# Kernel tuning notes

Hardware: AMD Instinct MI355X
Metric: run time of the kernel (lower is better)

## Reference

```python
"""One layer of a hybrid diffusion / flow-matching backbone over latent tokens.

Inputs:
  x     (BATCH, SEQ, D_MODEL)     noisy latent tokens (flattened GRID_W-wide grid)
  c     (BATCH, D_MODEL)          per-sample conditioning vector
  ctx   (BATCH, CTX_LEN, D_MODEL) context tokens (un-noised prefix, no grid)
  c_ctx (D_MODEL,)                learned constant conditioning vector for context tokens
  + stacked per-layer parameters (leading DEPTH axis)
Output:
  (BATCH, SEQ, D_MODEL) latent stream after DEPTH layers.

Each layer: adaLN-modulated pre-RMSNorm, ONE combined input projection whose columns are
partitioned into (a) a bidirectional RWKV-7 time-mixing branch, (b) a multi-head latent
attention branch, (c) a SiLU gate path per branch, (d) per-channel merge-gate logits.
Branches are projected to D_MODEL, merged by sigmoid gates, then one output projection and
an adaLN-gated residual. Context tokens share all weights, read only context; latent tokens
read context + latent.
"""
import jax, jax.numpy as jnp
from jax import lax

D_MODEL = 2048
BATCH = 2
SEQ = 8192
DEPTH = 1

CTX_LEN = 256
GRID_W = 64

RW_HEAD = 64
RW_WIDTH = D_MODEL // 2
RW_HEADS = RW_WIDTH // RW_HEAD
DECAY_LORA = 64
AAA_LORA = 64
CONV_W = 3
GN_EPS = 64e-5

MLA_HEADS = 8
QK_NOPE = 128
QK_ROPE = 64
QK_DIM = QK_NOPE + QK_ROPE
V_HEAD = 128
MLA_WIDTH = MLA_HEADS * V_HEAD
Q_LORA = 512
KV_LORA = 256
ROPE_BASE = 10000.0
Q_BLOCK = 128

EPS = 1e-6

IN_WIDTHS = (3 * RW_WIDTH,
             RW_WIDTH,
             2 * DECAY_LORA,
             2 * AAA_LORA,
             Q_LORA,
             KV_LORA,
             QK_ROPE,
             MLA_WIDTH,
             2 * D_MODEL)
IN_WIDTH = sum(IN_WIDTHS)


f32 = jnp.float32


def rmsnorm(x, w):
    xf = x.astype(f32)
    y = xf * lax.rsqrt(jnp.mean(xf * xf, axis=-1, keepdims=True) + EPS)
    return (y * w.astype(f32)).astype(x.dtype)


def modulation(cond, w_mod, b_mod):
    m = (jax.nn.silu(cond) @ w_mod + b_mod).reshape(-1, 1, 3 * D_MODEL)
    return jnp.split(m, 3, axis=-1)


def split_in(u):
    offs, acc = [], 0
    for w in IN_WIDTHS[:-1]:
        acc += w
        offs.append(acc)
    return jnp.split(u, offs, axis=-1)


def project_stream(h, norm_w, shift, scale, w_in):
    hm = rmsnorm(h, norm_w) * (1 + scale) + shift
    return split_in(hm @ w_in)


def centred_short_conv(u, w):
    up = jnp.pad(u, ((0, 0), (1, 1), (0, 0)))
    return up[:, :-2] * w[0] + up[:, 1:-1] * w[1] + up[:, 2:] * w[2]


def rwkv_prepare(u_rkv, u_wd, u_ad, conv_w, w0, w_decay_up, a0, w_a_up, k_k, k_a):
    B, L, _ = u_rkv.shape
    r, k, v = jnp.split(centred_short_conv(u_rkv, conv_w), 3, axis=-1)
    wd = jnp.tanh(u_wd.reshape(B, L, 2, DECAY_LORA))
    w_log = (w0 + jnp.einsum("bldr,drc->bldc", wd, w_decay_up)).astype(f32)
    decay = jnp.exp(-jnp.exp(-jax.nn.softplus(-w_log) - 0.5))
    a = jax.nn.sigmoid((a0 + jnp.einsum("bldr,drc->bldc",
                                        u_ad.reshape(B, L, 2, AAA_LORA), w_a_up)).astype(f32))
    kk = (k * k_k).reshape(B, L, RW_HEADS, RW_HEAD).astype(f32)
    kk = (kk * lax.rsqrt(jnp.sum(kk * kk, -1, keepdims=True) + 1e-12)).reshape(B, L, RW_WIDTH)
    k_mod = k[:, :, None, :].astype(f32) * (1 + (a - 1) * k_a.astype(f32))
    return r, v, kk, decay, a, k_mod


def to_scan_layout(t):
    B, L = t.shape[:2]
    t = t.reshape(B, L, 2, RW_HEADS, RW_HEAD).transpose(1, 2, 0, 3, 4).astype(f32)
    return jnp.stack([t[:, 0], jnp.flip(t[:, 1], 0)], axis=1)


def rwkv7_step(S, xs):
    r, w, k, v, kk, akk = xs
    sa = jnp.einsum("dbhij,dbhj->dbhi", S, -kk)
    S = S * w[..., None, :] + sa[..., :, None] * akk[..., None, :] + v[..., :, None] * k[..., None, :]
    return S, jnp.einsum("dbhij,dbhj->dbhi", S, r)


def rwkv_scan(r, v, kk, decay, a, k_mod, S0):
    B, L, _ = r.shape
    both = lambda t: jnp.broadcast_to(t[:, :, None, :], (B, L, 2, RW_WIDTH))
    xs = (to_scan_layout(both(r)), to_scan_layout(decay), to_scan_layout(k_mod),
          to_scan_layout(both(v)), to_scan_layout(both(kk)),
          to_scan_layout(a * kk[:, :, None, :]))
    S, ys = lax.scan(rwkv7_step, S0, xs)
    y = ys[:, 0] + jnp.flip(ys[:, 1], 0)
    return S, y.transpose(1, 0, 2, 3)


def rwkv_finish(r, v, k_mod, y, z, r_k, ln_w, ln_b):
    B, L, _ = r.shape
    mu = jnp.mean(y, -1, keepdims=True)
    var = jnp.mean(jnp.square(y - mu), -1, keepdims=True)
    yn = ((y - mu) * lax.rsqrt(var + GN_EPS)).reshape(B, L, RW_WIDTH) * ln_w + ln_b
    coef = jnp.einsum("blhn,bldhn,hn->blh", r.reshape(B, L, RW_HEADS, RW_HEAD).astype(f32),
                      k_mod.reshape(B, L, 2, RW_HEADS, RW_HEAD), r_k.astype(f32))
    bonus = (coef[..., None] * v.reshape(B, L, RW_HEADS, RW_HEAD).astype(f32)).reshape(B, L, RW_WIDTH)
    return (yn + bonus).astype(z.dtype) * jax.nn.silu(z)


def axial_rope_tables(rows):
    r_pos = jnp.broadcast_to(jnp.arange(rows)[:, None], (rows, GRID_W)).reshape(-1).astype(f32)
    c_pos = jnp.broadcast_to(jnp.arange(GRID_W)[None, :], (rows, GRID_W)).reshape(-1).astype(f32)
    axis_dim = QK_ROPE // 2
    inv = jnp.power(ROPE_BASE, -jnp.arange(0, axis_dim, 2, dtype=f32) / axis_dim)
    ang_r, ang_c = r_pos[:, None] * inv, c_pos[:, None] * inv
    return jnp.cos(ang_r), jnp.sin(ang_r), jnp.cos(ang_c), jnp.sin(ang_c)


def rope_axis(x, cos, sin):
    x1, x2 = jnp.split(x, 2, axis=-1)
    cos, sin = cos[None, :, None, :], sin[None, :, None, :]
    return jnp.concatenate([x1 * cos - x2 * sin, x2 * cos + x1 * sin], axis=-1)


def apply_axial_rope(x, tables):
    cos_r, sin_r, cos_c, sin_c = tables
    nope, rot = x[..., :QK_NOPE], x[..., QK_NOPE:].astype(f32)
    xr, xc = jnp.split(rot, 2, axis=-1)
    rot = jnp.concatenate([rope_axis(xr, cos_r, sin_r), rope_axis(xc, cos_c, sin_c)], axis=-1)
    return jnp.concatenate([nope, rot.astype(x.dtype)], axis=-1)


def mla_qkv(q_dn, kv_dn, k_rope, q_norm_w, w_uq, kv_norm_w, w_ukv, q_gain, k_gain, rope):
    B, L, _ = q_dn.shape
    q = (rmsnorm(q_dn, q_norm_w) @ w_uq).reshape(B, L, MLA_HEADS, QK_DIM)
    kv = (rmsnorm(kv_dn, kv_norm_w) @ w_ukv).reshape(B, L, MLA_HEADS, QK_NOPE + V_HEAD)
    k_nope, v = kv[..., :QK_NOPE], kv[..., QK_NOPE:]
    k = jnp.concatenate([k_nope, jnp.broadcast_to(k_rope[:, :, None, :], (B, L, MLA_HEADS, QK_ROPE))], -1)
    q, k = rmsnorm(q, q_gain), rmsnorm(k, k_gain)
    if rope is not None:
        q, k = apply_axial_rope(q, rope), apply_axial_rope(k, rope)
    return q, k, v


def attend(q, k, v):
    s = jnp.einsum("bqhd,bkhd->bhqk", q, k).astype(f32) * (QK_DIM ** -0.5)
    p = jax.nn.softmax(s, axis=-1).astype(v.dtype)
    return jnp.einsum("bhqk,bkhd->bqhd", p, v)


def blocked_attend(q, k, v):
    B, L, H, Dq = q.shape
    qb = q.reshape(B, L // Q_BLOCK, Q_BLOCK, H, Dq).transpose(1, 0, 2, 3, 4)
    out = lax.map(lambda qi: attend(qi, k, v), qb)
    return out.transpose(1, 0, 2, 3, 4).reshape(B, L, H * V_HEAD)


def merge_branches(o_rwkv, o_mla, gate_logits, w_br_r, w_br_m, w_out):
    g_r, g_m = jnp.split(jax.nn.sigmoid(gate_logits), 2, axis=-1)
    return (g_r * (o_rwkv @ w_br_r) + g_m * (o_mla @ w_br_m)) @ w_out


def setup_inputs(seed: int = 0) -> dict:
    key = jax.random.key(seed)
    ks = iter(jax.random.split(key, 32))
    nrm = lambda shape, s: jax.random.normal(next(ks), shape, f32) * s
    D = D_MODEL
    conv_centre = jnp.array([0.0, 1.0, 0.0], f32)[None, :, None]
    return {
        "x": nrm((BATCH, SEQ, D), 1.0),
        "c": nrm((BATCH, D), 1.0),
        "ctx": nrm((BATCH, CTX_LEN, D), 1.0),
        "c_ctx": nrm((D,), 1.0),
        "norm_w": 1.0 + nrm((DEPTH, D), 0.05),
        "w_mod": nrm((DEPTH, D, 3 * D), 0.5 * D ** -0.5),
        "b_mod": nrm((DEPTH, 3 * D), 0.01),
        "w_in": nrm((DEPTH, D, IN_WIDTH), D ** -0.5),
        "conv_rkv": conv_centre + nrm((DEPTH, CONV_W, 3 * RW_WIDTH), 0.2),
        "w0": jax.random.uniform(next(ks), (DEPTH, 2, RW_WIDTH), f32, -4.0, 1.0),
        "w_decay_up": nrm((DEPTH, 2, DECAY_LORA, RW_WIDTH), 0.1 * DECAY_LORA ** -0.5),
        "a0": nrm((DEPTH, 2, RW_WIDTH), 0.5),
        "w_a_up": nrm((DEPTH, 2, AAA_LORA, RW_WIDTH), 0.5 * AAA_LORA ** -0.5),
        "k_k": 0.85 + nrm((DEPTH, RW_WIDTH), 0.05),
        "k_a": 1.0 + nrm((DEPTH, RW_WIDTH), 0.05),
        "r_k": nrm((DEPTH, RW_HEADS, RW_HEAD), 0.1),
        "ln_x_w": 1.0 + nrm((DEPTH, RW_WIDTH), 0.05),
        "ln_x_b": nrm((DEPTH, RW_WIDTH), 0.01),
        "q_norm_w": 1.0 + nrm((DEPTH, Q_LORA), 0.05),
        "w_uq": nrm((DEPTH, Q_LORA, MLA_HEADS * QK_DIM), Q_LORA ** -0.5),
        "kv_norm_w": 1.0 + nrm((DEPTH, KV_LORA), 0.05),
        "w_ukv": nrm((DEPTH, KV_LORA, MLA_HEADS * (QK_NOPE + V_HEAD)), KV_LORA ** -0.5),
        "q_gain": 1.0 + nrm((DEPTH, QK_DIM), 0.05),
        "k_gain": 1.0 + nrm((DEPTH, QK_DIM), 0.05),
        "w_branch_rwkv": nrm((DEPTH, RW_WIDTH, D), RW_WIDTH ** -0.5),
        "w_branch_mla": nrm((DEPTH, MLA_WIDTH, D), MLA_WIDTH ** -0.5),
        "w_out": nrm((DEPTH, D, D), D ** -0.5),
    }


def reference(x, c, ctx, c_ctx, norm_w, w_mod, b_mod, w_in, conv_rkv, w0, w_decay_up, a0,
              w_a_up, k_k, k_a, r_k, ln_x_w, ln_x_b, q_norm_w, w_uq, kv_norm_w, w_ukv,
              q_gain, k_gain, w_branch_rwkv, w_branch_mla, w_out):
    B, L, _ = x.shape
    ROWS = L // GRID_W
    rope = axial_rope_tables(ROWS)
    for i in range(DEPTH):
        last = i == DEPTH - 1
        sh_x, sc_x, g_x = modulation(c, w_mod[i], b_mod[i])
        sh_c, sc_c, g_c = modulation(c_ctx, w_mod[i], b_mod[i])
        (rkv_x, zr_x, wd_x, ad_x, qd_x, kvd_x, kr_x, zm_x, mg_x) = project_stream(x, norm_w[i], sh_x, sc_x, w_in[i])
        (rkv_c, zr_c, wd_c, ad_c, qd_c, kvd_c, kr_c, zm_c, mg_c) = project_stream(ctx, norm_w[i], sh_c, sc_c, w_in[i])

        rw = (conv_rkv[i], w0[i], w_decay_up[i], a0[i], w_a_up[i], k_k[i], k_a[i])
        r_c, v_c, kk_c, dec_c, a_c, km_c = rwkv_prepare(rkv_c, wd_c, ad_c, *rw)
        r_x, v_x, kk_x, dec_x, a_x, km_x = rwkv_prepare(rkv_x, wd_x, ad_x, *rw)
        S0 = jnp.zeros((2, B, RW_HEADS, RW_HEAD, RW_HEAD), f32)
        S_ctx, y_c = rwkv_scan(r_c, v_c, kk_c, dec_c, a_c, km_c, S0)
        _, y_x = rwkv_scan(r_x, v_x, kk_x, dec_x, a_x, km_x, S_ctx)
        o_rw_x = rwkv_finish(r_x, v_x, km_x, y_x, zr_x, r_k[i], ln_x_w[i], ln_x_b[i])

        ml = (q_norm_w[i], w_uq[i], kv_norm_w[i], w_ukv[i], q_gain[i], k_gain[i])
        q_c, k_c, v_c_att = mla_qkv(qd_c, kvd_c, kr_c, *ml, None)
        q_x, k_x, v_x_att = mla_qkv(qd_x, kvd_x, kr_x, *ml, rope)
        att_x = blocked_attend(q_x, jnp.concatenate([k_x, k_c], axis=1),
                               jnp.concatenate([v_x_att, v_c_att], axis=1))
        o_ml_x = att_x * jax.nn.silu(zm_x)

        x_new = x + g_x * merge_branches(o_rw_x, o_ml_x, mg_x, w_branch_rwkv[i], w_branch_mla[i], w_out[i])
        if not last:
            o_rw_c = rwkv_finish(r_c, v_c, km_c, y_c, zr_c, r_k[i], ln_x_w[i], ln_x_b[i])
            o_ml_c = attend(q_c, k_c, v_c_att).reshape(B, -1, MLA_WIDTH) * jax.nn.silu(zm_c)
            ctx = ctx + g_c * merge_branches(o_rw_c, o_ml_c, mg_c, w_branch_rwkv[i], w_branch_mla[i], w_out[i])
        x = x_new
    return x
```

## Files before the change

### kernel.hip

```cpp
#include <hip/hip_runtime.h>
#include <hip/hip_cooperative_groups.h>
#include <cstdio>
#include <cstdint>
namespace cg = cooperative_groups;

#ifndef MK_N_LAUNCHES
#define MK_N_LAUNCHES 1
#endif

constexpr int DM = 2048, NB = 2, SEQ = 8192, CTXL = 256;
constexpr int TX = NB * SEQ, TC = NB * CTXL, TT = TX + TC;
constexpr int RW = 1024, RH = 16, RN = 64;
constexpr int MH = 8, QKD = 192, NOPE = 128, ROPE = 64, VH = 128;
constexpr int QL = 512, KVL = 256;
constexpr int NIN = 10496;
constexpr float EPS = 1e-6f, GN_EPS = 64e-5f;
constexpr int LD_RKV = 3072, LD_Z = 2048, LD_SM = 1280, LD_MG = 4096, LD_LW = 4096, LD_Q = 1536, LD_KV = 2048, LD_KR = 512;

typedef unsigned short bf16_t;
typedef short bf16x8 __attribute__((ext_vector_type(8)));
typedef float f32x4 __attribute__((ext_vector_type(4)));
typedef float f32x2 __attribute__((ext_vector_type(2)));
typedef float f32x16 __attribute__((ext_vector_type(16)));
typedef unsigned u32x4 __attribute__((ext_vector_type(4)));
typedef unsigned u32x2 __attribute__((ext_vector_type(2)));
typedef short s16x4 __attribute__((ext_vector_type(4)));
#define LAS __attribute__((address_space(3)))

constexpr size_t MiB = 1u << 20;
constexpr size_t WS_CTL = 0;
constexpr size_t WS_MOD = 1 * MiB;
constexpr size_t WS_WUQ = 2 * MiB;
constexpr size_t WS_WUKV = WS_WUQ + (size_t)1536 * 512 * 2;
constexpr size_t WS_WLORA = WS_WUKV + (size_t)2048 * 256 * 2;
constexpr size_t WS_WBR = WS_WLORA + (size_t)4096 * 256 * 2;
constexpr size_t WS_WBM = WS_WBR + (size_t)2048 * 1024 * 2;
constexpr size_t WS_WOUT = WS_WBM + (size_t)2048 * 1024 * 2;
constexpr size_t WS_URKV = 23 * MiB;
constexpr size_t WS_UZ = 122 * MiB;
constexpr size_t WS_USM = 186 * MiB;
constexpr size_t WS_WIN = 228 * MiB;
constexpr size_t WS_HM = 269 * MiB;
constexpr size_t WS_SCAN = 228 * MiB;
constexpr size_t WS_COEF = 492 * MiB;
constexpr size_t WS_QRAW = 228 * MiB;
constexpr size_t WS_KV = 276 * MiB;
constexpr size_t WS_KR = 342 * MiB;
constexpr size_t WS_MB = 228 * MiB;
constexpr size_t WS_END = 512 * MiB;
constexpr int REC_BYTES = 4 * 8192;
static_assert(WS_WOUT + (size_t)2048 * 2048 * 2 <= WS_URKV, "weights fit");
static_assert(WS_URKV + (size_t)TT * LD_RKV * 2 <= WS_UZ && WS_UZ + (size_t)TX * 2048 * 2 <= WS_USM && WS_USM + (size_t)TT * LD_SM * 2 <= WS_WIN, "U map");
static_assert(WS_WIN + (size_t)NIN * DM * 2 <= WS_HM && WS_HM + (size_t)TT * DM * 2 <= WS_END, "P2 map");
static_assert(WS_SCAN + (size_t)64 * 132 * REC_BYTES <= WS_COEF && WS_COEF + (size_t)2 * TX * 16 * 4 <= WS_END, "scan map");
static_assert(WS_QRAW + (size_t)TX * LD_Q * 2 <= WS_KV && WS_KV + (size_t)TT * LD_KV * 2 <= WS_KR && WS_KR + (size_t)TT * LD_KR * 2 <= WS_COEF, "mla map");
static_assert(WS_MB + (size_t)TX * DM * 2 <= WS_END, "merge map");

__device__ __forceinline__ unsigned f2bf(float f) { unsigned u = __builtin_bit_cast(unsigned, f); return (u + 0x7fffu + ((u >> 16) & 1u)) >> 16; }
__device__ __forceinline__ unsigned pk2(float lo, float hi) { return f2bf(lo) | (f2bf(hi) << 16); }
__device__ __forceinline__ float bf2f(unsigned short h) { return __builtin_bit_cast(float, (unsigned)h << 16); }
__device__ __forceinline__ float bflo(unsigned w) { return __builtin_bit_cast(float, w << 16); }
__device__ __forceinline__ float bfhi(unsigned w) { return __builtin_bit_cast(float, w & 0xffff0000u); }
typedef __bf16 bf16x2_t __attribute__((ext_vector_type(2)));
__device__ __forceinline__ unsigned cvt_pk_bf16(float lo, float hi) { const f32x2 v = {lo, hi}; const bf16x2_t b = __builtin_convertvector(v, bf16x2_t); return __builtin_bit_cast(unsigned, b); }
__device__ __forceinline__ float fast_sigmoid(float x) { return __builtin_amdgcn_rcpf(1.0f + __expf(-x)); }
__device__ __forceinline__ float sigmoidf_(float x) { return 1.0f / (1.0f + __expf(-x)); }
__device__ __forceinline__ float siluf_(float x) { return x / (1.0f + __expf(-x)); }
__device__ __forceinline__ float wave_sum(float v) {
#pragma unroll
    for (int o = 1; o < 64; o <<= 1) v += __shfl_xor(v, o);
    return v;
}
#define LDS_WAIT() asm volatile("s_waitcnt lgkmcnt(0)" ::: "memory")
#define VM_WAIT() asm volatile("s_waitcnt vmcnt(0)" ::: "memory")

namespace pg8 {
constexpr int BM = 256, BK = 64, HALF = 128, HTB = HALF * BK * 2  , STAGE_BYTES = 8 * HTB, NXCD = 8, WGM = 8;
__host__ __device__ __forceinline__ int lds_byte(int r, int c) { const int st = (r >> 4) * 2 + (c >> 5), rr = r & 15, cc = c & 31, ob = rr * 64 + cc * 2; return st * 1024 + (ob ^ (((ob >> 9) & 1) << 5)); }
__host__ __device__ __forceinline__ void stage_rc(int b, int& R, int& C) { const int st = b / 1024, sb = b % 1024, swz = sb ^ (((sb >> 9) & 1) << 5); R = (st >> 1) * 16 + swz / 64; C = (st & 1) * 32 + (swz % 64) / 2; }
__host__ __device__ __forceinline__ int perm32(int rho) { const int n = rho >> 4, i = rho & 15; return 8 * (i >> 2) + 4 * n + (i & 3); }

struct Unit { int pm, pn, kofs; };
struct Gemm { const bf16_t* A; const bf16_t* Bt; int M, N, K, lda, ldb; };

struct StaticOrder {
    int nM, nN, nwg, G, c;
    __host__ __device__ void init(int M, int N, int G_, int c_) { nM = M / BM; nN = N / BM; nwg = nM * nN; G = G_; c = c_; }
    __host__ __device__ bool next(int i, Unit& u) const {
        const long L = (long)i * G + c; if (L >= nwg) return false;
        int wgid = (int)L; { const int q = nwg / NXCD, r = nwg % NXCD, xcd = wgid % NXCD, off = wgid / NXCD; wgid = (xcd < r ? xcd * (q + 1) : r * (q + 1) + (xcd - r) * q) + off; }
        const int nig = WGM * nN, gid = wgid / nig, fm = gid * WGM, gsz = (nM - fm) < WGM ? (nM - fm) : WGM;
        u.pm = fm + ((wgid % nig) % gsz); u.pn = (wgid % nig) / gsz; u.kofs = 0; return true;
    }
};
struct ChainOrder { StaticOrder S; int KH;
    __host__ __device__ bool next(int i, Unit& u) const { if (!S.next(i >> 1, u)) return false; u.kofs = (i & 1) * KH; return true; } };

template <class Epi, class Sched = StaticOrder, bool ALIGN_EPI = true, bool SP2 = true>
__device__ __forceinline__ void gemm_phase(LAS unsigned char* lds, const Gemm g, const Sched& S, const Epi& E) {
    const int tid = threadIdx.x, wid = __builtin_amdgcn_readfirstlane(tid >> 6), lane = tid & 63, wr = wid >> 2, wc = wid & 3, fr = lane & 15, fq = lane >> 4;
    const int K = g.K, nt = K / BK;
    unsigned voffA[2], voffB[2];
#pragma unroll
    for (int i = 0; i < 2; ++i) { int R, C; stage_rc(tid * 16 + i * 8192, R, C); const int Rb = Epi::PERM ? ((R & ~31) + perm32(R & 31)) : R;
        voffA[i] = (unsigned)(R * g.lda + C) * 2u; voffB[i] = (unsigned)(Rb * g.ldb + C) * 2u; }
    const size_t kstep = (size_t)(BK * 2);
    const size_t hstepA = (size_t)HALF * g.lda * 2, hstepB = (size_t)HALF * g.ldb * 2;
    const size_t tstepA = 2 * hstepA, tstepB = 2 * hstepB;
    const unsigned ldsw = (unsigned)wid * 1024u;
    const int aoff = lds_byte(wr * 64 + fr, fq * 8), boff = lds_byte(wc * 32 + fr, fq * 8);
#define PG8_SA(b, h) (((b) * 2 + (h)) * HTB)
#define PG8_SB(b, h) ((4 + (b) * 2 + (h)) * HTB)
#define PG8_STAGE(bufoff, gbase, voff) do { _Pragma("unroll") for (int _i = 0; _i < 2; ++_i) \
        __builtin_amdgcn_global_load_lds((const unsigned*)((const char*)(gbase) + (voff)[_i]), (LAS unsigned*)(lds + (bufoff) + ldsw + _i * 8192), 16, 0, 0); } while (0)
#define PG8_LDA(dst, b, h) do { _Pragma("unroll") for (int m = 0; m < 4; ++m) _Pragma("unroll") for (int k = 0; k < 2; ++k) dst[m][k] = *(const LAS bf16x8*)(lds + PG8_SA(b, h) + aoff + m * 2048 + k * 1024); } while (0)
#define PG8_LDB(dst, b, h) do { _Pragma("unroll") for (int n = 0; n < 2; ++n) _Pragma("unroll") for (int k = 0; k < 2; ++k) dst[n][k] = *(const LAS bf16x8*)(lds + PG8_SB(b, h) + boff + n * 2048 + k * 1024); } while (0)
#define PG8_MMA(ai, bj, At, Bt) do { __builtin_amdgcn_s_setprio(1); _Pragma("unroll") for (int m = 0; m < 4; ++m) _Pragma("unroll") for (int n = 0; n < 2; ++n) _Pragma("unroll") for (int k = 0; k < 2; ++k) \
        acc[ai][bj][m][n] = __builtin_amdgcn_mfma_f32_16x16x32_bf16(Bt[n][k], At[m][k], acc[ai][bj][m][n], 0, 0, 0); __builtin_amdgcn_s_setprio(0); } while (0)
#define PG8_WAIT_V(n) asm volatile("s_waitcnt vmcnt(" #n ")" ::: "memory")
#define PG8_WAIT_L(n) asm volatile("s_waitcnt lgkmcnt(" #n ")" ::: "memory")
#define PG8_BAR __builtin_amdgcn_s_barrier()
#define PG8_SCHED __builtin_amdgcn_sched_barrier(0)
    Unit cur, nxt; int ui = 0;
    if (!S.next(0, cur)) return;
    f32x4 acc[2][2][4][2];
#pragma unroll
    for (int a = 0; a < 2; ++a)
#pragma unroll
        for (int b = 0; b < 2; ++b)
#pragma unroll
            for (int m = 0; m < 4; ++m)
#pragma unroll
                for (int n = 0; n < 2; ++n) acc[a][b][m][n] = (f32x4){0.f, 0.f, 0.f, 0.f};
    bf16x8 At[4][2], B0[2][2], B1[2][2];
    const char* cA = (const char*)g.A + (size_t)cur.pm * tstepA + cur.kofs * 2; const char* cB = (const char*)g.Bt + (size_t)cur.pn * tstepB + cur.kofs * 2;
    if constexpr (SP2) {
        PG8_STAGE(PG8_SB(0, 0), cB, voffB); PG8_STAGE(PG8_SB(0, 1), cB + hstepB, voffB); PG8_STAGE(PG8_SA(0, 0), cA, voffA); PG8_STAGE(PG8_SA(0, 1), cA + hstepA, voffA);
        if (wr == 1) PG8_BAR;
        PG8_WAIT_V(2); PG8_BAR;
        PG8_STAGE(PG8_SB(1, 0), cB + kstep, voffB); PG8_STAGE(PG8_SA(1, 0), cA + kstep, voffA); PG8_STAGE(PG8_SB(1, 1), cB + hstepB + kstep, voffB);
        PG8_WAIT_V(6); PG8_BAR;
    } else {
        PG8_STAGE(PG8_SB(0, 0), cB, voffB); PG8_STAGE(PG8_SA(0, 0), cA, voffA); PG8_STAGE(PG8_SB(0, 1), cB + hstepB, voffB); PG8_STAGE(PG8_SA(0, 1), cA + hstepA, voffA);
        if (wr == 1) PG8_BAR;
        PG8_WAIT_V(4); PG8_BAR;
        PG8_STAGE(PG8_SB(1, 0), cB + kstep, voffB); PG8_STAGE(PG8_SA(1, 0), cA + kstep, voffA); PG8_STAGE(PG8_SB(1, 1), cB + hstepB + kstep, voffB);
        PG8_WAIT_V(6); PG8_BAR;
    }
    for (;;) {
        const bool has_next = S.next(ui + 1, nxt);
        const char* nA = has_next ? (const char*)g.A + (size_t)nxt.pm * tstepA + nxt.kofs * 2 : cA; const char* nB = has_next ? (const char*)g.Bt + (size_t)nxt.pn * tstepB + nxt.kofs * 2 : cB;
        for (int t = 0; t < nt; t += 2) {
            const bool last = (t == nt - 2);
            const char* a1 = cA + (size_t)(t + 1) * kstep;
            const char* a2 = last ? nA : cA + (size_t)(t + 2) * kstep; const char* b2 = last ? nB : cB + (size_t)(t + 2) * kstep;
            const char* a3 = a2 + kstep; const char* b3 = b2 + kstep;
            if constexpr (SP2) {
            PG8_LDB(B0, 0, 0); PG8_LDB(B1, 0, 1); PG8_SCHED; PG8_LDA(At, 0, 0); PG8_STAGE(PG8_SA(1, 1), a1 + hstepA, voffA);
            PG8_WAIT_V(8); PG8_WAIT_L(0); PG8_BAR; PG8_MMA(0, 0, At, B0); PG8_MMA(0, 1, At, B1); PG8_BAR; PG8_SCHED;
            PG8_LDA(At, 0, 1); PG8_STAGE(PG8_SB(0, 0), b2, voffB); PG8_STAGE(PG8_SB(0, 1), b2 + hstepB, voffB); PG8_STAGE(PG8_SA(0, 0), a2, voffA);
            PG8_WAIT_V(8); PG8_WAIT_L(0); PG8_BAR; PG8_MMA(1, 0, At, B0); PG8_MMA(1, 1, At, B1); PG8_BAR; PG8_SCHED;
            PG8_LDB(B0, 1, 0); PG8_LDB(B1, 1, 1); PG8_SCHED; PG8_LDA(At, 1, 0); PG8_STAGE(PG8_SA(0, 1), a2 + hstepA, voffA);
            PG8_WAIT_V(8); PG8_WAIT_L(0); PG8_BAR; PG8_MMA(0, 0, At, B0); PG8_MMA(0, 1, At, B1); PG8_BAR; PG8_SCHED;
            PG8_LDA(At, 1, 1); PG8_STAGE(PG8_SB(1, 0), b3, voffB); PG8_STAGE(PG8_SB(1, 1), b3 + hstepB, voffB); PG8_STAGE(PG8_SA(1, 0), a3, voffA);
            PG8_WAIT_V(8); PG8_WAIT_L(0); PG8_BAR; PG8_MMA(1, 0, At, B0); PG8_MMA(1, 1, At, B1); PG8_BAR; PG8_SCHED;
            } else {
            PG8_LDB(B0, 0, 0); PG8_SCHED; PG8_LDA(At, 0, 0); PG8_STAGE(PG8_SA(1, 1), a1 + hstepA, voffA);
            PG8_WAIT_L(8); PG8_BAR; PG8_WAIT_L(0); PG8_MMA(0, 0, At, B0); PG8_BAR; PG8_SCHED;
            PG8_LDB(B1, 0, 1); PG8_STAGE(PG8_SB(0, 0), b2, voffB);
            PG8_BAR; PG8_WAIT_L(0); PG8_MMA(0, 1, At, B1); PG8_BAR;
            PG8_LDA(At, 0, 1); PG8_STAGE(PG8_SA(0, 0), a2, voffA);
            PG8_BAR; PG8_WAIT_L(0); PG8_MMA(1, 0, At, B0); PG8_BAR; PG8_SCHED;
            PG8_STAGE(PG8_SB(0, 1), b2 + hstepB, voffB);
            PG8_WAIT_V(6); PG8_BAR; PG8_MMA(1, 1, At, B1); PG8_BAR;
            PG8_LDB(B0, 1, 0); PG8_SCHED; PG8_LDA(At, 1, 0); PG8_STAGE(PG8_SA(0, 1), a2 + hstepA, voffA);
            PG8_WAIT_L(8); PG8_BAR; PG8_WAIT_L(0); PG8_MMA(0, 0, At, B0); PG8_BAR; PG8_SCHED;
            PG8_LDB(B1, 1, 1); PG8_STAGE(PG8_SB(1, 0), b3, voffB);
            PG8_BAR; PG8_WAIT_L(0); PG8_MMA(0, 1, At, B1); PG8_BAR;
            PG8_LDA(At, 1, 1); PG8_STAGE(PG8_SA(1, 0), a3, voffA);
            PG8_BAR; PG8_WAIT_L(0); PG8_MMA(1, 0, At, B0); PG8_BAR; PG8_SCHED;
            PG8_STAGE(PG8_SB(1, 1), b3 + hstepB, voffB);
            PG8_WAIT_V(6); PG8_BAR; PG8_MMA(1, 1, At, B1); PG8_BAR;
            }
        }
        if constexpr (ALIGN_EPI) { if (wr == 0) PG8_BAR; }
        bool chained = false;
        if constexpr (Epi::MID) { if (has_next && nxt.pm == cur.pm && nxt.pn == cur.pn) { E.mid(acc, cur, wr, wc, fr, fq); chained = true; } }
        if (!chained) E(acc, cur, wr, wc, fr, fq);
        if (!has_next) break;
        if (!chained) {
#pragma unroll
        for (int a = 0; a < 2; ++a)
#pragma unroll
            for (int b = 0; b < 2; ++b)
#pragma unroll
                for (int m = 0; m < 4; ++m)
#pragma unroll
                    for (int n = 0; n < 2; ++n) acc[a][b][m][n] = (f32x4){0.f, 0.f, 0.f, 0.f};
        }
        cur = nxt; cA = nA; cB = nB; ++ui;
        if constexpr (ALIGN_EPI) { if (wr == 1) PG8_BAR; }
    }
    PG8_WAIT_V(0);
    if constexpr (!ALIGN_EPI) { if (wr == 0) PG8_BAR; }
    PG8_BAR;
#undef PG8_SA
#undef PG8_SB
#undef PG8_STAGE
#undef PG8_LDA
#undef PG8_LDB
#undef PG8_MMA
#undef PG8_WAIT_V
#undef PG8_WAIT_L
#undef PG8_BAR
#undef PG8_SCHED
}

struct EpiBf16 {
    static constexpr bool PERM = true; static constexpr bool MID = false;
    bf16_t* O; int ldc;
    __device__ __forceinline__ void operator()(const f32x4 (&acc)[2][2][4][2], const Unit& u, int wr, int wc, int fr, int fq) const {
        const int row0 = u.pm * BM + wr * 64 + fr, col0 = u.pn * BM + wc * 32 + 8 * fq;
#pragma unroll
        for (int ai = 0; ai < 2; ++ai)
#pragma unroll
            for (int m = 0; m < 4; ++m) { bf16_t* rowp = O + (size_t)(row0 + ai * HALF + m * 16) * ldc + col0;
#pragma unroll
                for (int bj = 0; bj < 2; ++bj) { const f32x4 v0 = acc[ai][bj][m][0], v1 = acc[ai][bj][m][1];
                    u32x4 w; w.x = cvt_pk_bf16(v0[0], v0[1]); w.y = cvt_pk_bf16(v0[2], v0[3]); w.z = cvt_pk_bf16(v1[0], v1[1]); w.w = cvt_pk_bf16(v1[2], v1[3]);
                    *(u32x4*)(rowp + bj * HALF) = w; } }
    }
};
struct EpiInProj {
    static constexpr bool PERM = true; static constexpr bool MID = false;
    bf16_t *Urkv, *Uz, *Usm, *Umg;
    __device__ __forceinline__ void operator()(const f32x4 (&acc)[2][2][4][2], const Unit& u, int wr, int wc, int fr, int fq) const {
        bf16_t* base; int ldc, ct; const int pn = u.pn;
        if (pn < 12) { base = Urkv; ldc = LD_RKV; ct = pn; }
        else if (pn < 20) { if (u.pm >= TX / BM) return; base = Uz; ldc = LD_Z; ct = pn - 12; }
        else if (pn < 25) { base = Usm; ldc = LD_SM; ct = pn - 20; }
        else { if (u.pm >= TX / BM) return; base = Umg; ldc = LD_MG; ct = pn - 25; }
        const bool th = (pn == 23);
        const int row0 = u.pm * BM + wr * 64 + fr, col0 = ct * BM + wc * 32 + 8 * fq;
#pragma unroll
        for (int ai = 0; ai < 2; ++ai)
#pragma unroll
            for (int m = 0; m < 4; ++m) { bf16_t* rowp = base + (size_t)(row0 + ai * HALF + m * 16) * ldc + col0;
#pragma unroll
                for (int bj = 0; bj < 2; ++bj) { f32x4 v0 = acc[ai][bj][m][0], v1 = acc[ai][bj][m][1];
                    if (th && bj == 0) {
#pragma unroll
                        for (int e = 0; e < 4; ++e) { v0[e] = tanhf(v0[e]); v1[e] = tanhf(v1[e]); } }
                    u32x4 w; w.x = cvt_pk_bf16(v0[0], v0[1]); w.y = cvt_pk_bf16(v0[2], v0[3]); w.z = cvt_pk_bf16(v1[0], v1[1]); w.w = cvt_pk_bf16(v1[2], v1[3]);
                    *(u32x4*)(rowp + bj * HALF) = w; } }
    }
};
struct EpiBranchFused {
    static constexpr bool PERM = true, MID = true;
    const bf16_t* mg; bf16_t* Mb;
    __device__ __forceinline__ static float ratio(float a, float b) { a = fminf(fmaxf(a, -80.f), 80.f); b = fminf(fmaxf(b, -80.f), 80.f); return (1.0f + __expf(-b)) * __builtin_amdgcn_rcpf(1.0f + __expf(-a)); }
    __device__ __forceinline__ static float sig(float b) { b = fminf(fmaxf(b, -80.f), 80.f); return __builtin_amdgcn_rcpf(1.0f + __expf(-b)); }
    __device__ __forceinline__ void mid(f32x4 (&acc)[2][2][4][2], const Unit& u, int wr, int wc, int fr, int fq) const {
        const int row0 = u.pm * BM + wr * 64 + fr, col0 = u.pn * BM + wc * 32 + 8 * fq;
#pragma unroll
        for (int ai = 0; ai < 2; ++ai)
#pragma unroll
            for (int m = 0; m < 4; ++m) { const bf16_t* gp = mg + (size_t)(row0 + ai * HALF + m * 16) * LD_MG + col0;
#pragma unroll
                for (int bj = 0; bj < 2; ++bj) { const u32x4 ga = *(const u32x4*)(gp + bj * HALF), gb = *(const u32x4*)(gp + DM + bj * HALF);
                    f32x4& v0 = acc[ai][bj][m][0]; f32x4& v1 = acc[ai][bj][m][1];
                    v0[0] *= ratio(bflo(ga.x), bflo(gb.x)); v0[1] *= ratio(bfhi(ga.x), bfhi(gb.x)); v0[2] *= ratio(bflo(ga.y), bflo(gb.y)); v0[3] *= ratio(bfhi(ga.y), bfhi(gb.y));
                    v1[0] *= ratio(bflo(ga.z), bflo(gb.z)); v1[1] *= ratio(bfhi(ga.z), bfhi(gb.z)); v1[2] *= ratio(bflo(ga.w), bflo(gb.w)); v1[3] *= ratio(bfhi(ga.w), bfhi(gb.w)); } }
    }
    __device__ __forceinline__ void operator()(const f32x4 (&acc)[2][2][4][2], const Unit& u, int wr, int wc, int fr, int fq) const {
        const int row0 = u.pm * BM + wr * 64 + fr, col0 = u.pn * BM + wc * 32 + 8 * fq;
#pragma unroll
        for (int ai = 0; ai < 2; ++ai)
#pragma unroll
            for (int m = 0; m < 4; ++m) { const size_t row = (size_t)(row0 + ai * HALF + m * 16);
#pragma unroll
                for (int bj = 0; bj < 2; ++bj) { const int col = col0 + bj * HALF; const u32x4 gb = *(const u32x4*)(mg + row * LD_MG + DM + col);
                    f32x4 v0 = acc[ai][bj][m][0], v1 = acc[ai][bj][m][1];
                    v0[0] *= sig(bflo(gb.x)); v0[1] *= sig(bfhi(gb.x)); v0[2] *= sig(bflo(gb.y)); v0[3] *= sig(bfhi(gb.y));
                    v1[0] *= sig(bflo(gb.z)); v1[1] *= sig(bfhi(gb.z)); v1[2] *= sig(bflo(gb.w)); v1[3] *= sig(bfhi(gb.w));
                    u32x4 w; w.x = cvt_pk_bf16(v0[0], v0[1]); w.y = cvt_pk_bf16(v0[2], v0[3]); w.z = cvt_pk_bf16(v1[0], v1[1]); w.w = cvt_pk_bf16(v1[2], v1[3]);
                    *(u32x4*)(Mb + row * DM + col) = w; } }
    }
};
struct EpiOut {
    static constexpr bool PERM = false; static constexpr bool MID = false;
    const float* x; const float* mod; float* out;
    __device__ __forceinline__ void operator()(const f32x4 (&acc)[2][2][4][2], const Unit& u, int wr, int wc, int fr, int fq) const {
        const int b = (u.pm * BM) / SEQ; const float* gate = mod + (size_t)b * 6144 + 4096;
        const int col0 = u.pn * BM + wc * 32 + 4 * fq;
        f32x4 gv[2][2];
#pragma unroll
        for (int bj = 0; bj < 2; ++bj)
#pragma unroll
            for (int n = 0; n < 2; ++n) gv[bj][n] = *(const f32x4*)(gate + col0 + bj * HALF + n * 16);
#pragma unroll
        for (int ai = 0; ai < 2; ++ai)
#pragma unroll
            for (int m = 0; m < 4; ++m) { const size_t off = (size_t)(u.pm * BM + ai * HALF + wr * 64 + m * 16 + fr) * DM + col0;
#pragma unroll
                for (int bj = 0; bj < 2; ++bj)
#pragma unroll
                    for (int n = 0; n < 2; ++n) { const f32x4 xs = *(const f32x4*)(x + off + bj * HALF + n * 16);
                        *(f32x4*)(out + off + bj * HALF + n * 16) = xs + gv[bj][n] * acc[ai][bj][m][n]; } }
    }
};
}

namespace att {
constexpr int NW = 8, QBLK = 32, KVBLK = 64;
constexpr float SCALE = 0.07216878364870322f;
constexpr float THR = 8.f;
constexpr int KROW = 384;
constexpr int SHM_V = KVBLK * VH * 2, SHM_K = KVBLK * KROW;
constexpr int NQREG = 8, SHM_QR = NW * (12 - NQREG) * 1024;
constexpr int SHM_ATTN = 2 * SHM_V + 2 * SHM_K + NW * 64 * 4 + SHM_QR;
#define KSWZ(row, colB) ((row) * att::KROW + ((colB) ^ (((row) & 7) << 4)))
#define SBAR() __builtin_amdgcn_sched_barrier(0)
__device__ __forceinline__ int crow(int r, int hi) { return (r & 3) + 8 * (r >> 2) + 4 * hi; }
__device__ __forceinline__ void partialSM(f32x16& p0, f32x16& p1, float& m_reg, float& mn, float& alpha) {
  constexpr float C = SCALE * 1.4426950408889634f;
  float pmax = p0[0];
#pragma unroll
  for (int r = 1; r < 16; ++r) pmax = fmaxf(pmax, p0[r]);
#pragma unroll
  for (int r = 0; r < 16; ++r) pmax = fmaxf(pmax, p1[r]);
  { auto rr = __builtin_amdgcn_permlane32_swap(__float_as_uint(pmax), __float_as_uint(pmax), false, false);
    pmax = fmaxf(__uint_as_float(rr[0]), __uint_as_float(rr[1])); }
  if (__builtin_expect(__all(pmax - m_reg <= THR / SCALE), 1)) { mn = m_reg; alpha = 1.f; }
  else { mn = fmaxf(m_reg, pmax); alpha = __builtin_amdgcn_exp2f((m_reg - mn) * C); m_reg = mn; }
  float mnC = -mn * C;
#pragma unroll
  for (int r = 0; r < 16; ++r) p0[r] = fmaf(p0[r], C, mnC);
#pragma unroll
  for (int r = 0; r < 16; ++r) p1[r] = fmaf(p1[r], C, mnC);
#pragma unroll
  for (int r = 0; r < 16; ++r) p0[r] = __builtin_amdgcn_exp2f(p0[r]);
}
__device__ __forceinline__ void finishSM(f32x16& p0, f32x16& p1, float alpha, float& l_reg, bf16x8& pa0, bf16x8& pa1, bf16x8& pa2, bf16x8& pa3) {
#pragma unroll
  for (int r = 0; r < 16; ++r) p1[r] = __builtin_amdgcn_exp2f(p1[r]);
  float ps = 0;
#pragma unroll
  for (int r = 0; r < 16; ++r) ps += p0[r];
#pragma unroll
  for (int r = 0; r < 16; ++r) ps += p1[r];
  { auto rr = __builtin_amdgcn_permlane32_swap(__float_as_uint(ps), __float_as_uint(ps), false, false);
    ps = __uint_as_float(rr[0]) + __uint_as_float(rr[1]); }
  l_reg = l_reg * alpha + ps;
#define PK4(P, BASE, OUT) do { unsigned a0 = cvt_pk_bf16(P[BASE + 0], P[BASE + 1]), a1 = cvt_pk_bf16(P[BASE + 2], P[BASE + 3]);   \
    unsigned b0 = cvt_pk_bf16(P[BASE + 4], P[BASE + 5]), b1 = cvt_pk_bf16(P[BASE + 6], P[BASE + 7]);                              \
    auto r0 = __builtin_amdgcn_permlane32_swap(a0, b0, false, false); auto r1 = __builtin_amdgcn_permlane32_swap(a1, b1, false, false); \
    u32x4 w = {r0[0], r1[0], r0[1], r1[1]}; OUT = *reinterpret_cast<bf16x8*>(&w); } while (0)
  PK4(p0, 0, pa0); PK4(p0, 8, pa1); PK4(p1, 0, pa2); PK4(p1, 8, pa3);
#undef PK4
}
__device__ __forceinline__ void qkt(f32x16& p0, f32x16& p1, const char* Ks, const bf16x8* qr, const char* qrl, int r32, int hi) {
  p0 = f32x16{}; p1 = f32x16{};
#pragma unroll
  for (int d0 = 0; d0 < 12; ++d0) { const int cb = (d0 * 16 + hi * 8) * 2;
    bf16x8 b0 = *reinterpret_cast<const bf16x8*>(Ks + KSWZ(r32, cb));
    bf16x8 b1 = *reinterpret_cast<const bf16x8*>(Ks + KSWZ(32 + r32, cb));
    const bf16x8 qf = d0 < NQREG ? qr[d0 < NQREG ? d0 : 0] : *reinterpret_cast<const bf16x8*>(qrl + (d0 - NQREG) * 1024);
    p0 = __builtin_amdgcn_mfma_f32_32x32x16_bf16(b0, qf, p0, 0, 0, 0);
    p1 = __builtin_amdgcn_mfma_f32_32x32x16_bf16(b1, qf, p1, 0, 0, 0); }
}
__device__ __forceinline__ int v_st(int k, int c) { const int kk = (k & ~0xC) | ((k & 4) << 1) | ((k & 8) >> 1); return ((kk >> 3) * 4 + (c >> 5)) * 512 + ((kk & 7) * 32 + (c & 31)) * 2; }
__device__ __forceinline__ int v_rd_base(int lane) { return ((lane & 3) << 3) | (((lane >> 2) & 3) << 6) | (((lane >> 4) & 1) << 5) | (((lane >> 5) & 1) << 8); }
constexpr int v_rd_off(int d0, int ks, int half) { return d0 * 512 + ks * 4096 + half * 2048; }
template <int OFF> __device__ __forceinline__ s16x4 tr_read(int vb) {
  s16x4 r; asm volatile("ds_read_b64_tr_b16 %0, %1 offset:%2" : "=&v"(r) : "v"(vb), "i"(OFF) : "memory"); return r;
}
template <int D0> __device__ __forceinline__ void pv_one(f32x16& od, int vb, bf16x8 pa0, bf16x8 pa1, bf16x8 pa2, bf16x8 pa3) {
  const s16x4 l0 = tr_read<v_rd_off(D0, 0, 0)>(vb), h0 = tr_read<v_rd_off(D0, 0, 1)>(vb), l1 = tr_read<v_rd_off(D0, 1, 0)>(vb), h1 = tr_read<v_rd_off(D0, 1, 1)>(vb);
  const s16x4 l2 = tr_read<v_rd_off(D0, 2, 0)>(vb), h2 = tr_read<v_rd_off(D0, 2, 1)>(vb), l3 = tr_read<v_rd_off(D0, 3, 0)>(vb), h3 = tr_read<v_rd_off(D0, 3, 1)>(vb);
  asm volatile("s_waitcnt lgkmcnt(0)" ::: "memory"); SBAR();
#define PK(L, H) (bf16x8){L[0], L[1], L[2], L[3], H[0], H[1], H[2], H[3]}
  od = __builtin_amdgcn_mfma_f32_32x32x16_bf16(pa0, PK(l0, h0), od, 0, 0, 0);
  od = __builtin_amdgcn_mfma_f32_32x32x16_bf16(pa1, PK(l1, h1), od, 0, 0, 0);
  od = __builtin_amdgcn_mfma_f32_32x32x16_bf16(pa2, PK(l2, h2), od, 0, 0, 0);
  od = __builtin_amdgcn_mfma_f32_32x32x16_bf16(pa3, PK(l3, h3), od, 0, 0, 0);
#undef PK
}
__device__ __forceinline__ void pv_d0(f32x16* o, int vb, bf16x8 pa0, bf16x8 pa1, bf16x8 pa2, bf16x8 pa3) {
  pv_one<0>(o[0], vb, pa0, pa1, pa2, pa3); pv_one<1>(o[1], vb, pa0, pa1, pa2, pa3); pv_one<2>(o[2], vb, pa0, pa1, pa2, pa3); pv_one<3>(o[3], vb, pa0, pa1, pa2, pa3);
}

__device__ __forceinline__ void attn_unit(int b, int h, int qb, const bf16_t* __restrict__ Q, const bf16_t* __restrict__ KV, const bf16_t* __restrict__ KR,
                                          const bf16_t* __restrict__ Uz, bf16_t* __restrict__ Oml, char* lds) {
  const int tid = threadIdx.x, wid = tid >> 6, lane = tid & 63, r32 = lane & 31, hi = lane >> 5;
  char* V_lds = lds; char* K_lds = lds + 2 * SHM_V;
  float* ws = (float*)(lds + 2 * SHM_V + 2 * SHM_K) + wid * 64; float* li_l = ws; float* al_l = ws + 32;
  float m_reg = -1e30f, l_reg = 0; f32x16 o[4] = {}; bf16x8 qr[NQREG];
  char* qrl = lds + 2 * SHM_V + 2 * SHM_K + NW * 64 * 4 + wid * ((12 - NQREG) * 1024) + lane * 16;
  const long qrow0 = (long)b * SEQ + (long)qb * 256;
  const bf16_t* Qw = Q + (qrow0 + wid * QBLK + r32) * LD_Q + h * QKD + hi * 8;
#pragma unroll
  for (int d0 = 0; d0 < NQREG; ++d0) qr[d0] = *reinterpret_cast<const bf16x8*>(Qw + d0 * 16);
#pragma unroll
  for (int d0 = NQREG; d0 < 12; ++d0) *reinterpret_cast<bf16x8*>(qrl + (d0 - NQREG) * 1024) = *reinterpret_cast<const bf16x8*>(Qw + d0 * 16);
  const int sr = tid >> 4, sc = (tid & 15) * 8, vst0 = v_st(sr, sc), vst1 = v_st(32 + sr, sc);
  const int rr_ = tid >> 3, rc_ = (tid & 7) * 8;
  const int vb0 = (int)(uintptr_t)V_lds + v_rd_base(lane);
  const unsigned offk = (unsigned)((sr * LD_KV + h * 256 + sc) * 2), offr = (unsigned)((rr_ * LD_KR + h * 64 + rc_) * 2);
  struct { bf16x8 vs0, vs1, ks0, ks1, kr; } sr_[1];
#define TROW(t) ((t) < 128 ? (long)b * SEQ + (long)(t) * KVBLK : (long)TX + (long)b * CTXL + (long)((t) - 128) * KVBLK)
#define SLOAD(i, t) do { const char* kvt_ = (const char*)KV + (size_t)TROW(t) * (LD_KV * 2); const char* krt_ = (const char*)KR + (size_t)TROW(t) * (LD_KR * 2); \
    sr_[i].vs0 = *reinterpret_cast<const bf16x8*>(kvt_ + offk + 256u); sr_[i].vs1 = *reinterpret_cast<const bf16x8*>(kvt_ + offk + (unsigned)(32 * LD_KV * 2 + 256)); \
    sr_[i].ks0 = *reinterpret_cast<const bf16x8*>(kvt_ + offk); sr_[i].ks1 = *reinterpret_cast<const bf16x8*>(kvt_ + offk + (unsigned)(32 * LD_KV * 2)); \
    sr_[i].kr = *reinterpret_cast<const bf16x8*>(krt_ + offr); } while (0)
#define SWRITE(bb, i) do { *(bf16x8*)(V_lds + (bb) * SHM_V + vst0) = sr_[i].vs0;          \
    *(bf16x8*)(V_lds + (bb) * SHM_V + vst1) = sr_[i].vs1; const int kc = sc * 2;               \
    *(bf16x8*)(K_lds + (bb) * SHM_K + KSWZ(sr, kc)) = sr_[i].ks0;                       \
    *(bf16x8*)(K_lds + (bb) * SHM_K + KSWZ(32 + sr, kc)) = sr_[i].ks1;                  \
    *(bf16x8*)(K_lds + (bb) * SHM_K + KSWZ(rr_, 256 + rc_ * 2)) = sr_[i].kr; } while (0)
#define SWAIT() asm volatile("s_waitcnt vmcnt(0)" ::: "memory")
#define RESC(a) do { if (__any((a) < 1.f)) { if (hi == 0) al_l[r32] = (a); asm volatile("s_waitcnt lgkmcnt(0)" ::: "memory"); \
    _Pragma("unroll") for (int d = 0; d < 4; ++d) _Pragma("unroll") for (int r = 0; r < 16; ++r) o[d][r] *= al_l[crow(r, hi)]; } } while (0)
  f32x16 pA0, pA1, pB0, pB1; float mnA, mnB, alA, alB; bf16x8 pa0, pa1, pa2, pa3; constexpr int NT = (SEQ + CTXL) / KVBLK;
  constexpr int SE = 0, SO = 0;
  SLOAD(SE, 0); asm volatile("s_waitcnt vmcnt(0)" ::: "memory"); SWRITE(0, SE); __syncthreads();
  qkt(pA0, pA1, K_lds, qr, qrl, r32, hi); partialSM(pA0, pA1, m_reg, mnA, alA);
  SLOAD(SO, 1);
  SWAIT(); SWRITE(1, SO); __syncthreads();
  for (int j = 1; j + 1 < NT; j += 2) {
    SBAR(); qkt(pB0, pB1, K_lds + SHM_K, qr, qrl, r32, hi);
    finishSM(pA0, pA1, alA, l_reg, pa0, pa1, pa2, pa3); SBAR();
    SLOAD(SO, j + 1); SBAR();
    pv_d0(o, vb0, pa0, pa1, pa2, pa3); partialSM(pB0, pB1, m_reg, mnB, alB);
    __syncthreads(); SWAIT(); SWRITE(0, SE);
    RESC(alB); __syncthreads();
    SBAR(); qkt(pA0, pA1, K_lds, qr, qrl, r32, hi);
    finishSM(pB0, pB1, alB, l_reg, pa0, pa1, pa2, pa3); SBAR();
    SLOAD(SE, j + 2); SBAR();
    pv_d0(o, vb0 + SHM_V, pa0, pa1, pa2, pa3); partialSM(pA0, pA1, m_reg, mnA, alA);
    __syncthreads(); SWAIT(); SWRITE(1, SO);
    RESC(alA); __syncthreads();
  }
  SBAR(); qkt(pB0, pB1, K_lds + SHM_K, qr, qrl, r32, hi);
  finishSM(pA0, pA1, alA, l_reg, pa0, pa1, pa2, pa3); SBAR();
  pv_d0(o, vb0, pa0, pa1, pa2, pa3); partialSM(pB0, pB1, m_reg, mnB, alB);
  __syncthreads(); RESC(alB);
  finishSM(pB0, pB1, alB, l_reg, pa0, pa1, pa2, pa3); SBAR();
  pv_d0(o, vb0 + SHM_V, pa0, pa1, pa2, pa3);
  if (hi == 0) li_l[r32] = l_reg; asm volatile("s_waitcnt lgkmcnt(0)" ::: "memory");
  float rli[16];
#pragma unroll
  for (int r = 0; r < 16; ++r) rli[r] = __builtin_amdgcn_rcpf(li_l[crow(r, hi)]);
  const long orow0 = qrow0 + wid * QBLK;
#pragma unroll
  for (int r = 0; r < 16; ++r) { const long row = orow0 + crow(r, hi);
#pragma unroll
    for (int d0 = 0; d0 < 4; ++d0) { const int col = h * VH + d0 * 32 + r32;
      const float z = bf2f(Oml[row * LD_Z + col]);
      Oml[row * LD_Z + col] = (bf16_t)f2bf(o[d0][r] * rli[r] * siluf_(z)); } }
  __syncthreads();
#undef TROW
#undef SLOAD
#undef SWRITE
#undef SWAIT
#undef RESC
}
#undef SBAR
}

constexpr int NWAVES = 8, NTHREADS = 512;
constexpr int LDS_BYTES = 147456;
struct Args { const float* in[27]; float* out; unsigned char* ws; int ph_lo, ph_hi; };


__device__ __forceinline__ const float* kin(int i) {
    unsigned long long v; const unsigned long long ka = (unsigned long long)__builtin_amdgcn_kernarg_segment_ptr();
    asm volatile("s_load_dwordx2 %0, %1, %2\n\ts_waitcnt lgkmcnt(0)" : "=s"(v) : "s"(ka), "n"(i * 8) : "memory");
    return (const float*)(const __attribute__((address_space(1))) float*)v;
}

__device__ __forceinline__ void tr_item(const float* __restrict__ W, int ldw, int k0, int n0, bf16_t* __restrict__ WT, int ldd, int drow0, int dcol0,
                                        const float* __restrict__ ksc, LAS float* scr, int lane) {
    float wv[32];
#pragma unroll
    for (int i = 0; i < 32; ++i) wv[i] = W[(size_t)(k0 + 2 * i + (lane >> 5)) * ldw + n0 + (lane & 31)];
#pragma unroll
    for (int i = 0; i < 32; ++i) { const int kk = 2 * i + (lane >> 5); float v = wv[i]; if (ksc) v *= ksc[k0 + kk]; scr[kk * 33 + (lane & 31)] = v; }
    LDS_WAIT(); asm volatile("" ::: "memory");
    const int c = lane & 7;
#pragma unroll
    for (int j = 0; j < 4; ++j) { const int n = (lane >> 3) + 8 * j; const LAS float* s = scr + (8 * c) * 33 + n;
        u32x4 o; o.x = pk2(s[0 * 33], s[1 * 33]); o.y = pk2(s[2 * 33], s[3 * 33]); o.z = pk2(s[4 * 33], s[5 * 33]); o.w = pk2(s[6 * 33], s[7 * 33]);
        *(u32x4*)(WT + (size_t)(drow0 + n) * ldd + dcol0 + k0 + 8 * c) = o; }
    LDS_WAIT(); asm volatile("" ::: "memory");
}
__device__ __forceinline__ int inproj_dst(int n) {
    if (n < 3072) return n;
    if (n < 4096) return n;
    if (n < 4224) return 5888 + (n - 4096);
    if (n < 4352) return 6016 + (n - 4224);
    if (n < 4864) return 5120 + (n - 4352);
    if (n < 5120) return 5632 + (n - 4864);
    if (n < 5184) return 6144 + (n - 5120);
    if (n < 6208) return 4096 + (n - 5184);
    return 6400 + (n - 6208);
}
template <bool LATE> __device__ __forceinline__ void p0_weights(const Args& a, LAS unsigned char* lds, int gw, int NGW, int wave, int lane) {
    LAS float* scr = (LAS float*)(lds + wave * 16384);
    unsigned char* ws = a.ws;
    constexpr int I_IN = 32 * 322, I_PAD = 192, I_UQ = 8 * 48, I_UKV = 4 * 64, I_BR = 16 * 64, I_OUT = 32 * 64, I_LORA = 128;
    constexpr int NITEMS = I_IN + I_PAD + I_UQ + I_UKV + 2 * I_BR + I_OUT + I_LORA;
    constexpr int N_EARLY = I_IN + I_PAD + I_LORA, N_LATE = I_UQ + I_UKV + 2 * I_BR + I_OUT;
    for (int it = gw; it < (LATE ? N_LATE : N_EARLY); it += NGW) {
        int r = LATE ? it + I_IN + I_PAD : (it < I_IN + I_PAD ? it : it + N_LATE);
        if (r < I_IN) { const int kb = r / 322, nb = r % 322; tr_item(kin(7), 10304, 64 * kb, 32 * nb, (bf16_t*)(ws + WS_WIN), DM, inproj_dst(32 * nb), 0, nullptr, scr, lane); continue; } r -= I_IN;
        if (r < I_PAD) {
            const int kb = r / 6, nb = r % 6; bf16_t* d = (bf16_t*)(ws + WS_WIN) + (size_t)(6208 + 32 * nb) * DM + 64 * kb;
#pragma unroll
            for (int j = 0; j < 4; ++j) { const int n = (lane >> 3) + 8 * j; *(u32x4*)(d + (size_t)n * DM + 8 * (lane & 7)) = (u32x4){0u, 0u, 0u, 0u}; }
            continue; } r -= I_PAD;
        if (r < I_UQ) { const int kb = r / 48, nb = r % 48; tr_item(kin(19), 1536, 64 * kb, 32 * nb, (bf16_t*)(ws + WS_WUQ), 512, 32 * nb, 0, kin(18), scr, lane); continue; } r -= I_UQ;
        if (r < I_UKV) { const int kb = r / 64, nb = r % 64; tr_item(kin(21), 2048, 64 * kb, 32 * nb, (bf16_t*)(ws + WS_WUKV), 256, 32 * nb, 0, kin(20), scr, lane); continue; } r -= I_UKV;
        if (r < I_BR) { const int kb = r / 64, nb = r % 64; tr_item(kin(24), 2048, 64 * kb, 32 * nb, (bf16_t*)(ws + WS_WBR), 2048, 32 * nb, 0, nullptr, scr, lane); continue; } r -= I_BR;
        if (r < I_BR) { const int kb = r / 64, nb = r % 64; tr_item(kin(25), 2048, 64 * kb, 32 * nb, (bf16_t*)(ws + WS_WBR), 2048, 32 * nb, 1024, nullptr, scr, lane); continue; } r -= I_BR;
        if (r < I_OUT) { const int kb = r / 64, nb = r % 64; tr_item(kin(26), 2048, 64 * kb, 32 * nb, (bf16_t*)(ws + WS_WOUT), 2048, 32 * nb, 0, nullptr, scr, lane); continue; } r -= I_OUT;
        {
            const int g = r / 32, nb = r % 32; const float* src = (g < 2 ? kin(10) : kin(12)) + (size_t)(g & 1) * 64 * 1024;
            bf16_t* WT = (bf16_t*)(ws + WS_WLORA);
            for (int q = lane; q < 768; q += 64) { const int n = q / 24, ch = q % 24, kc = (ch < g * 8) ? ch : ch + 8;
                *(u32x4*)(WT + (size_t)(g * 1024 + 32 * nb + n) * 256 + kc * 8) = (u32x4){0u, 0u, 0u, 0u}; }
            tr_item(src, 1024, 0, 32 * nb, WT, 256, g * 1024 + 32 * nb, g * 64, nullptr, scr, lane);
        }
    }
}
__device__ __forceinline__ void p0_mod(const Args& a, LAS unsigned char* lds, int vb, int tid) {
    if (vb >= 192) return;
    const float* c = kin(1); const float* cc = kin(3); const float* wm = kin(5); const float* bm = kin(6);
    float* mod = (float*)(a.ws + WS_MOD);
    const int n0 = vb * 32, g = tid & 7, ks = tid >> 3;
    f32x4 acc0 = {0, 0, 0, 0}, acc1 = {0, 0, 0, 0}, acc2 = {0, 0, 0, 0};
#pragma unroll 8
    for (int i = 0; i < 32; ++i) { const int k = ks * 32 + i;
        const f32x4 w = *(const f32x4*)(wm + (size_t)k * 6144 + n0 + 4 * g);
        const float s0 = siluf_(c[k]), s1 = siluf_(c[2048 + k]), s2 = siluf_(cc[k]);
        acc0 += w * s0; acc1 += w * s1; acc2 += w * s2; }
    LAS float* red = (LAS float*)lds;
    *(LAS f32x4*)(red + (ks * 3 + 0) * 32 + 4 * g) = acc0; *(LAS f32x4*)(red + (ks * 3 + 1) * 32 + 4 * g) = acc1; *(LAS f32x4*)(red + (ks * 3 + 2) * 32 + 4 * g) = acc2;
    __syncthreads();
    if (tid < 96) { const int v = tid >> 5, col = tid & 31; float s = 0.f;
        for (int k = 0; k < 64; ++k) s += red[(k * 3 + v) * 32 + col];
        mod[v * 6144 + n0 + col] = s + bm[n0 + col]; }
    __syncthreads();
}
__device__ __forceinline__ void p1_hm(const Args& a, LAS unsigned char* lds, int gw, int NGW, int lane) {
    const float* nw = kin(4); const float* mod = (const float*)(a.ws + WS_MOD); bf16_t* hm = (bf16_t*)(a.ws + WS_HM);
    LAS float* tab = (LAS float*)lds; const float* xin = kin(0); const float* cin_ = kin(2);
    for (int i = threadIdx.x; i < 3 * 2048; i += NTHREADS) { const int v = i >> 11, c = i & 2047; tab[(v * 2) * 2048 + c] = nw[c] * (1.0f + mod[v * 6144 + 2048 + c]); tab[(v * 2 + 1) * 2048 + c] = mod[v * 6144 + c]; }
    __syncthreads();
    for (int m = gw; m < TT; m += NGW) {
        const float* xr; int v;
        if (m < TX) { xr = xin + (size_t)m * DM; v = m / SEQ; } else { xr = cin_ + (size_t)(m - TX) * DM; v = 2; }
        f32x4 xv[8]; float ss = 0.f;
#pragma unroll
        for (int j = 0; j < 8; ++j) { xv[j] = *(const f32x4*)(xr + 4 * (lane + 64 * j)); ss += (xv[j][0] * xv[j][0] + xv[j][1] * xv[j][1]) + (xv[j][2] * xv[j][2] + xv[j][3] * xv[j][3]); }
        const float rstd = rsqrtf(wave_sum(ss) * (1.f / DM) + EPS);
#pragma unroll
        for (int j = 0; j < 8; ++j) { const int c0 = 4 * (lane + 64 * j);
            const f32x4 gn = *(const LAS f32x4*)(tab + (v * 2) * 2048 + c0), sh = *(const LAS f32x4*)(tab + (v * 2 + 1) * 2048 + c0);
            const f32x4 y = (xv[j] * rstd) * gn + sh;
            u32x2 o; o.x = cvt_pk_bf16(y[0], y[1]); o.y = cvt_pk_bf16(y[2], y[3]);
            *(u32x2*)(hm + (size_t)m * DM + c0) = o; }
    }
}

__device__ __forceinline__ void unpack8(const u32x4 w, float* f) { f[0] = bflo(w.x); f[1] = bfhi(w.x); f[2] = bflo(w.y); f[3] = bfhi(w.y); f[4] = bflo(w.z); f[5] = bfhi(w.z); f[6] = bflo(w.w); f[7] = bfhi(w.w); }
__device__ __forceinline__ u32x4 pack8(const float* f) { u32x4 w; w.x = pk2(f[0], f[1]); w.y = pk2(f[2], f[3]); w.z = pk2(f[4], f[5]); w.w = pk2(f[6], f[7]); return w; }
__device__ __forceinline__ u32x4 pack8c(const float* f) { u32x4 w; w.x = cvt_pk_bf16(f[0], f[1]); w.y = cvt_pk_bf16(f[2], f[3]); w.z = cvt_pk_bf16(f[4], f[5]); w.w = cvt_pk_bf16(f[6], f[7]); return w; }
__device__ __forceinline__ float sum8sq(const float* f) { return ((f[0] * f[0] + f[1] * f[1]) + (f[2] * f[2] + f[3] * f[3])) + ((f[4] * f[4] + f[5] * f[5]) + (f[6] * f[6] + f[7] * f[7])); }
__device__ __forceinline__ float red8(float v) { v += __shfl_xor(v, 1); v += __shfl_xor(v, 2); v += __shfl_xor(v, 4); return v; }

namespace cs {
constexpr int RS = 144, SLOT = 64 * RS, NCHUNK = 132, NSEG = 4, CPS = NCHUNK / NSEG;
enum { S_KKD = 0, S_RD = 1, S_KINV = 2, S_AKINV = 3, S_NAKBT = 4, S_KKDT = 5, S_KBART = 6, S_VT = 7, S_AAKT = 8, S_AQK = 9, S_NAQA = 10, S_N = 11, S_NT = 12, S_F2 = 13, S_ST = 14,
       S_NB = 0, S_NBT = 2, S_F1 = 3, S_G1 = 11, S_G2 = 12, S_P = 0, S_RW = 2, S_M2 = 13, S_M4 = 3, S_PACC = 9 };
constexpr int OFF_WTOT = 15 * SLOT, OFF_GC = OFF_WTOT + 8 * 64 * 4, OFF_RN = OFF_GC + 256, OFF_LWW = S_N * SLOT, OFF_LWA = S_KKD * SLOT, OFF_RED1 = S_KINV * SLOT, OFF_RED2 = S_NAKBT * SLOT;
static_assert(OFF_RN + 8 * 8 * 4 <= 147456 - 256, "chunk scan LDS map");
#define CS_AR(s) (lds + (s) * cs::SLOT)
#define CS_BAR() asm volatile("s_waitcnt lgkmcnt(0)\n\ts_barrier" ::: "memory")

template <int KS0, int KS1> __device__ __forceinline__ f32x16 tile_nt(f32x16 acc, const LAS unsigned char* X, int m0, const LAS unsigned char* Y, int n0, int r32, int hi) {
#pragma unroll
    for (int ks = KS0; ks < KS1; ++ks) {
        const bf16x8 a = *(const LAS bf16x8*)(X + (m0 + r32) * RS + ks * 32 + hi * 16);
        const bf16x8 b = *(const LAS bf16x8*)(Y + (n0 + r32) * RS + ks * 32 + hi * 16);
        acc = __builtin_amdgcn_mfma_f32_32x32x16_bf16(a, b, acc, 0, 0, 0);
    }
    return acc;
}
__device__ __forceinline__ f32x16 tile_rng(int range, f32x16 acc, const LAS unsigned char* X, int m0, const LAS unsigned char* Y, int n0, int r32, int hi) {
    if (range == 0) return tile_nt<0, 4>(acc, X, m0, Y, n0, r32, hi);
    if (range == 1) return tile_nt<0, 2>(acc, X, m0, Y, n0, r32, hi);
    return tile_nt<2, 4>(acc, X, m0, Y, n0, r32, hi);
}
__device__ __forceinline__ void tile2_nt(f32x16& a0, const LAS unsigned char* X0, int m00, const LAS unsigned char* Y0, int n00, f32x16& a1, const LAS unsigned char* X1, int m01, const LAS unsigned char* Y1, int n01, int r32, int hi) {
#pragma unroll
    for (int ks = 0; ks < 4; ++ks) {
        const bf16x8 xa = *(const LAS bf16x8*)(X0 + (m00 + r32) * RS + ks * 32 + hi * 16), ya = *(const LAS bf16x8*)(Y0 + (n00 + r32) * RS + ks * 32 + hi * 16);
        const bf16x8 xb = *(const LAS bf16x8*)(X1 + (m01 + r32) * RS + ks * 32 + hi * 16), yb = *(const LAS bf16x8*)(Y1 + (n01 + r32) * RS + ks * 32 + hi * 16);
        a0 = __builtin_amdgcn_mfma_f32_32x32x16_bf16(xa, ya, a0, 0, 0, 0); a1 = __builtin_amdgcn_mfma_f32_32x32x16_bf16(xb, yb, a1, 0, 0, 0);
    }
}
__device__ __forceinline__ void tile3_nt(f32x16& a0, const LAS unsigned char* X0, const LAS unsigned char* Y0, f32x16& a1, const LAS unsigned char* X1, const LAS unsigned char* Y1,
                                         f32x16& a2, const LAS unsigned char* X2, const LAS unsigned char* Y2, int m0, int n0, int r32, int hi) {
#pragma unroll
    for (int ks = 0; ks < 4; ++ks) { const int xo = (m0 + r32) * RS + ks * 32 + hi * 16, yo = (n0 + r32) * RS + ks * 32 + hi * 16;
        a0 = __builtin_amdgcn_mfma_f32_32x32x16_bf16(*(const LAS bf16x8*)(X0 + xo), *(const LAS bf16x8*)(Y0 + yo), a0, 0, 0, 0);
        a1 = __builtin_amdgcn_mfma_f32_32x32x16_bf16(*(const LAS bf16x8*)(X1 + xo), *(const LAS bf16x8*)(Y1 + yo), a1, 0, 0, 0);
        a2 = __builtin_amdgcn_mfma_f32_32x32x16_bf16(*(const LAS bf16x8*)(X2 + xo), *(const LAS bf16x8*)(Y2 + yo), a2, 0, 0, 0); }
}
__device__ __forceinline__ void tile_diag_pair(f32x16& a0, f32x16& a1, const LAS unsigned char* X, const LAS unsigned char* Y, int r32, int hi) {
#pragma unroll
    for (int ks = 0; ks < 2; ++ks) {
        a0 = __builtin_amdgcn_mfma_f32_32x32x16_bf16(*(const LAS bf16x8*)(X + r32 * RS + ks * 32 + hi * 16), *(const LAS bf16x8*)(Y + r32 * RS + ks * 32 + hi * 16), a0, 0, 0, 0);
        a1 = __builtin_amdgcn_mfma_f32_32x32x16_bf16(*(const LAS bf16x8*)(X + (32 + r32) * RS + (ks + 2) * 32 + hi * 16), *(const LAS bf16x8*)(Y + (32 + r32) * RS + (ks + 2) * 32 + hi * 16), a1, 0, 0, 0);
    }
}
__device__ __forceinline__ void store_nat(LAS unsigned char* E, int m0, int n0, const f32x16& d, int r32, int hi) {
#pragma unroll
    for (int g = 0; g < 4; ++g) { u32x2 w; w.x = cvt_pk_bf16(d[4 * g], d[4 * g + 1]); w.y = cvt_pk_bf16(d[4 * g + 2], d[4 * g + 3]);
        *(LAS u32x2*)(E + (n0 + r32) * RS + (m0 + 8 * g + 4 * hi) * 2) = w; }
}
__device__ __forceinline__ void store_nat_g(bf16_t* E, int m0, int n0, const f32x16& d, int r32, int hi) {
#pragma unroll
    for (int g = 0; g < 4; ++g) { u32x2 w; w.x = cvt_pk_bf16(d[4 * g], d[4 * g + 1]); w.y = cvt_pk_bf16(d[4 * g + 2], d[4 * g + 3]);
        *(u32x2*)(E + (n0 + r32) * 64 + (m0 + 8 * g + 4 * hi)) = w; }
}
__device__ __forceinline__ void store_zero(LAS unsigned char* E, int m0, int n0, int r32, int hi) {
#pragma unroll
    for (int g = 0; g < 4; ++g) *(LAS u32x2*)(E + (n0 + r32) * RS + (m0 + 8 * g + 4 * hi) * 2) = (u32x2){0u, 0u};
}
__device__ __forceinline__ void add_nat(f32x16& d, const LAS unsigned char* E, int m0, int n0, int r32, int hi) {
#pragma unroll
    for (int g = 0; g < 4; ++g) { const u32x2 w = *(const LAS u32x2*)(E + (n0 + r32) * RS + (m0 + 8 * g + 4 * hi) * 2);
        d[4 * g] += bflo(w.x); d[4 * g + 1] += bfhi(w.x); d[4 * g + 2] += bflo(w.y); d[4 * g + 3] += bfhi(w.y); }
}
template <int MODE, bool NEG> __device__ __forceinline__ void mask_tile(f32x16& d, int m0, int n0, int r32, int hi) {
    const int n = n0 + r32;
#pragma unroll
    for (int r = 0; r < 16; ++r) { const int m = m0 + (r & 3) + 8 * (r >> 2) + 4 * hi;
        const bool keep = MODE == 0 ? (n < m) : (MODE == 1 ? (m <= n) : (m < n));
        d[r] = keep ? (NEG ? -d[r] : d[r]) : 0.f; }
}
template <int CTRL> __device__ __forceinline__ float dpp_addf(float v) { return v + __int_as_float(__builtin_amdgcn_update_dpp(0, __float_as_int(v), CTRL, 0xF, 0xF, true)); }
__device__ __forceinline__ float sum_oct(float v) { v = dpp_addf<0xB1>(v); v = dpp_addf<0x4E>(v); v = dpp_addf<0x141>(v); return v; }

__device__ __forceinline__ void g2l(LAS unsigned char* slot, const bf16_t* g, int tid) { *(LAS u32x4*)(slot + (tid >> 3) * RS + (tid & 7) * 16) = *(const u32x4*)(g + (tid >> 3) * 64 + (tid & 7) * 8); }
__device__ __forceinline__ void l2g(bf16_t* g, const LAS unsigned char* slot, int tid) { *(u32x4*)(g + (tid >> 3) * 64 + (tid & 7) * 8) = *(const LAS u32x4*)(slot + (tid >> 3) * RS + (tid & 7) * 16); }

struct Chain { int d, b, h; };
struct ChainConst { float cw[3][3], w0c, a0c, kkc, kac, rkc; bf16x8 wl[4]; };
struct Prefetch { u32x4 xq[4]; bf16x8 lx[4]; };
__device__ __forceinline__ int tok_row(const Chain& ch, int c, int t) {
    const int s = c * 64 + t;
    if (s < CTXL) return TX + ch.b * CTXL + (ch.d ? (CTXL - 1 - s) : s);
    const int u = s - CTXL; return ch.b * SEQ + (ch.d ? (SEQ - 1 - u) : u);
}
__device__ __forceinline__ void wave_geom(const Chain& ch, int c, int wave, int& rowbase, int& seqlen, int& tmin) {
    const int s0 = c * 64 + wave * 8; int tfirst;
    if (s0 < CTXL) { seqlen = CTXL; rowbase = TX + ch.b * CTXL; tfirst = ch.d ? (CTXL - 1 - s0) : s0; }
    else { const int u = s0 - CTXL; seqlen = SEQ; rowbase = ch.b * SEQ; tfirst = ch.d ? (SEQ - 1 - u) : u; }
    tmin = ch.d ? tfirst - 7 : tfirst;
}
__device__ __forceinline__ void pf_issue(Prefetch& pf, unsigned char* ws, const Chain& ch, int c, int wave, int lane) {
    const bf16_t* Urkv = (const bf16_t*)(ws + WS_URKV); const bf16_t* Usm = (const bf16_t*)(ws + WS_USM);
    int rowbase, seqlen, tmin; wave_geom(ch, c, wave, rowbase, seqlen, tmin);
#pragma unroll
    for (int k = 0; k < 4; ++k) { const int q = lane + 64 * k, i = q / 24, rem = q - 24 * i, e = rem >> 3, c8 = rem & 7;
        const int t = tmin - 1 + i; const bool ok = (t >= 0) && (t < seqlen);
        if (q < 240) pf.xq[k] = *(const u32x4*)(Urkv + (size_t)(rowbase + (ok ? t : tmin)) * LD_RKV + e * 1024 + ch.h * 64 + c8 * 8); }
    const int type = wave >> 2, mi = (wave >> 1) & 1, r32 = lane & 31, hi = lane >> 5;
    const bf16_t* xp = Usm + (size_t)tok_row(ch, c, 32 * mi + r32) * LD_SM + 768 + type * 128 + ch.d * 64 + hi * 8;
#pragma unroll
    for (int ks = 0; ks < 4; ++ks) pf.lx[ks] = *(const bf16x8*)(xp + ks * 16);
}

__device__ __forceinline__ void chunk(LAS unsigned char* lds, unsigned char* ws, const Chain ch, const ChainConst& cc, Prefetch& pf, int c, int c_end, int tid, int wave_, int lane_) {
    constexpr bool PASSB = true;
    int wave = wave_, lane = lane_; asm volatile("" : "+v"(wave), "+v"(lane));
    const int r32 = lane & 31, hi = lane >> 5;
    const bool latent = c >= CTXL / 64;
    {
        const int type = wave >> 2, mi = (wave >> 1) & 1, ni = wave & 1;
        f32x16 acc = {};
#pragma unroll
        for (int ks = 0; ks < 4; ++ks) acc = __builtin_amdgcn_mfma_f32_32x32x16_bf16(pf.lx[ks], cc.wl[ks], acc, 0, 0, 0);
        LAS float* o = (LAS float*)(lds + (type ? OFF_LWA : OFF_LWW));
#pragma unroll
        for (int r = 0; r < 16; ++r) o[(32 * mi + (r & 3) + 8 * (r >> 2) + 4 * hi) * 64 + 32 * ni + r32] = acc[r];
    }
    float rr[8], kkv[8], kmv[8], akv[8], vv[8], lgw[8], cum[8];
    int rowbase, seqlen, tmin; wave_geom(ch, c, wave, rowbase, seqlen, tmin);
    {
        LAS float* red1 = (LAS float*)(lds + OFF_RED1) + wave * 512; LAS float* red2 = (LAS float*)(lds + OFF_RED2) + wave * 512;
        LAS unsigned char* stg = lds + S_KBART * SLOT + wave * 3840;
#pragma unroll
        for (int k = 0; k < 4; ++k) if (lane + 64 * k < 240) *(LAS u32x4*)(stg + (lane + 64 * k) * 16) = pf.xq[k];
        asm volatile("s_waitcnt lgkmcnt(0)" ::: "memory");
        float x[10][3];
#pragma unroll
        for (int i = 0; i < 10; ++i)
#pragma unroll
            for (int e = 0; e < 3; ++e) x[i][e] = bf2f(*(const LAS bf16_t*)(stg + ((i * 3 + e) * 64 + lane) * 2));
        if (tmin == 0) { x[0][0] = 0.f; x[0][1] = 0.f; x[0][2] = 0.f; }
        if (tmin + 8 == seqlen) { x[9][0] = 0.f; x[9][1] = 0.f; x[9][2] = 0.f; }
#pragma unroll
        for (int jj = 0; jj < 8; ++jj) {
            rr[jj] = cc.cw[0][0] * x[jj][0] + cc.cw[1][0] * x[jj + 1][0] + cc.cw[2][0] * x[jj + 2][0];
            const float k = cc.cw[0][1] * x[jj][1] + cc.cw[1][1] * x[jj + 1][1] + cc.cw[2][1] * x[jj + 2][1];
            vv[jj] = cc.cw[0][2] * x[jj][2] + cc.cw[1][2] * x[jj + 1][2] + cc.cw[2][2] * x[jj + 2][2];
            kmv[jj] = k; kkv[jj] = k * cc.kkc; red1[jj * 64 + lane] = kkv[jj] * kkv[jj];
        }
        CS_BAR();
        const LAS float* lww = (const LAS float*)(lds + OFF_LWW); const LAS float* lwa = (const LAS float*)(lds + OFF_LWA);
#pragma unroll
        for (int jj = 0; jj < 8; ++jj) {
            const int tl = wave * 8 + (ch.d ? 7 - jj : jj);
            lgw[jj] = -0.6065306597126334f * fast_sigmoid(cc.w0c + lww[tl * 64 + lane]);
            const float a = fast_sigmoid(cc.a0c + lwa[tl * 64 + lane]);
            const float k = kmv[jj]; kmv[jj] = k * (1.0f + (a - 1.0f) * cc.kac); akv[jj] = a * kkv[jj];
            if (PASSB) red2[jj * 64 + lane] = rr[jj] * kmv[jj] * cc.rkc;
        }
        asm volatile("s_waitcnt lgkmcnt(0)" ::: "memory");
        { const int tk = lane >> 3, cg = lane & 7; const f32x4 q0 = *(const LAS f32x4*)(red1 + tk * 64 + cg * 8), q1 = *(const LAS f32x4*)(red1 + tk * 64 + cg * 8 + 4);
          const float ss = sum_oct(((q0[0] + q0[1]) + (q0[2] + q0[3])) + ((q1[0] + q1[1]) + (q1[2] + q1[3])));
          LAS float* rnl = (LAS float*)(lds + OFF_RN) + wave * 8; if (cg == 0) rnl[tk] = rsqrtf(ss + 1e-12f);
          if (PASSB && latent) { const f32x4 p0 = *(const LAS f32x4*)(red2 + tk * 64 + cg * 8), p1 = *(const LAS f32x4*)(red2 + tk * 64 + cg * 8 + 4);
              const float cf = sum_oct(((p0[0] + p0[1]) + (p0[2] + p0[3])) + ((p1[0] + p1[1]) + (p1[2] + p1[3])));
              if (cg == 0) ((float*)(ws + WS_COEF))[((size_t)ch.d * TX + rowbase + tmin + tk) * 16 + ch.h] = cf; }
          asm volatile("s_waitcnt lgkmcnt(0)" ::: "memory");
          const f32x4 n0 = *(const LAS f32x4*)rnl, n1 = *(const LAS f32x4*)(rnl + 4);
#pragma unroll
          for (int jj = 0; jj < 8; ++jj) { const float rn = jj < 4 ? n0[jj & 3] : n1[jj & 3]; kkv[jj] *= rn; akv[jj] *= rn; } }
        if (ch.d) { float s = 0.f;
#pragma unroll
            for (int jj = 7; jj >= 0; --jj) { s += lgw[jj]; cum[jj] = s; } ((LAS float*)(lds + OFF_WTOT))[wave * 64 + lane] = s; }
        else { float s = 0.f;
#pragma unroll
            for (int jj = 0; jj < 8; ++jj) { s += lgw[jj]; cum[jj] = s; } ((LAS float*)(lds + OFF_WTOT))[wave * 64 + lane] = s; }
    }
    CS_BAR();
    {
        const LAS float* wt = (const LAS float*)(lds + OFF_WTOT);
        float pre = 0.f, tot = 0.f;
#pragma unroll
        for (int w = 0; w < 8; ++w) { const float v = wt[w * 64 + lane]; tot += v; pre += (w < wave) ? v : 0.f; }
        if (wave == 0) ((LAS float*)(lds + OFF_GC))[lane] = __expf(tot);
        float kkdT[8], nakT[8], kbT[8], vT[8];
#pragma unroll
        for (int jj = 0; jj < 8; ++jj) {
            const int i = ch.d ? 7 - jj : jj, t = wave * 8 + i;
            const float cm = pre + cum[jj], e1 = __expf(cm - lgw[jj]), e2 = __expf(cm), e3 = __expf(-cm), e4 = __expf(tot - cm);
            const float kkd = kkv[jj] * e1;
            *(LAS bf16_t*)(CS_AR(S_KKD) + t * RS + lane * 2) = (bf16_t)cvt_pk_bf16(kkd, 0.f);
            *(LAS bf16_t*)(CS_AR(S_RD) + t * RS + lane * 2) = (bf16_t)cvt_pk_bf16(rr[jj] * e2, 0.f);
            *(LAS bf16_t*)(CS_AR(S_KINV) + t * RS + lane * 2) = (bf16_t)cvt_pk_bf16(kmv[jj] * e3, 0.f);
            *(LAS bf16_t*)(CS_AR(S_AKINV) + t * RS + lane * 2) = (bf16_t)cvt_pk_bf16(akv[jj] * e3, 0.f);
            if (ch.d) { kkdT[7 - jj] = kkd; nakT[7 - jj] = -akv[jj] * e4; kbT[7 - jj] = kmv[jj] * e4; vT[7 - jj] = vv[jj]; }
            else { kkdT[jj] = kkd; nakT[jj] = -akv[jj] * e4; kbT[jj] = kmv[jj] * e4; vT[jj] = vv[jj]; }
        }
        *(LAS u32x4*)(CS_AR(S_KKDT) + lane * RS + wave * 16) = pack8c(kkdT); *(LAS u32x4*)(CS_AR(S_NAKBT) + lane * RS + wave * 16) = pack8c(nakT);
        *(LAS u32x4*)(CS_AR(S_KBART) + lane * RS + wave * 16) = pack8c(kbT); *(LAS u32x4*)(CS_AR(S_VT) + lane * RS + wave * 16) = pack8c(vT);
    }
    if (c + 1 < c_end) pf_issue(pf, ws, ch, c + 1, wave, lane);
    CS_BAR();
    {
        constexpr int NTASK = PASSB ? 15 : 9;
        int pA, kA, pB, kB; { const int t0 = 2 * wave, t1 = 2 * wave + 1; pA = t0 / 3; kA = t0 % 3; pB = t1 / 3; kB = t1 % 3; if (!PASSB) { if (pA >= 1) pA += 2; if (pB >= 1) pB += 2; } }
        const bool doA = 2 * wave < NTASK, doB = 2 * wave + 1 < NTASK;
#define S1_GEOM(p, k, m0, n0, sx, sy, so) const bool lw_##m0 = ((p) == 0 || (p) == 4); const int m0 = (k) == 0 ? 0 : ((k) == 1 ? 32 : (lw_##m0 ? 32 : 0)), n0 = (k) == 0 ? 0 : ((k) == 1 ? 32 : (lw_##m0 ? 0 : 32)); \
        const int sx = ((p) == 0 || (p) == 4) ? S_KKD : ((p) == 1 ? S_KINV : S_AKINV), sy = (p) == 0 ? S_KINV : ((p) == 4 ? S_AKINV : ((p) == 3 ? S_KKD : S_RD)), so = (p) == 0 ? S_AAKT : ((p) == 1 ? S_AQK : ((p) == 2 ? S_NAQA : ((p) == 3 ? S_N : S_NT)));
#define S1_FIN(p, acc, m0, n0, so) do { if ((p) == 0) mask_tile<0, false>(acc, m0, n0, r32, hi); else if ((p) == 1) mask_tile<1, false>(acc, m0, n0, r32, hi); else if ((p) == 2) mask_tile<1, true>(acc, m0, n0, r32, hi); \
            else if ((p) == 3) mask_tile<2, true>(acc, m0, n0, r32, hi); else mask_tile<0, true>(acc, m0, n0, r32, hi); \
            store_nat(CS_AR(so), m0, n0, acc, r32, hi); if ((p) == 4) store_nat(CS_AR(S_F2), m0, n0, acc, r32, hi); } while (0)
        if (doA) {
            S1_GEOM(pA, kA, mA, nA, sxA, syA, soA) S1_GEOM(pB, kB, mB, nB, sxB, syB, soB)
            f32x16 a0 = {}, a1 = {};
            if (doB) { tile2_nt(a0, CS_AR(sxA), mA, CS_AR(syA), nA, a1, CS_AR(sxB), mB, CS_AR(syB), nB, r32, hi); S1_FIN(pA, a0, mA, nA, soA); S1_FIN(pB, a1, mB, nB, soB); }
            else { a0 = tile_nt<0, 4>(a0, CS_AR(sxA), mA, CS_AR(syA), nA, r32, hi); S1_FIN(pA, a0, mA, nA, soA); }
        }
        if (wave == 7) {
            store_zero(CS_AR(S_AAKT), 0, 32, r32, hi); store_zero(CS_AR(S_N), 32, 0, r32, hi); store_zero(CS_AR(S_NT), 0, 32, r32, hi); store_zero(CS_AR(S_F2), 0, 32, r32, hi);
            if (PASSB) { store_zero(CS_AR(S_AQK), 32, 0, r32, hi); store_zero(CS_AR(S_NAQA), 32, 0, r32, hi); } }
#undef S1_GEOM
#undef S1_FIN
    }
    CS_BAR();
    if (wave < 2) {
        const int r0 = 32 * wave, k0 = 2 * wave;
#define T32(acc, X, xr, xk, Y, yr, yk) do { _Pragma("unroll") for (int ks = 0; ks < 2; ++ks) acc = __builtin_amdgcn_mfma_f32_32x32x16_bf16( \
            *(const LAS bf16x8*)(CS_AR(X) + ((xr) + r32) * RS + ((xk) + ks) * 32 + hi * 16), *(const LAS bf16x8*)(CS_AR(Y) + ((yr) + r32) * RS + ((yk) + ks) * 32 + hi * 16), acc, 0, 0, 0); } while (0)
#define ADD_I(acc) do { _Pragma("unroll") for (int r = 0; r < 16; ++r) if ((r & 3) + 8 * (r >> 2) + 4 * hi == r32) acc[r] += 1.0f; } while (0)
#define WWAIT() asm volatile("s_waitcnt lgkmcnt(0)" ::: "memory")
#define INV_IT(XN, XNT, ON, ONT, DOSQ, PN, PNT, FI, FO, EI, EIr, EIk, EO, DOF, LASTI) do { \
            f32x16 d1 = {}, d2 = {}, df = {}, de = {}; \
            if (DOSQ) { T32(d1, XN, r0, k0, XNT, r0, k0); T32(d2, XNT, r0, k0, XN, r0, k0); } \
            if (DOF) { T32(df, PN, r0, k0, FI, r0, k0); add_nat(df, CS_AR(FI), r0, r0, r32, hi); add_nat(df, CS_AR(PNT), r0, r0, r32, hi); if (LASTI) ADD_I(df); \
                if (wave == 1) { T32(de, PNT, r0, k0, EI, EIr, EIk); add_nat(de, CS_AR(EI), 16 * (EIk), EIr, r32, hi); add_nat(de, CS_AR(PN), r0, r0, r32, hi); if (LASTI) ADD_I(de); } } \
            if (DOSQ) { store_nat(CS_AR(ONT), r0, r0, d1, r32, hi); store_nat(CS_AR(ON), r0, r0, d2, r32, hi); } \
            if (DOF) { store_nat(CS_AR(FO), r0, r0, df, r32, hi); if (wave == 1) store_nat(CS_AR(EO), 0, 32, de, r32, hi); } \
            WWAIT(); } while (0)
        INV_IT(S_N, S_NT, S_NB, S_NBT, true, 0, 0, 0, 0, 0, 0, 0, 0, false, false);
        INV_IT(S_NB, S_NBT, S_N, S_NT, true, S_NB, S_NBT, S_F2, S_F1, S_N, 32, 2, S_NB, true, false);
        INV_IT(S_N, S_NT, S_NB, S_NBT, true, S_N, S_NT, S_F1, S_F2, S_NB, 32, 0, S_NBT, true, false);
        INV_IT(S_NB, S_NBT, S_N, S_NT, true, S_NB, S_NBT, S_F2, S_F1, S_NBT, 32, 0, S_NB, true, false);
        INV_IT(0, 0, 0, 0, false, S_N, S_NT, S_F1, S_F2, S_NB, 32, 0, S_NBT, true, true);
    }
    CS_BAR();
    if (wave == 1) {
        f32x16 z = {}; T32(z, S_N, 32, 0, S_F2, 0, 0); store_nat(CS_AR(S_F1), 32, 0, z, r32, hi); WWAIT();
        f32x16 t = {}; T32(t, S_NBT, 32, 0, S_F1, 0, 2); store_nat(CS_AR(S_F2), 32, 0, t, r32, hi);
    }
    CS_BAR();
#undef T32
#undef ADD_I
#undef WWAIT
#undef INV_IT
    { const int p = wave >> 2, m0 = ((wave >> 1) & 1) * 32, n0 = (wave & 1) * 32; f32x16 acc = {};
      if (p == 0) { acc = tile_nt<0, 4>(acc, CS_AR(S_F2), m0, CS_AR(S_NAKBT), n0, r32, hi); store_nat(CS_AR(S_G1), m0, n0, acc, r32, hi); }
      else if (PASSB) { if (m0 == 32 && n0 == 0) store_zero(CS_AR(S_G2), m0, n0, r32, hi);
          else { acc = tile_nt<0, 4>(acc, CS_AR(S_F2), m0, CS_AR(S_NAQA), n0, r32, hi); store_nat(CS_AR(S_G2), m0, n0, acc, r32, hi); } } }
    CS_BAR();
    bf16_t* rec = (bf16_t*)(ws + WS_SCAN) + ((size_t)((ch.d * 2 + ch.b) * 16 + ch.h) * NCHUNK + c) * (4 * 4096);
    { const int q = wave >> 2, m0 = ((wave >> 1) & 1) * 32, n0 = (wave & 1) * 32;
      if (q == 0) {
          f32x16 a0 = {}, a1 = {}; tile2_nt(a0, CS_AR(S_KKDT), m0, CS_AR(S_G1), n0, a1, CS_AR(S_AAKT), m0, CS_AR(S_G1), n0, r32, hi);
          if (m0 == n0) { const float gc = ((const LAS float*)(lds + OFF_GC))[n0 + r32];
#pragma unroll
              for (int r = 0; r < 16; ++r) if ((r & 3) + 8 * (r >> 2) + 4 * hi == r32) a0[r] += gc; }
          store_nat_g(rec, m0, n0, a0, r32, hi); store_nat(CS_AR(S_M2), m0, n0, a1, r32, hi);
      } else if (PASSB) {
          f32x16 a0 = {}, a1 = {}; tile2_nt(a0, CS_AR(S_KKDT), m0, CS_AR(S_G2), n0, a1, CS_AR(S_AAKT), m0, CS_AR(S_G2), n0, r32, hi);
          add_nat(a0, CS_AR(S_RD), m0, n0, r32, hi); store_nat_g(rec + 4096, m0, n0, a0, r32, hi); store_nat(CS_AR(S_M4), m0, n0, a1, r32, hi);
      } }
    CS_BAR();
    { const int p = wave >> 2, m0 = ((wave >> 1) & 1) * 32, n0 = (wave & 1) * 32; f32x16 a0 = {}, a1 = {};
      if (p == 0) {
          tile2_nt(a0, CS_AR(S_KBART), m0, CS_AR(S_VT), n0, a1, CS_AR(S_M2), m0, CS_AR(S_VT), n0, r32, hi); a0 = a0 + a1;
          store_nat_g(rec + 8192, m0, n0, a0, r32, hi);
      } else if (latent) {
          tile2_nt(a0, CS_AR(S_AQK), m0, CS_AR(S_VT), n0, a1, CS_AR(S_M4), m0, CS_AR(S_VT), n0, r32, hi); a0 = a0 + a1;
          store_nat_g(rec + 12288, m0, n0, a0, r32, hi);
      } }
    CS_BAR();
}

__device__ __forceinline__ void scan_stage1(LAS unsigned char* lds, unsigned char* ws, int unit, int tid, int wave, int lane) {
    const int chain = (unit & 7) * 8 + ((unit >> 3) >> 2), seg = (unit >> 3) & 3;
    const Chain ch{chain >> 5, (chain >> 4) & 1, chain & 15};
    const int r32 = lane & 31, hi = lane >> 5;
    ChainConst cc;
    { const int chn = ch.h * 64 + lane; const float* cwp = kin(8);
#pragma unroll
      for (int t = 0; t < 3; ++t)
#pragma unroll
          for (int e = 0; e < 3; ++e) cc.cw[t][e] = cwp[t * 3072 + e * 1024 + chn];
      cc.w0c = kin(9)[ch.d * 1024 + chn]; cc.a0c = kin(11)[ch.d * 1024 + chn]; cc.kkc = kin(13)[chn]; cc.kac = kin(14)[chn]; cc.rkc = kin(15)[chn];
      const int type = wave >> 2, ni = wave & 1, g = type * 2 + ch.d;
      const bf16_t* yp = (const bf16_t*)(ws + WS_WLORA) + (size_t)(g * 1024 + ch.h * 64 + 32 * ni + r32) * 256 + g * 64 + hi * 8;
#pragma unroll
      for (int ks = 0; ks < 4; ++ks) cc.wl[ks] = *(const bf16x8*)(yp + ks * 16); }
    Prefetch pf; pf_issue(pf, ws, ch, seg * CPS, wave, lane);
    for (int c = seg * CPS; c < (seg + 1) * CPS; ++c) chunk(lds, ws, ch, cc, pf, c, (seg + 1) * CPS, tid, wave, lane);
}

__device__ __forceinline__ void scan_stage2(LAS unsigned char* lds, unsigned char* ws, int chain, int iq, int tid, int wave, int lane) {
    unsigned char* recs = ws + WS_SCAN + (size_t)chain * NCHUNK * REC_BYTES;
    constexpr int RSLOT = 20480, NRING = 5, AHEAD = 4, OFF_HB = NRING * RSLOT;
    const int r32 = lane & 31, hi = lane >> 5, qr = 16 * iq + (r32 & 15), sw = (qr >> 1) & 7;
#define FRAG(M, rowb, s) ({ const int row_ = (rowb) + r32, k_ = (row_ >> 1) & 7; const u32x2 lo_ = *(const LAS u32x2*)((M) + row_ * 128 + (((2 * (s)) ^ k_) << 4) + 8 * hi); \
            const u32x2 hi_ = *(const LAS u32x2*)((M) + row_ * 128 + (((2 * (s) + 1) ^ k_) << 4) + 8 * hi); const u32x4 w_ = {lo_.x, lo_.y, hi_.x, hi_.y}; __builtin_bit_cast(bf16x8, w_); })
    if (wave >= 2) {
        if (wave < 7) {
        const int lw = wave - 2;
        unsigned soff[4];
#pragma unroll
        for (int k = 0; k < 4; ++k) { const int i = lw * 4 + k;
            const int mat = i < 16 ? (i >> 3) : (i < 18 ? 2 : 3), prow = (i < 16 ? (i & 7) : (i & 1)) * 8 + (lane >> 3), row = prow + (i < 16 ? 0 : 16 * iq), cp = lane & 7;
            soff[k] = (unsigned)(mat * 8192 + row * 128 + ((cp ^ ((row >> 1) & 7)) << 4)); }
#define DMA_CHUNK(c_) do { const unsigned char* rp_ = recs + (size_t)(c_) * REC_BYTES; LAS unsigned char* dp_ = lds + ((c_) % NRING) * RSLOT + lw * 4096; \
            _Pragma("unroll") for (int k = 0; k < 4; ++k) __builtin_amdgcn_global_load_lds((const unsigned*)(rp_ + soff[k]), (LAS unsigned*)(dp_ + k * 1024), 16, 0, 0); } while (0)
        DMA_CHUNK(0); DMA_CHUNK(1); DMA_CHUNK(2); DMA_CHUNK(3);
        asm volatile("s_waitcnt vmcnt(12)\n\ts_barrier" ::: "memory");
        for (int c = 0; c < NCHUNK; ++c) {
            if (c + AHEAD < NCHUNK) { DMA_CHUNK(c + AHEAD); asm volatile("s_waitcnt vmcnt(12)\n\ts_barrier" ::: "memory"); }
            else asm volatile("s_waitcnt vmcnt(0)\n\ts_barrier" ::: "memory");
        }
#undef DMA_CHUNK
        } else { for (int c = 0; c <= NCHUNK; ++c) asm volatile("s_barrier" ::: "memory"); }
    } else if (wave == 0) {
        f32x16 h0 = {}, h1 = {};
        bf16x8 hb[4];
#pragma unroll
        for (int s4 = 0; s4 < 4; ++s4) { const u32x4 z = {0u, 0u, 0u, 0u}; hb[s4] = __builtin_bit_cast(bf16x8, z); *(LAS u32x4*)(lds + OFF_HB + s4 * 1024 + lane * 16) = z; }
        CS_BAR();
        for (int c = 0; c < NCHUNK; ++c) {
            const LAS unsigned char* Pm = lds + (c % NRING) * RSLOT; const LAS unsigned char* Qm = Pm + 16384 - 16 * iq * 128;
            bf16x8 pa[2][4]; u32x2 qv[2][4];
#pragma unroll
            for (int s4 = 0; s4 < 4; ++s4) { pa[0][s4] = FRAG(Pm, 0, s4); pa[1][s4] = FRAG(Pm, 32, s4); }
#pragma unroll
            for (int g = 0; g < 4; ++g) { qv[0][g] = *(const LAS u32x2*)(Qm + qr * 128 + ((g ^ sw) << 4) + 8 * hi); qv[1][g] = *(const LAS u32x2*)(Qm + qr * 128 + (((4 + g) ^ sw) << 4) + 8 * hi); }
            asm volatile("s_waitcnt lgkmcnt(0)" ::: "memory"); __builtin_amdgcn_sched_barrier(0);
            f32x16 n0, n1;
#pragma unroll
            for (int g = 0; g < 4; ++g) { n0[4 * g] = bflo(qv[0][g].x); n0[4 * g + 1] = bfhi(qv[0][g].x); n0[4 * g + 2] = bflo(qv[0][g].y); n0[4 * g + 3] = bfhi(qv[0][g].y);
                n1[4 * g] = bflo(qv[1][g].x); n1[4 * g + 1] = bfhi(qv[1][g].x); n1[4 * g + 2] = bflo(qv[1][g].y); n1[4 * g + 3] = bfhi(qv[1][g].y); }
#pragma unroll
            for (int s4 = 0; s4 < 4; ++s4) { n0 = __builtin_amdgcn_mfma_f32_32x32x16_bf16(pa[0][s4], hb[s4], n0, 0, 0, 0); n1 = __builtin_amdgcn_mfma_f32_32x32x16_bf16(pa[1][s4], hb[s4], n1, 0, 0, 0); }
            h0 = n0; h1 = n1;
            LAS unsigned char* hbw = lds + OFF_HB + ((c + 1) & 1) * 4096 + lane * 16;
#pragma unroll
            for (int s4 = 0; s4 < 4; ++s4) { const f32x16& hs = (s4 < 2) ? h0 : h1; const int o = 8 * (s4 & 1);
                u32x4 w; w.x = cvt_pk_bf16(hs[o], hs[o + 1]); w.y = cvt_pk_bf16(hs[o + 2], hs[o + 3]); w.z = cvt_pk_bf16(hs[o + 4], hs[o + 5]); w.w = cvt_pk_bf16(hs[o + 6], hs[o + 7]);
                hb[s4] = __builtin_bit_cast(bf16x8, w); *(LAS u32x4*)(hbw + s4 * 1024) = w; }
            CS_BAR();
        }
    } else {
        CS_BAR();
        for (int c = 0; c < NCHUNK; ++c) {
            const LAS unsigned char* Pm = lds + (c % NRING) * RSLOT; const LAS unsigned char* Rm = Pm + 8192; const LAS unsigned char* Ym = Pm + 18432 - 16 * iq * 128;
            if (c >= CTXL / 64) {
                bf16x8 ra[2][4], hb[4]; u32x2 yv[2][4];
                const LAS unsigned char* hbr = lds + OFF_HB + (c & 1) * 4096 + lane * 16;
#pragma unroll
                for (int s4 = 0; s4 < 4; ++s4) { ra[0][s4] = FRAG(Rm, 0, s4); ra[1][s4] = FRAG(Rm, 32, s4); hb[s4] = *(const LAS bf16x8*)(hbr + s4 * 1024); }
#pragma unroll
                for (int g = 0; g < 4; ++g) { yv[0][g] = *(const LAS u32x2*)(Ym + qr * 128 + ((g ^ sw) << 4) + 8 * hi); yv[1][g] = *(const LAS u32x2*)(Ym + qr * 128 + (((4 + g) ^ sw) << 4) + 8 * hi); }
                asm volatile("s_waitcnt lgkmcnt(0)" ::: "memory"); __builtin_amdgcn_sched_barrier(0);
                f32x16 y0, y1;
#pragma unroll
                for (int g = 0; g < 4; ++g) { y0[4 * g] = bflo(yv[0][g].x); y0[4 * g + 1] = bfhi(yv[0][g].x); y0[4 * g + 2] = bflo(yv[0][g].y); y0[4 * g + 3] = bfhi(yv[0][g].y);
                    y1[4 * g] = bflo(yv[1][g].x); y1[4 * g + 1] = bfhi(yv[1][g].x); y1[4 * g + 2] = bflo(yv[1][g].y); y1[4 * g + 3] = bfhi(yv[1][g].y); }
#pragma unroll
                for (int s4 = 0; s4 < 4; ++s4) { y0 = __builtin_amdgcn_mfma_f32_32x32x16_bf16(ra[0][s4], hb[s4], y0, 0, 0, 0); y1 = __builtin_amdgcn_mfma_f32_32x32x16_bf16(ra[1][s4], hb[s4], y1, 0, 0, 0); }
                unsigned char* yo = recs + (size_t)c * REC_BYTES + 24576 + qr * 128 + 8 * hi;
#pragma unroll
                for (int g = 0; g < 4; ++g) { u32x2 w0, w1; w0.x = cvt_pk_bf16(y0[4 * g], y0[4 * g + 1]); w0.y = cvt_pk_bf16(y0[4 * g + 2], y0[4 * g + 3]); w1.x = cvt_pk_bf16(y1[4 * g], y1[4 * g + 1]); w1.y = cvt_pk_bf16(y1[4 * g + 2], y1[4 * g + 3]);
                    if (r32 < 16) { *(u32x2*)(yo + 16 * g) = w0; *(u32x2*)(yo + 64 + 16 * g) = w1; } }
            }
            CS_BAR();
        }
    }
#undef FRAG
}
#undef CS_BAR
#undef CS_AR
}

__device__ __forceinline__ void p5_finish(LAS unsigned char* lds, unsigned char* ws, int vb, int G) {
    const int tid = threadIdx.x, tk = tid >> 3, cg = tid & 7;
    const bf16_t* Urkv = (const bf16_t*)(ws + WS_URKV); bf16_t* Z = (bf16_t*)(ws + WS_UZ);
    const float* cff = (const float*)(ws + WS_COEF); const float* cfb = cff + (size_t)TX * 16;
    const float* cwp = kin(8); const float* lnw = kin(16); const float* lnb = kin(17);
    constexpr int NU = NB * RH * (SEQ / 64);
    struct In { u32x4 yf, yb, x0, x1, x2, zw; float cf; };
#define P5_LOAD(I, u_) do { const int cf_ = (u_) & 127, h_ = ((u_) >> 7) & 15, b_ = (u_) >> 11; \
        const unsigned char* rf_ = ws + WS_SCAN + ((size_t)((0 * 2 + b_) * 16 + h_) * cs::NCHUNK + 4 + cf_) * REC_BYTES + 24576; \
        const unsigned char* rb_ = ws + WS_SCAN + ((size_t)((1 * 2 + b_) * 16 + h_) * cs::NCHUNK + 4 + (127 - cf_)) * REC_BYTES + 24576; \
        I.yf = *(const u32x4*)(rf_ + tid * 16); I.yb = *(const u32x4*)(rb_ + tid * 16); \
        const int m_ = b_ * SEQ + cf_ * 64 + tk, tl_ = cf_ * 64 + tk; const bf16_t* p_ = Urkv + (size_t)m_ * LD_RKV + 2048 + h_ * 64 + cg * 8; \
        I.x0 = *(const u32x4*)(p_ - (tl_ > 0 ? LD_RKV : 0)); I.x1 = *(const u32x4*)p_; I.x2 = *(const u32x4*)(p_ + (tl_ < SEQ - 1 ? LD_RKV : 0)); \
        I.zw = *(const u32x4*)(Z + (size_t)m_ * LD_Z + h_ * 64 + cg * 8); I.cf = cff[(size_t)m_ * 16 + h_] + cfb[(size_t)m_ * 16 + h_]; } while (0)
    In cur, nxt;
    for (int ub = vb; ub < NU / 16; ub += G) {
    const int u0 = ub * 16, u1 = u0 + 16;
    float pc0[8], pc1[8], pc2[8], plw[8], plb[8];
    if (u0 < NU) { const int chn0 = ((u0 >> 7) & 15) * 64 + cg * 8;
#pragma unroll
        for (int e = 0; e < 8; ++e) { pc0[e] = cwp[2048 + chn0 + e]; pc1[e] = cwp[3072 + 2048 + chn0 + e]; pc2[e] = cwp[2 * 3072 + 2048 + chn0 + e]; plw[e] = lnw[chn0 + e]; plb[e] = lnb[chn0 + e]; }
        P5_LOAD(cur, u0); }
    for (int u = u0; u < u1; ++u) {
        const int cf = u & 127, h = (u >> 7) & 15, b = u >> 11;
        __syncthreads();
        *(LAS u32x4*)(lds + (tid >> 3) * 144 + (tid & 7) * 16) = cur.yf;
        *(LAS u32x4*)(lds + 9216 + (tid >> 3) * 144 + (tid & 7) * 16) = cur.yb;
        const int m = b * SEQ + cf * 64 + tk, tl = cf * 64 + tk, ch0 = h * 64 + cg * 8;
        float xa[8], xb[8], xc[8], z[8], y[8];
        unpack8(cur.x0, xa); unpack8(cur.x1, xb); unpack8(cur.x2, xc); unpack8(cur.zw, z);
        const float cf_ = cur.cf; const float wl = tl > 0 ? 1.f : 0.f, wr = tl < SEQ - 1 ? 1.f : 0.f;
        if (u + 1 < u1) P5_LOAD(nxt, u + 1);
        __syncthreads();
        float sy = 0.f;
#pragma unroll
        for (int e = 0; e < 8; ++e) { const int i = cg * 8 + e; y[e] = bf2f(*(const LAS bf16_t*)(lds + i * 144 + tk * 2)) + bf2f(*(const LAS bf16_t*)(lds + 9216 + i * 144 + (63 - tk) * 2)); sy += y[e]; }
        const float mu = cs::sum_oct(sy) * (1.f / 64.f);
        float sv = 0.f;
#pragma unroll
        for (int e = 0; e < 8; ++e) { y[e] -= mu; sv += y[e] * y[e]; }
        const float rstd = rsqrtf(cs::sum_oct(sv) * (1.f / 64.f) + GN_EPS);
        float o[8];
#pragma unroll
        for (int e = 0; e < 8; ++e) { const float v = pc0[e] * (wl * xa[e]) + pc1[e] * xb[e] + pc2[e] * (wr * xc[e]);
            o[e] = (y[e] * rstd * plw[e] + plb[e] + cf_ * v) * siluf_(z[e]); }
        *(u32x4*)(Z + (size_t)m * LD_Z + ch0) = pack8c(o);
        cur = nxt;
    }
    }
#undef P5_LOAD
}

__device__ __forceinline__ void p7_mla(const Args& a, int gw, int NGW, int lane) {
    const bf16_t* Usm = (const bf16_t*)(a.ws + WS_USM); bf16_t* Q = (bf16_t*)(a.ws + WS_QRAW); bf16_t* KV = (bf16_t*)(a.ws + WS_KV); bf16_t* KR = (bf16_t*)(a.ws + WS_KR);
    const float* qg = kin(22); const float* kg = kin(23);
    const int h = lane >> 3, j = lane & 7;
    float inv[8];
#pragma unroll
    for (int e = 0; e < 8; ++e) inv[e] = exp2f(-(float)(8 * (j & 1) + e) * 0.8304820237218406f);
    for (int m = gw; m < TT; m += NGW) {
        const bool latent = m < TX; const int tl = m % SEQ;
        const float pos = (float)((j < 4) ? (tl >> 6) : (tl & 63));
        float cs[8], sn[8];
#pragma unroll
        for (int e = 0; e < 8; ++e) { const float ang = pos * inv[e]; float t = ang * 0.15915494309189535f; t -= floorf(t); sn[e] = __builtin_amdgcn_sinf(t); cs[e] = __builtin_amdgcn_cosf(t); }
        float f[8];
        unpack8(*(const u32x4*)(Usm + (size_t)m * LD_SM + 8 * lane), f); const float s_q = rsqrtf(wave_sum(sum8sq(f)) * (1.f / QL) + EPS);
        { const u32x2 w = *(const u32x2*)(Usm + (size_t)m * LD_SM + 512 + 4 * lane); const float t0 = bflo(w.x), t1 = bfhi(w.x), t2 = bflo(w.y), t3 = bfhi(w.y); f[0] = (t0 * t0 + t1 * t1) + (t2 * t2 + t3 * t3); }
        const float s_kv = rsqrtf(wave_sum(f[0]) * (1.f / KVL) + EPS);
        float kr[8]; unpack8(*(const u32x4*)(Usm + (size_t)m * LD_SM + 1024 + 8 * j), kr);
        if (latent) {
            bf16_t* qp = Q + (size_t)m * LD_Q + h * QKD + 8 * j;
            float q0[8], q1[8], q2[8];
            unpack8(*(const u32x4*)(qp), q0); unpack8(*(const u32x4*)(qp + 64), q1); unpack8(*(const u32x4*)(qp + 128), q2);
#pragma unroll
            for (int e = 0; e < 8; ++e) { q0[e] *= s_q; q1[e] *= s_q; q2[e] *= s_q; }
            const float rq = rsqrtf(red8(sum8sq(q0) + sum8sq(q1) + sum8sq(q2)) * (1.f / QKD) + EPS);
#pragma unroll
            for (int e = 0; e < 8; ++e) { q0[e] *= rq * qg[8 * j + e]; q1[e] *= rq * qg[64 + 8 * j + e]; q2[e] *= rq * qg[128 + 8 * j + e]; }
#pragma unroll
            for (int e = 0; e < 8; ++e) { const float pr = __shfl_xor(q2[e], 2); q2[e] = (j & 2) ? (q2[e] * cs[e] + pr * sn[e]) : (q2[e] * cs[e] - pr * sn[e]); }
            *(u32x4*)(qp) = pack8(q0); *(u32x4*)(qp + 64) = pack8(q1); *(u32x4*)(qp + 128) = pack8(q2);
        }
        {
            bf16_t* kp = KV + (size_t)m * LD_KV + h * 256 + 8 * j;
            float k0[8], k1[8], v0[8], v1[8];
            unpack8(*(const u32x4*)(kp), k0); unpack8(*(const u32x4*)(kp + 64), k1); unpack8(*(const u32x4*)(kp + 128), v0); unpack8(*(const u32x4*)(kp + 192), v1);
#pragma unroll
            for (int e = 0; e < 8; ++e) { k0[e] *= s_kv; k1[e] *= s_kv; v0[e] *= s_kv; v1[e] *= s_kv; }
            const float rk = rsqrtf(red8(sum8sq(k0) + sum8sq(k1) + sum8sq(kr)) * (1.f / QKD) + EPS);
            float ro[8];
#pragma unroll
            for (int e = 0; e < 8; ++e) { k0[e] *= rk * kg[8 * j + e]; k1[e] *= rk * kg[64 + 8 * j + e]; ro[e] = kr[e] * rk * kg[128 + 8 * j + e]; }
#pragma unroll
            for (int e = 0; e < 8; ++e) { const float pr = __shfl_xor(ro[e], 2); if (latent) ro[e] = (j & 2) ? (ro[e] * cs[e] + pr * sn[e]) : (ro[e] * cs[e] - pr * sn[e]); }
            *(u32x4*)(kp) = pack8(k0); *(u32x4*)(kp + 64) = pack8(k1); *(u32x4*)(kp + 128) = pack8(v0); *(u32x4*)(kp + 192) = pack8(v1);
            *(u32x4*)(KR + (size_t)m * LD_KR + h * 64 + 8 * j) = pack8(ro);
        }
    }
}


#define XB_TMO      128
#define XB_XCNT(j)  (256  + 64 * (j))
#define XB_XSUB(j)  (1280 + 64 * (j))
#define XB_XGEN(j)  (2304 + 64 * (j))
#define XB_TOP      3328
#define XB_TOPGEN   3392
#define XCD_BAR_WORDS 3456
#define XB_SPIN_CAP (1u << 18)
__device__ __forceinline__ unsigned xb_ld(unsigned* p)              { return __hip_atomic_load(p, __ATOMIC_RELAXED, __HIP_MEMORY_SCOPE_AGENT); }
__device__ __forceinline__ unsigned xb_add(unsigned* p, unsigned v) { return __hip_atomic_fetch_add(p, v, __ATOMIC_RELAXED, __HIP_MEMORY_SCOPE_AGENT); }
__device__ __forceinline__ unsigned xb_xcc_id() { return (unsigned)__builtin_amdgcn_s_getreg((3 << 11) | 20) & 0xFu; }
#define XB_SPIN(cond, bar) do { unsigned _sp = 0; while (cond) { __builtin_amdgcn_s_sleep(1); \
    if ((++_sp & 255u) == 0u) { if (xb_ld(&(bar)[XB_TMO])) break; if (_sp > XB_SPIN_CAP) { atomicAdd(&(bar)[XB_TMO], 1u); break; } } } } while (0)
struct XcdBarrier { unsigned* bar; unsigned x; volatile LAS unsigned* st; };
__device__ __forceinline__ XcdBarrier xcd_barrier_post(unsigned* bar, volatile LAS unsigned* st) {
    XcdBarrier b; b.bar = bar; b.x = xb_xcc_id(); b.st = st;
    if (threadIdx.x == 0) (void)xb_add(&bar[XB_XCNT(b.x)], 1u);
    return b;
}
__device__ __forceinline__ void xcd_barrier_complete(unsigned* bar, unsigned x, unsigned& nloc, unsigned& nx) {
    const unsigned G = gridDim.x * gridDim.y * gridDim.z;
    unsigned sum, cnt, mine, sp = 0u;
    for (;;) {
        sum = 0u; cnt = 0u; mine = 0u;
#pragma unroll
        for (unsigned j = 0; j < 16; ++j) { const unsigned c = xb_ld(&bar[XB_XCNT(j)]); sum += c; cnt += (c > 0u) ? 1u : 0u; mine = (j == x) ? c : mine; }
        if (sum == G) break;
        __builtin_amdgcn_s_sleep(1);
        if ((++sp & 255u) == 0u) { if (xb_ld(&bar[XB_TMO])) break; if (sp > XB_SPIN_CAP) { atomicAdd(&bar[XB_TMO], 1u); break; } }
    }
    nloc = mine > 0u ? mine : 1u; nx = cnt > 0u ? cnt : 1u;
}
__device__ __forceinline__ void xcd_barrier(const XcdBarrier& b) {
    asm volatile("s_waitcnt vmcnt(0)" ::: "memory");
    __syncthreads();
    if (threadIdx.x == 0) {
        unsigned* bar = b.bar;
        __builtin_amdgcn_s_waitcnt(0);
        unsigned nloc = b.st[0], nx = b.st[1];
        if (nloc == 0u) { xcd_barrier_complete(bar, b.x, nloc, nx); b.st[0] = nloc; b.st[1] = nx; }
        const unsigned old = xb_add(&bar[XB_XSUB(b.x)], 1u);
        const unsigned gen = old / nloc;
        if (old + 1u == (gen + 1u) * nloc) {
            __builtin_amdgcn_fence(__ATOMIC_RELEASE, "agent");
            asm volatile("s_waitcnt vmcnt(0)" ::: "memory");
            const unsigned og = xb_add(&bar[XB_TOP], 1u);
            const unsigned tg = og / nx;
            if (og + 1u == (tg + 1u) * nx) xb_add(&bar[XB_TOPGEN], 1u);
            else XB_SPIN(xb_ld(&bar[XB_TOPGEN]) == tg, bar);
            __builtin_amdgcn_fence(__ATOMIC_ACQUIRE, "agent");
            xb_add(&bar[XB_XGEN(b.x)], 1u);
            asm volatile("s_waitcnt vmcnt(0)" ::: "memory");
        } else {
            XB_SPIN(xb_ld(&bar[XB_XGEN(b.x)]) == gen, bar);
            __builtin_amdgcn_fence(__ATOMIC_ACQUIRE, "agent");
            asm volatile("s_waitcnt vmcnt(0)" ::: "memory");
        }
    }
    __syncthreads();
}

constexpr int NPH = 11;
__global__ void __launch_bounds__(NTHREADS, 2) mega_fwd(Args args) {
    extern __shared__ __attribute__((aligned(16))) unsigned char lds_raw[];
    LAS unsigned char* lds = (LAS unsigned char*)lds_raw;
    cg::grid_group grid = cg::this_grid();
    const int tid = threadIdx.x, lane = tid & 63, wave = __builtin_amdgcn_readfirstlane(tid >> 6);
    const int G = gridDim.x, bx = blockIdx.x;
    const int vcu = (G % 8 == 0) ? (bx % 8) * (G / 8) + bx / 8 : bx;
    const int gw = vcu * NWAVES + wave, NGW = G * NWAVES;
    unsigned char* ws = args.ws;
    const int lo = args.ph_lo, hi = args.ph_hi;
    { volatile LAS unsigned* z = (volatile LAS unsigned*)(lds + LDS_BYTES - 256); if (tid < 64) z[tid] = 0u; }
    __syncthreads();
    XcdBarrier xbar = xcd_barrier_post((unsigned*)(ws + WS_CTL), (volatile LAS unsigned*)(lds + LDS_BYTES - 256 + 64));
#ifndef PHMASK
#define PHMASK 0x7ff
#endif
#ifndef PROBE_DUP
#define PROBE_DUP 0
#endif
#define DUP(k) for (int rep_ = 0; rep_ < (((PROBE_DUP >> (k)) & 1) ? 2 : 1); ++rep_)
#define IN(k) (((PHMASK >> (k)) & 1) && lo <= (k) && (k) < hi)
#define SEAM(k) do { if (IN(k) && IN((k) + 1)) { if ((k) == 0) grid.sync(); else xcd_barrier(xbar); } } while (0)

    if (IN(0)) DUP(0) p0_mod(args, lds, bx, tid);
    SEAM(0);
    if (IN(1)) DUP(1) { p1_hm(args, lds, gw, NGW, lane); __syncthreads(); p0_weights<false>(args, lds, gw, NGW, wave, lane); }
    SEAM(1);
    if (IN(2)) DUP(2) {
        pg8::Gemm g{(const bf16_t*)(ws + WS_HM), (const bf16_t*)(ws + WS_WIN), TT, NIN, DM, DM, DM}; pg8::StaticOrder S; S.init(TT, NIN, G, bx);
        pg8::EpiInProj E{(bf16_t*)(ws + WS_URKV), (bf16_t*)(ws + WS_UZ), (bf16_t*)(ws + WS_USM), (bf16_t*)args.out};
        pg8::gemm_phase<pg8::EpiInProj>(lds, g, S, E);
    }
    SEAM(2);
    if (IN(3)) DUP(3) { for (int u = bx; u < 256; u += G) cs::scan_stage1(lds, ws, u, tid, wave, lane); }
    SEAM(3);
    if (IN(4)) DUP(4) {
        for (int u = bx; u < 256; u += G) cs::scan_stage2(lds, ws, (u & 7) * 8 + ((u >> 3) >> 2), (u >> 3) & 3, tid, wave, lane); }
    SEAM(4);
    if (IN(5)) DUP(5) { p5_finish(lds, ws, vcu, G); __syncthreads(); p0_weights<true>(args, lds, gw, NGW, wave, lane); }
    SEAM(5);
    if (IN(6)) DUP(6) {
        { pg8::Gemm g{(const bf16_t*)(ws + WS_USM), (const bf16_t*)(ws + WS_WUQ), TX, 1536, 512, LD_SM, 512}; pg8::StaticOrder S; S.init(TX, 1536, G, bx);
          pg8::EpiBf16 E{(bf16_t*)(ws + WS_QRAW), LD_Q}; pg8::gemm_phase<pg8::EpiBf16>(lds, g, S, E); }
        { pg8::Gemm g{(const bf16_t*)(ws + WS_USM) + 512, (const bf16_t*)(ws + WS_WUKV), TT, 2048, 256, LD_SM, 256}; pg8::StaticOrder S; S.init(TT, 2048, G, G - 1 - bx);
          pg8::EpiBf16 E{(bf16_t*)(ws + WS_KV), LD_KV}; pg8::gemm_phase<pg8::EpiBf16>(lds, g, S, E); }
    }
    SEAM(6);
    if (IN(7)) DUP(7) p7_mla(args, gw, NGW, lane);
    SEAM(7);
    if (IN(8)) DUP(8) {
        for (int u = vcu; u < NB * MH * (SEQ / 256); u += G) { const int bh = (u >> 5), qb = u & 31;
            att::attn_unit(bh / MH, bh % MH, qb, (const bf16_t*)(ws + WS_QRAW), (const bf16_t*)(ws + WS_KV), (const bf16_t*)(ws + WS_KR), nullptr, (bf16_t*)(ws + WS_UZ) + 1024, (char*)lds_raw); }
    }
    SEAM(8);
    if (IN(9)) DUP(9) {
        pg8::Gemm g{(const bf16_t*)(ws + WS_UZ), (const bf16_t*)(ws + WS_WBR), TX, DM, 1024, LD_Z, DM}; pg8::ChainOrder S; S.S.init(TX, DM, G, bx); S.KH = 1024;
        pg8::EpiBranchFused E{(const bf16_t*)args.out, (bf16_t*)(ws + WS_MB)}; pg8::gemm_phase<pg8::EpiBranchFused, pg8::ChainOrder>(lds, g, S, E);
    }
    SEAM(9);
    if (IN(10)) DUP(10) {
        pg8::Gemm g{(const bf16_t*)(ws + WS_MB), (const bf16_t*)(ws + WS_WOUT), TX, DM, DM, DM, DM}; pg8::StaticOrder S; S.init(TX, DM, G, bx);
        pg8::EpiOut E{kin(0), (const float*)(ws + WS_MOD), args.out};
        pg8::gemm_phase<pg8::EpiOut>(lds, g, S, E);
    }
#undef IN
#undef SEAM
}

extern "C" void kernel_launch(void* const* d_in, const int* in_sizes, int n_in, void* d_out, int out_size, void* d_ws, size_t ws_size, hipStream_t stream) {
    static int grid = 0;
    if (grid == 0) {
        if (n_in != 27 || out_size != TX * DM || ws_size < WS_END) { fprintf(stderr, "kernel_launch: unexpected shapes (n_in %d out %d ws %zu)\n", n_in, out_size, ws_size); grid = -1; return; }
        int dev = 0, cus = 0, per_cu = 0;
        hipGetDevice(&dev); hipDeviceGetAttribute(&cus, hipDeviceAttributeMultiprocessorCount, dev);
        hipFuncSetAttribute((const void*)mega_fwd, hipFuncAttributeMaxDynamicSharedMemorySize, LDS_BYTES);
        hipOccupancyMaxActiveBlocksPerMultiprocessor(&per_cu, (const void*)mega_fwd, NTHREADS, LDS_BYTES);
        (void)hipGetLastError();
        if (per_cu < 1) { fprintf(stderr, "kernel_launch: occupancy query says %d blocks per CU\n", per_cu); grid = -1; return; }
        grid = cus;
    }
    if (grid < 0) return;
    if (hipMemsetAsync((char*)d_ws + WS_CTL, 0, 16384, stream) != hipSuccess) { fprintf(stderr, "kernel_launch: memset failed\n"); return; }
    Args a{};
    for (int i = 0; i < 27; ++i) a.in[i] = (const float*)d_in[i];
    a.out = (float*)d_out; a.ws = (unsigned char*)d_ws;
#if MK_N_LAUNCHES == 1
    a.ph_lo = 0; a.ph_hi = NPH;
    void* kargs[] = {&a};
    hipError_t e = hipLaunchCooperativeKernel((const void*)mega_fwd, dim3(grid), dim3(NTHREADS), kargs, LDS_BYTES, stream);
    if (e != hipSuccess) fprintf(stderr, "cooperative launch failed: %s (grid %d)\n", hipGetErrorString(e), grid);
#else
    for (int p = 0; p < NPH; ++p) { a.ph_lo = p; a.ph_hi = p + 1; hipLaunchKernelGGL(mega_fwd, dim3(grid), dim3(NTHREADS), LDS_BYTES, stream, a); }
#endif
}
```

Baseline: 2.446 ms.

## Overlap weight transposes with idle phases, fuse MLA up-projections, prefetch epilogue loads

```diff
diff --git a/kernel.hip b/kernel.hip
--- a/kernel.hip
+++ b/kernel.hip
@@ -31,8 +31,9 @@
 constexpr size_t WS_CTL = 0;
 constexpr size_t WS_MOD = 1 * MiB;
 constexpr size_t WS_WUQ = 2 * MiB;
-constexpr size_t WS_WUKV = WS_WUQ + (size_t)1536 * 512 * 2;
-constexpr size_t WS_WLORA = WS_WUKV + (size_t)2048 * 256 * 2;
+constexpr size_t WS_WUKV = 494 * MiB;
+constexpr size_t WS_WUKV_OLD = WS_WUQ + (size_t)1536 * 512 * 2;
+constexpr size_t WS_WLORA = WS_WUKV_OLD + (size_t)2048 * 256 * 2;
 constexpr size_t WS_WBR = WS_WLORA + (size_t)4096 * 256 * 2;
 constexpr size_t WS_WBM = WS_WBR + (size_t)2048 * 1024 * 2;
 constexpr size_t WS_WOUT = WS_WBM + (size_t)2048 * 1024 * 2;
@@ -80,26 +81,29 @@
 __host__ __device__ __forceinline__ void stage_rc(int b, int& R, int& C) { const int st = b / 1024, sb = b % 1024, swz = sb ^ (((sb >> 9) & 1) << 5); R = (st >> 1) * 16 + swz / 64; C = (st & 1) * 32 + (swz % 64) / 2; }
 __host__ __device__ __forceinline__ int perm32(int rho) { const int n = rho >> 4, i = rho & 15; return 8 * (i >> 2) + 4 * n + (i & 3); }
 
-struct Unit { int pm, pn, kofs; };
+struct Unit { int pm, pn, kofs, kind; };
 struct Gemm { const bf16_t* A; const bf16_t* Bt; int M, N, K, lda, ldb; };
 
 struct StaticOrder {
+    static constexpr bool HETERO = false;
     int nM, nN, nwg, G, c;
     __host__ __device__ void init(int M, int N, int G_, int c_) { nM = M / BM; nN = N / BM; nwg = nM * nN; G = G_; c = c_; }
     __host__ __device__ bool next(int i, Unit& u) const {
         const long L = (long)i * G + c; if (L >= nwg) return false;
         int wgid = (int)L; { const int q = nwg / NXCD, r = nwg % NXCD, xcd = wgid % NXCD, off = wgid / NXCD; wgid = (xcd < r ? xcd * (q + 1) : r * (q + 1) + (xcd - r) * q) + off; }
         const int nig = WGM * nN, gid = wgid / nig, fm = gid * WGM, gsz = (nM - fm) < WGM ? (nM - fm) : WGM;
-        u.pm = fm + ((wgid % nig) % gsz); u.pn = (wgid % nig) / gsz; u.kofs = 0; return true;
+        u.pm = fm + ((wgid % nig) % gsz); u.pn = (wgid % nig) / gsz; u.kofs = 0; u.kind = 0; return true;
     }
 };
-struct ChainOrder { StaticOrder S; int KH;
+struct DualOrder { static constexpr bool HETERO = true; StaticOrder S0, S1; const bf16_t* A1; const bf16_t* B1; int nt1, n0;
+    __host__ __device__ bool next(int i, Unit& u) const { if (i < n0) return S0.next(i, u); if (!S1.next(i - n0, u)) return false; u.kind = 1; return true; } };
+struct ChainOrder { static constexpr bool HETERO = false; StaticOrder S; int KH;
     __host__ __device__ bool next(int i, Unit& u) const { if (!S.next(i >> 1, u)) return false; u.kofs = (i & 1) * KH; return true; } };
 
 template <class Epi, class Sched = StaticOrder, bool ALIGN_EPI = true, bool SP2 = true>
 __device__ __forceinline__ void gemm_phase(LAS unsigned char* lds, const Gemm g, const Sched& S, const Epi& E) {
     const int tid = threadIdx.x, wid = __builtin_amdgcn_readfirstlane(tid >> 6), lane = tid & 63, wr = wid >> 2, wc = wid & 3, fr = lane & 15, fq = lane >> 4;
-    const int K = g.K, nt = K / BK;
+    const int K = g.K, nt0 = K / BK;
     unsigned voffA[2], voffB[2];
 #pragma unroll
     for (int i = 0; i < 2; ++i) { int R, C; stage_rc(tid * 16 + i * 8192, R, C); const int Rb = Epi::PERM ? ((R & ~31) + perm32(R & 31)) : R;
@@ -133,7 +137,10 @@
 #pragma unroll
                 for (int n = 0; n < 2; ++n) acc[a][b][m][n] = (f32x4){0.f, 0.f, 0.f, 0.f};
     bf16x8 At[4][2], B0[2][2], B1[2][2];
-    const char* cA = (const char*)g.A + (size_t)cur.pm * tstepA + cur.kofs * 2; const char* cB = (const char*)g.Bt + (size_t)cur.pn * tstepB + cur.kofs * 2;
+    auto baseA = [&](const Unit& u) { const char* a_ = (const char*)g.A; if constexpr (Sched::HETERO) { if (u.kind) a_ = (const char*)S.A1; } return a_ + (size_t)u.pm * tstepA + u.kofs * 2; };
+    auto baseB = [&](const Unit& u) { const char* b_ = (const char*)g.Bt; if constexpr (Sched::HETERO) { if (u.kind) b_ = (const char*)S.B1; } return b_ + (size_t)u.pn * tstepB + u.kofs * 2; };
+    auto nt_of = [&](const Unit& u) { if constexpr (Sched::HETERO) { return u.kind ? S.nt1 : nt0; } else { return nt0; } };
+    const char* cA = baseA(cur); const char* cB = baseB(cur); int nt = nt_of(cur);
     if constexpr (SP2) {
         PG8_STAGE(PG8_SB(0, 0), cB, voffB); PG8_STAGE(PG8_SB(0, 1), cB + hstepB, voffB); PG8_STAGE(PG8_SA(0, 0), cA, voffA); PG8_STAGE(PG8_SA(0, 1), cA + hstepA, voffA);
         if (wr == 1) PG8_BAR;
@@ -149,7 +156,7 @@
     }
     for (;;) {
         const bool has_next = S.next(ui + 1, nxt);
-        const char* nA = has_next ? (const char*)g.A + (size_t)nxt.pm * tstepA + nxt.kofs * 2 : cA; const char* nB = has_next ? (const char*)g.Bt + (size_t)nxt.pn * tstepB + nxt.kofs * 2 : cB;
+        const char* nA = has_next ? baseA(nxt) : cA; const char* nB = has_next ? baseB(nxt) : cB;
         for (int t = 0; t < nt; t += 2) {
             const bool last = (t == nt - 2);
             const char* a1 = cA + (size_t)(t + 1) * kstep;
@@ -198,7 +205,7 @@
 #pragma unroll
                     for (int n = 0; n < 2; ++n) acc[a][b][m][n] = (f32x4){0.f, 0.f, 0.f, 0.f};
         }
-        cur = nxt; cA = nA; cB = nB; ++ui;
+        cur = nxt; cA = nA; cB = nB; ++ui; nt = nt_of(cur);
         if constexpr (ALIGN_EPI) { if (wr == 1) PG8_BAR; }
     }
     PG8_WAIT_V(0);
@@ -231,6 +238,22 @@
                     *(u32x4*)(rowp + bj * HALF) = w; } }
     }
 };
+struct EpiP6 {
+    static constexpr bool PERM = true; static constexpr bool MID = false;
+    bf16_t* Oq; bf16_t* Okv;
+    __device__ __forceinline__ void operator()(const f32x4 (&acc)[2][2][4][2], const Unit& u, int wr, int wc, int fr, int fq) const {
+        bf16_t* O = u.kind ? Okv : Oq; const int ldc = u.kind ? LD_KV : LD_Q;
+        const int row0 = u.pm * BM + wr * 64 + fr, col0 = u.pn * BM + wc * 32 + 8 * fq;
+#pragma unroll
+        for (int ai = 0; ai < 2; ++ai)
+#pragma unroll
+            for (int m = 0; m < 4; ++m) { bf16_t* rowp = O + (size_t)(row0 + ai * HALF + m * 16) * ldc + col0;
+#pragma unroll
+                for (int bj = 0; bj < 2; ++bj) { const f32x4 v0 = acc[ai][bj][m][0], v1 = acc[ai][bj][m][1];
+                    u32x4 w; w.x = cvt_pk_bf16(v0[0], v0[1]); w.y = cvt_pk_bf16(v0[2], v0[3]); w.z = cvt_pk_bf16(v1[0], v1[1]); w.w = cvt_pk_bf16(v1[2], v1[3]);
+                    *(u32x4*)(rowp + bj * HALF) = w; } }
+    }
+};
 struct EpiInProj {
     static constexpr bool PERM = true; static constexpr bool MID = false;
     bf16_t *Urkv, *Uz, *Usm, *Umg;
@@ -261,30 +284,47 @@
     __device__ __forceinline__ static float ratio(float a, float b) { a = fminf(fmaxf(a, -80.f), 80.f); b = fminf(fmaxf(b, -80.f), 80.f); return (1.0f + __expf(-b)) * __builtin_amdgcn_rcpf(1.0f + __expf(-a)); }
     __device__ __forceinline__ static float sig(float b) { b = fminf(fmaxf(b, -80.f), 80.f); return __builtin_amdgcn_rcpf(1.0f + __expf(-b)); }
     __device__ __forceinline__ void mid(f32x4 (&acc)[2][2][4][2], const Unit& u, int wr, int wc, int fr, int fq) const {
-        const int row0 = u.pm * BM + wr * 64 + fr, col0 = u.pn * BM + wc * 32 + 8 * fq;
-#pragma unroll
-        for (int ai = 0; ai < 2; ++ai)
-#pragma unroll
-            for (int m = 0; m < 4; ++m) { const bf16_t* gp = mg + (size_t)(row0 + ai * HALF + m * 16) * LD_MG + col0;
-#pragma unroll
-                for (int bj = 0; bj < 2; ++bj) { const u32x4 ga = *(const u32x4*)(gp + bj * HALF), gb = *(const u32x4*)(gp + DM + bj * HALF);
-                    f32x4& v0 = acc[ai][bj][m][0]; f32x4& v1 = acc[ai][bj][m][1];
-                    v0[0] *= ratio(bflo(ga.x), bflo(gb.x)); v0[1] *= ratio(bfhi(ga.x), bfhi(gb.x)); v0[2] *= ratio(bflo(ga.y), bflo(gb.y)); v0[3] *= ratio(bfhi(ga.y), bfhi(gb.y));
-                    v1[0] *= ratio(bflo(ga.z), bflo(gb.z)); v1[1] *= ratio(bfhi(ga.z), bfhi(gb.z)); v1[2] *= ratio(bflo(ga.w), bflo(gb.w)); v1[3] *= ratio(bfhi(ga.w), bfhi(gb.w)); } }
+        const bf16_t* gp0 = mg + (size_t)(u.pm * BM + wr * 64 + fr) * LD_MG + u.pn * BM + wc * 32 + 8 * fq;
+        u32x4 ga[2][2][2], gb[2][2][2];
+#define EBF_LOADM(q) do { _Pragma("unroll") for (int j_ = 0; j_ < 2; ++j_) { const int g_ = 2 * (q) + j_; const bf16_t* gp = gp0 + (size_t)((g_ >> 2) * HALF + (g_ & 3) * 16) * LD_MG; \
+            _Pragma("unroll") for (int bj = 0; bj < 2; ++bj) { ga[(q) & 1][j_][bj] = *(const u32x4*)(gp + bj * HALF); gb[(q) & 1][j_][bj] = *(const u32x4*)(gp + DM + bj * HALF); } } } while (0)
+        EBF_LOADM(0);
+#pragma unroll
+        for (int q = 0; q < 4; ++q) {
+            if (q + 1 < 4) EBF_LOADM(q + 1);
+            __builtin_amdgcn_sched_barrier(0);
+#pragma unroll
+            for (int j = 0; j < 2; ++j) { const int g = 2 * q + j;
+#pragma unroll
+                for (int bj = 0; bj < 2; ++bj) { const u32x4 a_ = ga[q & 1][j][bj], b_ = gb[q & 1][j][bj];
+                    f32x4& v0 = acc[g >> 2][bj][g & 3][0]; f32x4& v1 = acc[g >> 2][bj][g & 3][1];
+                    v0[0] *= ratio(bflo(a_.x), bflo(b_.x)); v0[1] *= ratio(bfhi(a_.x), bfhi(b_.x)); v0[2] *= ratio(bflo(a_.y), bflo(b_.y)); v0[3] *= ratio(bfhi(a_.y), bfhi(b_.y));
+                    v1[0] *= ratio(bflo(a_.z), bflo(b_.z)); v1[1] *= ratio(bfhi(a_.z), bfhi(b_.z)); v1[2] *= ratio(bflo(a_.w), bflo(b_.w)); v1[3] *= ratio(bfhi(a_.w), bfhi(b_.w)); } }
+            __builtin_amdgcn_sched_barrier(0);
+        }
+#undef EBF_LOADM
     }
     __device__ __forceinline__ void operator()(const f32x4 (&acc)[2][2][4][2], const Unit& u, int wr, int wc, int fr, int fq) const {
-        const int row0 = u.pm * BM + wr * 64 + fr, col0 = u.pn * BM + wc * 32 + 8 * fq;
-#pragma unroll
-        for (int ai = 0; ai < 2; ++ai)
-#pragma unroll
-            for (int m = 0; m < 4; ++m) { const size_t row = (size_t)(row0 + ai * HALF + m * 16);
-#pragma unroll
-                for (int bj = 0; bj < 2; ++bj) { const int col = col0 + bj * HALF; const u32x4 gb = *(const u32x4*)(mg + row * LD_MG + DM + col);
-                    f32x4 v0 = acc[ai][bj][m][0], v1 = acc[ai][bj][m][1];
-                    v0[0] *= sig(bflo(gb.x)); v0[1] *= sig(bfhi(gb.x)); v0[2] *= sig(bflo(gb.y)); v0[3] *= sig(bfhi(gb.y));
-                    v1[0] *= sig(bflo(gb.z)); v1[1] *= sig(bfhi(gb.z)); v1[2] *= sig(bflo(gb.w)); v1[3] *= sig(bfhi(gb.w));
+        const size_t row00 = (size_t)(u.pm * BM + wr * 64 + fr); const int col0 = u.pn * BM + wc * 32 + 8 * fq;
+        u32x4 gq[2][4][2];
+#define EBF_LOADF(q) do { _Pragma("unroll") for (int j_ = 0; j_ < 4; ++j_) { const int g_ = 4 * (q) + j_; const bf16_t* gp = mg + (row00 + (size_t)((g_ >> 2) * HALF + (g_ & 3) * 16)) * LD_MG + DM + col0; \
+            _Pragma("unroll") for (int bj = 0; bj < 2; ++bj) gq[(q) & 1][j_][bj] = *(const u32x4*)(gp + bj * HALF); } } while (0)
+        EBF_LOADF(0); EBF_LOADF(1);
+#pragma unroll
+        for (int q = 0; q < 2; ++q) {
+            __builtin_amdgcn_sched_barrier(0);
+#pragma unroll
+            for (int j = 0; j < 4; ++j) { const int g = 4 * q + j; const size_t row = row00 + (size_t)((g >> 2) * HALF + (g & 3) * 16);
+#pragma unroll
+                for (int bj = 0; bj < 2; ++bj) { const u32x4 b_ = gq[q & 1][j][bj];
+                    f32x4 v0 = acc[g >> 2][bj][g & 3][0], v1 = acc[g >> 2][bj][g & 3][1];
+                    v0[0] *= sig(bflo(b_.x)); v0[1] *= sig(bfhi(b_.x)); v0[2] *= sig(bflo(b_.y)); v0[3] *= sig(bfhi(b_.y));
+                    v1[0] *= sig(bflo(b_.z)); v1[1] *= sig(bfhi(b_.z)); v1[2] *= sig(bflo(b_.w)); v1[3] *= sig(bfhi(b_.w));
                     u32x4 w; w.x = cvt_pk_bf16(v0[0], v0[1]); w.y = cvt_pk_bf16(v0[2], v0[3]); w.z = cvt_pk_bf16(v1[0], v1[1]); w.w = cvt_pk_bf16(v1[2], v1[3]);
-                    *(u32x4*)(Mb + row * DM + col) = w; } }
+                    *(u32x4*)(Mb + row * DM + col0 + bj * HALF) = w; } }
+            __builtin_amdgcn_sched_barrier(0);
+        }
+#undef EBF_LOADF
     }
 };
 struct EpiOut {
@@ -298,15 +338,23 @@
         for (int bj = 0; bj < 2; ++bj)
 #pragma unroll
             for (int n = 0; n < 2; ++n) gv[bj][n] = *(const f32x4*)(gate + col0 + bj * HALF + n * 16);
-#pragma unroll
-        for (int ai = 0; ai < 2; ++ai)
-#pragma unroll
-            for (int m = 0; m < 4; ++m) { const size_t off = (size_t)(u.pm * BM + ai * HALF + wr * 64 + m * 16 + fr) * DM + col0;
-#pragma unroll
-                for (int bj = 0; bj < 2; ++bj)
-#pragma unroll
-                    for (int n = 0; n < 2; ++n) { const f32x4 xs = *(const f32x4*)(x + off + bj * HALF + n * 16);
-                        *(f32x4*)(out + off + bj * HALF + n * 16) = xs + gv[bj][n] * acc[ai][bj][m][n]; } }
+        const size_t off0 = (size_t)(u.pm * BM + wr * 64 + fr) * DM + col0;
+        f32x4 xq[3][2][2];
+#define EPO_LOAD(g) do { const size_t off_ = off0 + (size_t)(((g) >> 2) * HALF + ((g) & 3) * 16) * DM; _Pragma("unroll") for (int bj = 0; bj < 2; ++bj) _Pragma("unroll") for (int n = 0; n < 2; ++n) \
+            xq[(g) % 3][bj][n] = *(const f32x4*)(x + off_ + bj * HALF + n * 16); } while (0)
+        EPO_LOAD(0); EPO_LOAD(1);
+#pragma unroll
+        for (int g = 0; g < 8; ++g) {
+            if (g + 2 < 8) EPO_LOAD(g + 2);
+            __builtin_amdgcn_sched_barrier(0);
+            const size_t off = off0 + (size_t)((g >> 2) * HALF + (g & 3) * 16) * DM;
+#pragma unroll
+            for (int bj = 0; bj < 2; ++bj)
+#pragma unroll
+                for (int n = 0; n < 2; ++n) *(f32x4*)(out + off + bj * HALF + n * 16) = xq[g % 3][bj][n] + gv[bj][n] * acc[g >> 2][bj][g & 3][n];
+            __builtin_amdgcn_sched_barrier(0);
+        }
+#undef EPO_LOAD
     }
 };
 }
@@ -317,9 +365,9 @@
 constexpr float THR = 8.f;
 constexpr int KROW = 384;
 constexpr int SHM_V = KVBLK * VH * 2, SHM_K = KVBLK * KROW;
-constexpr int NQREG = 8, SHM_QR = NW * (12 - NQREG) * 1024;
+constexpr int NQREG = 10, SHM_QR = NW * (12 - NQREG) * 1024;
 constexpr int SHM_ATTN = 2 * SHM_V + 2 * SHM_K + NW * 64 * 4 + SHM_QR;
-#define KSWZ(row, colB) ((row) * att::KROW + ((colB) ^ (((row) & 7) << 4)))
+#define KSWZ(row, colB) ((row) * att::KROW + ((colB) ^ ((((row) >> 1) & 7) << 4)))
 #define SBAR() __builtin_amdgcn_sched_barrier(0)
 __device__ __forceinline__ int crow(int r, int hi) { return (r & 3) + 8 * (r >> 2) + 4 * hi; }
 __device__ __forceinline__ void partialSM(f32x16& p0, f32x16& p1, float& m_reg, float& mn, float& alpha) {
@@ -483,7 +531,7 @@
                                         const float* __restrict__ ksc, LAS float* scr, int lane) {
     float wv[32];
 #pragma unroll
-    for (int i = 0; i < 32; ++i) wv[i] = W[(size_t)(k0 + 2 * i + (lane >> 5)) * ldw + n0 + (lane & 31)];
+    for (int i = 0; i < 32; ++i) wv[i] = __builtin_nontemporal_load(W + (size_t)(k0 + 2 * i + (lane >> 5)) * ldw + n0 + (lane & 31));
 #pragma unroll
     for (int i = 0; i < 32; ++i) { const int kk = 2 * i + (lane >> 5); float v = wv[i]; if (ksc) v *= ksc[k0 + kk]; scr[kk * 33 + (lane & 31)] = v; }
     LDS_WAIT(); asm volatile("" ::: "memory");
@@ -505,13 +553,13 @@
     if (n < 6208) return 4096 + (n - 5184);
     return 6400 + (n - 6208);
 }
-template <bool LATE> __device__ __forceinline__ void p0_weights(const Args& a, LAS unsigned char* lds, int gw, int NGW, int wave, int lane) {
+template <bool LATE> __device__ __forceinline__ void p0_weights(const Args& a, LAS unsigned char* lds, int gw, int NGW, int wave, int lane, int it_lo = 0, int it_hi = 1 << 30) {
     LAS float* scr = (LAS float*)(lds + wave * 16384);
     unsigned char* ws = a.ws;
     constexpr int I_IN = 32 * 322, I_PAD = 192, I_UQ = 8 * 48, I_UKV = 4 * 64, I_BR = 16 * 64, I_OUT = 32 * 64, I_LORA = 128;
     constexpr int NITEMS = I_IN + I_PAD + I_UQ + I_UKV + 2 * I_BR + I_OUT + I_LORA;
     constexpr int N_EARLY = I_IN + I_PAD + I_LORA, N_LATE = I_UQ + I_UKV + 2 * I_BR + I_OUT;
-    for (int it = gw; it < (LATE ? N_LATE : N_EARLY); it += NGW) {
+    for (int it = it_lo + gw; it < ((LATE ? N_LATE : N_EARLY) < it_hi ? (LATE ? N_LATE : N_EARLY) : it_hi); it += NGW) {
         int r = LATE ? it + I_IN + I_PAD : (it < I_IN + I_PAD ? it : it + N_LATE);
         if (r < I_IN) { const int kb = r / 322, nb = r % 322; tr_item(kin(7), 10304, 64 * kb, 32 * nb, (bf16_t*)(ws + WS_WIN), DM, inproj_dst(32 * nb), 0, nullptr, scr, lane); continue; } r -= I_IN;
         if (r < I_PAD) {
@@ -520,7 +568,7 @@
             for (int j = 0; j < 4; ++j) { const int n = (lane >> 3) + 8 * j; *(u32x4*)(d + (size_t)n * DM + 8 * (lane & 7)) = (u32x4){0u, 0u, 0u, 0u}; }
             continue; } r -= I_PAD;
         if (r < I_UQ) { const int kb = r / 48, nb = r % 48; tr_item(kin(19), 1536, 64 * kb, 32 * nb, (bf16_t*)(ws + WS_WUQ), 512, 32 * nb, 0, kin(18), scr, lane); continue; } r -= I_UQ;
-        if (r < I_UKV) { const int kb = r / 64, nb = r % 64; tr_item(kin(21), 2048, 64 * kb, 32 * nb, (bf16_t*)(ws + WS_WUKV), 256, 32 * nb, 0, kin(20), scr, lane); continue; } r -= I_UKV;
+        if (r < I_UKV) { const int kb = r / 64, nb = r % 64; tr_item(kin(21), 2048, 64 * kb, 32 * nb, (bf16_t*)(ws + WS_WUKV), 512, 32 * nb, 0, kin(20), scr, lane); continue; } r -= I_UKV;
         if (r < I_BR) { const int kb = r / 64, nb = r % 64; tr_item(kin(24), 2048, 64 * kb, 32 * nb, (bf16_t*)(ws + WS_WBR), 2048, 32 * nb, 0, nullptr, scr, lane); continue; } r -= I_BR;
         if (r < I_BR) { const int kb = r / 64, nb = r % 64; tr_item(kin(25), 2048, 64 * kb, 32 * nb, (bf16_t*)(ws + WS_WBR), 2048, 32 * nb, 1024, nullptr, scr, lane); continue; } r -= I_BR;
         if (r < I_OUT) { const int kb = r / 64, nb = r % 64; tr_item(kin(26), 2048, 64 * kb, 32 * nb, (bf16_t*)(ws + WS_WOUT), 2048, 32 * nb, 0, nullptr, scr, lane); continue; } r -= I_OUT;
@@ -539,9 +587,9 @@
     float* mod = (float*)(a.ws + WS_MOD);
     const int n0 = vb * 32, g = tid & 7, ks = tid >> 3;
     f32x4 acc0 = {0, 0, 0, 0}, acc1 = {0, 0, 0, 0}, acc2 = {0, 0, 0, 0};
-#pragma unroll 8
+#pragma unroll 16
     for (int i = 0; i < 32; ++i) { const int k = ks * 32 + i;
-        const f32x4 w = *(const f32x4*)(wm + (size_t)k * 6144 + n0 + 4 * g);
+        const f32x4 w = __builtin_nontemporal_load((const f32x4*)(wm + (size_t)k * 6144 + n0 + 4 * g));
         const float s0 = siluf_(c[k]), s1 = siluf_(c[2048 + k]), s2 = siluf_(cc[k]);
         acc0 += w * s0; acc1 += w * s1; acc2 += w * s2; }
     LAS float* red = (LAS float*)lds;
@@ -555,14 +603,20 @@
 __device__ __forceinline__ void p1_hm(const Args& a, LAS unsigned char* lds, int gw, int NGW, int lane) {
     const float* nw = kin(4); const float* mod = (const float*)(a.ws + WS_MOD); bf16_t* hm = (bf16_t*)(a.ws + WS_HM);
     LAS float* tab = (LAS float*)lds; const float* xin = kin(0); const float* cin_ = kin(2);
-    for (int i = threadIdx.x; i < 3 * 2048; i += NTHREADS) { const int v = i >> 11, c = i & 2047; tab[(v * 2) * 2048 + c] = nw[c] * (1.0f + mod[v * 6144 + 2048 + c]); tab[(v * 2 + 1) * 2048 + c] = mod[v * 6144 + c]; }
+    { float tn[4], ts[12], th[12];
+#pragma unroll
+      for (int q = 0; q < 4; ++q) tn[q] = nw[threadIdx.x + q * NTHREADS];
+#pragma unroll
+      for (int q = 0; q < 12; ++q) { const int i = threadIdx.x + q * NTHREADS, v = i >> 11, c = i & 2047; ts[q] = mod[v * 6144 + 2048 + c]; th[q] = mod[v * 6144 + c]; }
+#pragma unroll
+      for (int q = 0; q < 12; ++q) { const int i = threadIdx.x + q * NTHREADS, v = i >> 11, c = i & 2047; tab[(v * 2) * 2048 + c] = tn[q & 3] * (1.0f + ts[q]); tab[(v * 2 + 1) * 2048 + c] = th[q]; } }
     __syncthreads();
     for (int m = gw; m < TT; m += NGW) {
         const float* xr; int v;
         if (m < TX) { xr = xin + (size_t)m * DM; v = m / SEQ; } else { xr = cin_ + (size_t)(m - TX) * DM; v = 2; }
         f32x4 xv[8]; float ss = 0.f;
 #pragma unroll
-        for (int j = 0; j < 8; ++j) { xv[j] = *(const f32x4*)(xr + 4 * (lane + 64 * j)); ss += (xv[j][0] * xv[j][0] + xv[j][1] * xv[j][1]) + (xv[j][2] * xv[j][2] + xv[j][3] * xv[j][3]); }
+        for (int j = 0; j < 8; ++j) { xv[j] = __builtin_nontemporal_load((const f32x4*)(xr + 4 * (lane + 64 * j))); ss += (xv[j][0] * xv[j][0] + xv[j][1] * xv[j][1]) + (xv[j][2] * xv[j][2] + xv[j][3] * xv[j][3]); }
         const float rstd = rsqrtf(wave_sum(ss) * (1.f / DM) + EPS);
 #pragma unroll
         for (int j = 0; j < 8; ++j) { const int c0 = 4 * (lane + 64 * j);
@@ -684,20 +738,28 @@
     for (int ks = 0; ks < 4; ++ks) pf.lx[ks] = *(const bf16x8*)(xp + ks * 16);
 }
 
-__device__ __forceinline__ void chunk(LAS unsigned char* lds, unsigned char* ws, const Chain ch, const ChainConst& cc, Prefetch& pf, int c, int c_end, int tid, int wave_, int lane_) {
+__device__ __forceinline__ void l0_lora(LAS unsigned char* lds, const Prefetch& pf, const ChainConst& cc, int wave, int lane) {
+    const int r32 = lane & 31, hi = lane >> 5, type = wave >> 2, mi = (wave >> 1) & 1, ni = wave & 1;
+    f32x16 acc = {};
+#pragma unroll
+    for (int ks = 0; ks < 4; ++ks) acc = __builtin_amdgcn_mfma_f32_32x32x16_bf16(pf.lx[ks], cc.wl[ks], acc, 0, 0, 0);
+    LAS float* o = (LAS float*)(lds + (type ? OFF_LWA : OFF_LWW));
+#pragma unroll
+    for (int r = 0; r < 16; ++r) o[(32 * mi + (r & 3) + 8 * (r >> 2) + 4 * hi) * 64 + 32 * ni + r32] = acc[r];
+}
+
+__device__ __forceinline__ void s1_factors(float (&f)[16], int p, int k, int r32, int hi) {
+    const bool lw = (p == 0 || p == 4); const int m0 = k == 0 ? 0 : (k == 1 ? 32 : (lw ? 32 : 0)), n0 = k == 0 ? 0 : (k == 1 ? 32 : (lw ? 0 : 32));
+    const int a = (p == 0 || p == 4) ? 1 : -1, b = (p == 1 || p == 2) ? 1 : 0; const float sg = (p == 0 || p == 1) ? 1.0f : -1.0f; const int n = n0 + r32;
+#pragma unroll
+    for (int r = 0; r < 16; ++r) { const int m = m0 + (r & 3) + 8 * (r >> 2) + 4 * hi; int t = a * (m - n) + b; t = t < 0 ? 0 : (t > 1 ? 1 : t); f[r] = sg * (float)t; }
+}
+template <int DD> __device__ __forceinline__ void chunk(LAS unsigned char* lds, unsigned char* ws, const Chain ch_, const ChainConst& cc, Prefetch& pf, int c, int c_end, int tid, int wave_, int lane_, const float (&mfa)[16], const float (&mfb)[16], const float (&dfac)[16]) {
+    Chain ch = ch_; ch.d = DD;
     constexpr bool PASSB = true;
-    int wave = wave_, lane = lane_; asm volatile("" : "+v"(wave), "+v"(lane));
+    int wave = wave_, lane = lane_; asm volatile("" : "+s"(wave), "+v"(lane));
     const int r32 = lane & 31, hi = lane >> 5;
     const bool latent = c >= CTXL / 64;
-    {
-        const int type = wave >> 2, mi = (wave >> 1) & 1, ni = wave & 1;
-        f32x16 acc = {};
-#pragma unroll
-        for (int ks = 0; ks < 4; ++ks) acc = __builtin_amdgcn_mfma_f32_32x32x16_bf16(pf.lx[ks], cc.wl[ks], acc, 0, 0, 0);
-        LAS float* o = (LAS float*)(lds + (type ? OFF_LWA : OFF_LWW));
-#pragma unroll
-        for (int r = 0; r < 16; ++r) o[(32 * mi + (r & 3) + 8 * (r >> 2) + 4 * hi) * 64 + 32 * ni + r32] = acc[r];
-    }
     float rr[8], kkv[8], kmv[8], akv[8], vv[8], lgw[8], cum[8];
     int rowbase, seqlen, tmin; wave_geom(ch, c, wave, rowbase, seqlen, tmin);
     {
@@ -720,7 +782,6 @@
             vv[jj] = cc.cw[0][2] * x[jj][2] + cc.cw[1][2] * x[jj + 1][2] + cc.cw[2][2] * x[jj + 2][2];
             kmv[jj] = k; kkv[jj] = k * cc.kkc; red1[jj * 64 + lane] = kkv[jj] * kkv[jj];
         }
-        CS_BAR();
         const LAS float* lww = (const LAS float*)(lds + OFF_LWW); const LAS float* lwa = (const LAS float*)(lds + OFF_LWA);
 #pragma unroll
         for (int jj = 0; jj < 8; ++jj) {
@@ -756,10 +817,13 @@
         for (int w = 0; w < 8; ++w) { const float v = wt[w * 64 + lane]; tot += v; pre += (w < wave) ? v : 0.f; }
         if (wave == 0) ((LAS float*)(lds + OFF_GC))[lane] = __expf(tot);
         float kkdT[8], nakT[8], kbT[8], vT[8];
+        float e2v[8]; const float epre = __expf(pre), etot = __expf(tot);
+#pragma unroll
+        for (int jj = 0; jj < 8; ++jj) e2v[jj] = __expf(pre + cum[jj]);
 #pragma unroll
         for (int jj = 0; jj < 8; ++jj) {
             const int i = ch.d ? 7 - jj : jj, t = wave * 8 + i;
-            const float cm = pre + cum[jj], e1 = __expf(cm - lgw[jj]), e2 = __expf(cm), e3 = __expf(-cm), e4 = __expf(tot - cm);
+            const float e2 = e2v[jj], e1 = ch.d ? (jj == 7 ? epre : e2v[jj == 7 ? 7 : jj + 1]) : (jj == 0 ? epre : e2v[jj == 0 ? 0 : jj - 1]), e3 = __builtin_amdgcn_rcpf(e2), e4 = etot * e3;
             const float kkd = kkv[jj] * e1;
             *(LAS bf16_t*)(CS_AR(S_KKD) + t * RS + lane * 2) = (bf16_t)cvt_pk_bf16(kkd, 0.f);
             *(LAS bf16_t*)(CS_AR(S_RD) + t * RS + lane * 2) = (bf16_t)cvt_pk_bf16(rr[jj] * e2, 0.f);
@@ -779,14 +843,14 @@
         const bool doA = 2 * wave < NTASK, doB = 2 * wave + 1 < NTASK;
 #define S1_GEOM(p, k, m0, n0, sx, sy, so) const bool lw_##m0 = ((p) == 0 || (p) == 4); const int m0 = (k) == 0 ? 0 : ((k) == 1 ? 32 : (lw_##m0 ? 32 : 0)), n0 = (k) == 0 ? 0 : ((k) == 1 ? 32 : (lw_##m0 ? 0 : 32)); \
         const int sx = ((p) == 0 || (p) == 4) ? S_KKD : ((p) == 1 ? S_KINV : S_AKINV), sy = (p) == 0 ? S_KINV : ((p) == 4 ? S_AKINV : ((p) == 3 ? S_KKD : S_RD)), so = (p) == 0 ? S_AAKT : ((p) == 1 ? S_AQK : ((p) == 2 ? S_NAQA : ((p) == 3 ? S_N : S_NT)));
-#define S1_FIN(p, acc, m0, n0, so) do { if ((p) == 0) mask_tile<0, false>(acc, m0, n0, r32, hi); else if ((p) == 1) mask_tile<1, false>(acc, m0, n0, r32, hi); else if ((p) == 2) mask_tile<1, true>(acc, m0, n0, r32, hi); \
-            else if ((p) == 3) mask_tile<2, true>(acc, m0, n0, r32, hi); else mask_tile<0, true>(acc, m0, n0, r32, hi); \
-            store_nat(CS_AR(so), m0, n0, acc, r32, hi); if ((p) == 4) store_nat(CS_AR(S_F2), m0, n0, acc, r32, hi); } while (0)
+#define S1_FIN(p, acc, m0, n0, so, F) do { _Pragma("unroll") for (int r_ = 0; r_ < 16; ++r_) acc[r_] *= F[r_];         \
+            store_nat(CS_AR(so), m0, n0, acc, r32, hi); if ((p) == 4) store_nat(CS_AR(S_F2), m0, n0, acc, r32, hi); \
+            if ((p) == 3 && (m0) == 32 && (n0) == 32) store_nat(CS_AR(S_ST), 0, 32, acc, r32, hi); } while (0)
         if (doA) {
             S1_GEOM(pA, kA, mA, nA, sxA, syA, soA) S1_GEOM(pB, kB, mB, nB, sxB, syB, soB)
             f32x16 a0 = {}, a1 = {};
-            if (doB) { tile2_nt(a0, CS_AR(sxA), mA, CS_AR(syA), nA, a1, CS_AR(sxB), mB, CS_AR(syB), nB, r32, hi); S1_FIN(pA, a0, mA, nA, soA); S1_FIN(pB, a1, mB, nB, soB); }
-            else { a0 = tile_nt<0, 4>(a0, CS_AR(sxA), mA, CS_AR(syA), nA, r32, hi); S1_FIN(pA, a0, mA, nA, soA); }
+            if (doB) { tile2_nt(a0, CS_AR(sxA), mA, CS_AR(syA), nA, a1, CS_AR(sxB), mB, CS_AR(syB), nB, r32, hi); S1_FIN(pA, a0, mA, nA, soA, mfa); S1_FIN(pB, a1, mB, nB, soB, mfb); }
+            else { a0 = tile_nt<0, 4>(a0, CS_AR(sxA), mA, CS_AR(syA), nA, r32, hi); S1_FIN(pA, a0, mA, nA, soA, mfa); }
         }
         if (wave == 7) {
             store_zero(CS_AR(S_AAKT), 0, 32, r32, hi); store_zero(CS_AR(S_N), 32, 0, r32, hi); store_zero(CS_AR(S_NT), 0, 32, r32, hi); store_zero(CS_AR(S_F2), 0, 32, r32, hi);
@@ -795,27 +859,26 @@
 #undef S1_FIN
     }
     CS_BAR();
-    if (wave < 2) {
-        const int r0 = 32 * wave, k0 = 2 * wave;
+    {
+        const int bI = wave >> 2, jI = wave & 3, r0 = 32 * bI, k0 = 2 * bI;
 #define T32(acc, X, xr, xk, Y, yr, yk) do { _Pragma("unroll") for (int ks = 0; ks < 2; ++ks) acc = __builtin_amdgcn_mfma_f32_32x32x16_bf16( \
             *(const LAS bf16x8*)(CS_AR(X) + ((xr) + r32) * RS + ((xk) + ks) * 32 + hi * 16), *(const LAS bf16x8*)(CS_AR(Y) + ((yr) + r32) * RS + ((yk) + ks) * 32 + hi * 16), acc, 0, 0, 0); } while (0)
-#define ADD_I(acc) do { _Pragma("unroll") for (int r = 0; r < 16; ++r) if ((r & 3) + 8 * (r >> 2) + 4 * hi == r32) acc[r] += 1.0f; } while (0)
+#define ADD_I(acc) do { _Pragma("unroll") for (int r = 0; r < 16; ++r) acc[r] += dfac[r]; } while (0)
 #define WWAIT() asm volatile("s_waitcnt lgkmcnt(0)" ::: "memory")
 #define INV_IT(XN, XNT, ON, ONT, DOSQ, PN, PNT, FI, FO, EI, EIr, EIk, EO, DOF, LASTI) do { \
-            f32x16 d1 = {}, d2 = {}, df = {}, de = {}; \
-            if (DOSQ) { T32(d1, XN, r0, k0, XNT, r0, k0); T32(d2, XNT, r0, k0, XN, r0, k0); } \
-            if (DOF) { T32(df, PN, r0, k0, FI, r0, k0); add_nat(df, CS_AR(FI), r0, r0, r32, hi); add_nat(df, CS_AR(PNT), r0, r0, r32, hi); if (LASTI) ADD_I(df); \
-                if (wave == 1) { T32(de, PNT, r0, k0, EI, EIr, EIk); add_nat(de, CS_AR(EI), 16 * (EIk), EIr, r32, hi); add_nat(de, CS_AR(PN), r0, r0, r32, hi); if (LASTI) ADD_I(de); } } \
-            if (DOSQ) { store_nat(CS_AR(ONT), r0, r0, d1, r32, hi); store_nat(CS_AR(ON), r0, r0, d2, r32, hi); } \
-            if (DOF) { store_nat(CS_AR(FO), r0, r0, df, r32, hi); if (wave == 1) store_nat(CS_AR(EO), 0, 32, de, r32, hi); } \
-            WWAIT(); } while (0)
+            if (DOSQ && jI == 0) { f32x16 d1 = {}; T32(d1, XN, r0, k0, XNT, r0, k0); store_nat(CS_AR(ONT), r0, r0, d1, r32, hi); } \
+            if (DOSQ && jI == 1) { f32x16 d2 = {}; T32(d2, XNT, r0, k0, XN, r0, k0); store_nat(CS_AR(ON), r0, r0, d2, r32, hi); } \
+            if (DOF && jI == 2) { f32x16 df = {}; T32(df, PN, r0, k0, FI, r0, k0); add_nat(df, CS_AR(FI), r0, r0, r32, hi); add_nat(df, CS_AR(PNT), r0, r0, r32, hi); if (LASTI) ADD_I(df); \
+                store_nat(CS_AR(FO), r0, r0, df, r32, hi); } \
+            if (DOF && wave == 7) { f32x16 de = {}; T32(de, PNT, r0, k0, EI, EIr, EIk); add_nat(de, CS_AR(EI), 16 * (EIk), EIr, r32, hi); add_nat(de, CS_AR(PN), r0, r0, r32, hi); if (LASTI) ADD_I(de); \
+                store_nat(CS_AR(EO), 0, 32, de, r32, hi); } \
+            CS_BAR(); } while (0)
         INV_IT(S_N, S_NT, S_NB, S_NBT, true, 0, 0, 0, 0, 0, 0, 0, 0, false, false);
-        INV_IT(S_NB, S_NBT, S_N, S_NT, true, S_NB, S_NBT, S_F2, S_F1, S_N, 32, 2, S_NB, true, false);
+        INV_IT(S_NB, S_NBT, S_N, S_NT, true, S_NB, S_NBT, S_F2, S_F1, S_ST, 32, 0, S_NB, true, false);
         INV_IT(S_N, S_NT, S_NB, S_NBT, true, S_N, S_NT, S_F1, S_F2, S_NB, 32, 0, S_NBT, true, false);
         INV_IT(S_NB, S_NBT, S_N, S_NT, true, S_NB, S_NBT, S_F2, S_F1, S_NBT, 32, 0, S_NB, true, false);
         INV_IT(0, 0, 0, 0, false, S_N, S_NT, S_F1, S_F2, S_NB, 32, 0, S_NBT, true, true);
     }
-    CS_BAR();
     if (wave == 1) {
         f32x16 z = {}; T32(z, S_N, 32, 0, S_F2, 0, 0); store_nat(CS_AR(S_F1), 32, 0, z, r32, hi); WWAIT();
         f32x16 t = {}; T32(t, S_NBT, 32, 0, S_F1, 0, 2); store_nat(CS_AR(S_F2), 32, 0, t, r32, hi);
@@ -831,12 +894,13 @@
           else { acc = tile_nt<0, 4>(acc, CS_AR(S_F2), m0, CS_AR(S_NAQA), n0, r32, hi); store_nat(CS_AR(S_G2), m0, n0, acc, r32, hi); } } }
     CS_BAR();
     bf16_t* rec = (bf16_t*)(ws + WS_SCAN) + ((size_t)((ch.d * 2 + ch.b) * 16 + ch.h) * NCHUNK + c) * (4 * 4096);
+    asm volatile("" :: "v"(pf.xq[0]), "v"(pf.xq[1]), "v"(pf.xq[2]), "v"(pf.xq[3]), "v"(pf.lx[0]), "v"(pf.lx[1]), "v"(pf.lx[2]), "v"(pf.lx[3]));
     { const int q = wave >> 2, m0 = ((wave >> 1) & 1) * 32, n0 = (wave & 1) * 32;
       if (q == 0) {
           f32x16 a0 = {}, a1 = {}; tile2_nt(a0, CS_AR(S_KKDT), m0, CS_AR(S_G1), n0, a1, CS_AR(S_AAKT), m0, CS_AR(S_G1), n0, r32, hi);
           if (m0 == n0) { const float gc = ((const LAS float*)(lds + OFF_GC))[n0 + r32];
 #pragma unroll
-              for (int r = 0; r < 16; ++r) if ((r & 3) + 8 * (r >> 2) + 4 * hi == r32) a0[r] += gc; }
+              for (int r = 0; r < 16; ++r) a0[r] += gc * dfac[r]; }
           store_nat_g(rec, m0, n0, a0, r32, hi); store_nat(CS_AR(S_M2), m0, n0, a1, r32, hi);
       } else if (PASSB) {
           f32x16 a0 = {}, a1 = {}; tile2_nt(a0, CS_AR(S_KKDT), m0, CS_AR(S_G2), n0, a1, CS_AR(S_AAKT), m0, CS_AR(S_G2), n0, r32, hi);
@@ -851,12 +915,13 @@
           tile2_nt(a0, CS_AR(S_AQK), m0, CS_AR(S_VT), n0, a1, CS_AR(S_M4), m0, CS_AR(S_VT), n0, r32, hi); a0 = a0 + a1;
           store_nat_g(rec + 12288, m0, n0, a0, r32, hi);
       } }
+    if (c + 1 < c_end) l0_lora(lds, pf, cc, wave, lane);
     CS_BAR();
 }
 
-__device__ __forceinline__ void scan_stage1(LAS unsigned char* lds, unsigned char* ws, int unit, int tid, int wave, int lane) {
+template <int DD> __device__ __forceinline__ void scan_stage1_dir(LAS unsigned char* lds, unsigned char* ws, int unit, int tid, int wave, int lane) {
     const int chain = (unit & 7) * 8 + ((unit >> 3) >> 2), seg = (unit >> 3) & 3;
-    const Chain ch{chain >> 5, (chain >> 4) & 1, chain & 15};
+    const Chain ch{DD, (chain >> 4) & 1, chain & 15};
     const int r32 = lane & 31, hi = lane >> 5;
     ChainConst cc;
     { const int chn = ch.h * 64 + lane; const float* cwp = kin(8);
@@ -870,7 +935,16 @@
 #pragma unroll
       for (int ks = 0; ks < 4; ++ks) cc.wl[ks] = *(const bf16x8*)(yp + ks * 16); }
     Prefetch pf; pf_issue(pf, ws, ch, seg * CPS, wave, lane);
-    for (int c = seg * CPS; c < (seg + 1) * CPS; ++c) chunk(lds, ws, ch, cc, pf, c, (seg + 1) * CPS, tid, wave, lane);
+    l0_lora(lds, pf, cc, wave, lane); CS_BAR();
+    float mfa[16], mfb[16], dfac[16];
+    { const int t0 = 2 * wave, t1 = 2 * wave + 1; s1_factors(mfa, t0 / 3, t0 % 3, r32, hi); s1_factors(mfb, t1 / 3, t1 % 3, r32, hi);
+#pragma unroll
+      for (int r = 0; r < 16; ++r) { int t = (r & 3) + 8 * (r >> 2) + 4 * hi - r32; t = t < 0 ? -t : t; t = 1 - (t > 1 ? 1 : t); dfac[r] = (float)t; } }
+    for (int c = seg * CPS; c < (seg + 1) * CPS; ++c) chunk<DD>(lds, ws, ch, cc, pf, c, (seg + 1) * CPS, tid, wave, lane, mfa, mfb, dfac);
+}
+__device__ __forceinline__ void scan_stage1(LAS unsigned char* lds, unsigned char* ws, int unit, int tid, int wave, int lane) {
+    const int chain = (unit & 7) * 8 + ((unit >> 3) >> 2);
+    if (chain >> 5) scan_stage1_dir<1>(lds, ws, unit, tid, wave, lane); else scan_stage1_dir<0>(lds, ws, unit, tid, wave, lane);
 }
 
 __device__ __forceinline__ void scan_stage2(LAS unsigned char* lds, unsigned char* ws, int chain, int iq, int tid, int wave, int lane) {
@@ -958,41 +1032,52 @@
 }
 
 __device__ __forceinline__ void p5_finish(LAS unsigned char* lds, unsigned char* ws, int vb, int G) {
-    const int tid = threadIdx.x, tk = tid >> 3, cg = tid & 7;
+    const int tid = threadIdx.x, tk = tid >> 3, cg = tid & 7, wv = __builtin_amdgcn_readfirstlane(tid >> 6);
     const bf16_t* Urkv = (const bf16_t*)(ws + WS_URKV); bf16_t* Z = (bf16_t*)(ws + WS_UZ);
     const float* cff = (const float*)(ws + WS_COEF); const float* cfb = cff + (size_t)TX * 16;
     const float* cwp = kin(8); const float* lnw = kin(16); const float* lnb = kin(17);
     constexpr int NU = NB * RH * (SEQ / 64);
-    struct In { u32x4 yf, yb, x0, x1, x2, zw; float cf; };
-#define P5_LOAD(I, u_) do { const int cf_ = (u_) & 127, h_ = ((u_) >> 7) & 15, b_ = (u_) >> 11; \
+    constexpr int P5_YF = 0, P5_YB = 8192, P5_X0 = 16384, P5_X1 = 24576, P5_X2 = 32768, P5_ZW = 40960, P5_CF = 49152, P5_IMG = 53248;
+    const unsigned yoff = (unsigned)((tid >> 3) * 128 + (((tid & 7) ^ wv) << 4));
+#define P5_DMA(B_, u_) do { const int cf_ = (u_) & 127, h_ = ((u_) >> 7) & 15, b_ = (u_) >> 11; LAS unsigned char* img_ = lds + (B_) * P5_IMG; \
         const unsigned char* rf_ = ws + WS_SCAN + ((size_t)((0 * 2 + b_) * 16 + h_) * cs::NCHUNK + 4 + cf_) * REC_BYTES + 24576; \
         const unsigned char* rb_ = ws + WS_SCAN + ((size_t)((1 * 2 + b_) * 16 + h_) * cs::NCHUNK + 4 + (127 - cf_)) * REC_BYTES + 24576; \
-        I.yf = *(const u32x4*)(rf_ + tid * 16); I.yb = *(const u32x4*)(rb_ + tid * 16); \
         const int m_ = b_ * SEQ + cf_ * 64 + tk, tl_ = cf_ * 64 + tk; const bf16_t* p_ = Urkv + (size_t)m_ * LD_RKV + 2048 + h_ * 64 + cg * 8; \
-        I.x0 = *(const u32x4*)(p_ - (tl_ > 0 ? LD_RKV : 0)); I.x1 = *(const u32x4*)p_; I.x2 = *(const u32x4*)(p_ + (tl_ < SEQ - 1 ? LD_RKV : 0)); \
-        I.zw = *(const u32x4*)(Z + (size_t)m_ * LD_Z + h_ * 64 + cg * 8); I.cf = cff[(size_t)m_ * 16 + h_] + cfb[(size_t)m_ * 16 + h_]; } while (0)
-    In cur, nxt;
+        __builtin_amdgcn_global_load_lds((const unsigned*)(rf_ + yoff), (LAS unsigned*)(img_ + P5_YF + wv * 1024), 16, 0, 0); \
+        __builtin_amdgcn_global_load_lds((const unsigned*)(rb_ + yoff), (LAS unsigned*)(img_ + P5_YB + wv * 1024), 16, 0, 0); \
+        __builtin_amdgcn_global_load_lds((const unsigned*)(p_ - (tl_ > 0 ? LD_RKV : 0)), (LAS unsigned*)(img_ + P5_X0 + wv * 1024), 16, 0, 0); \
+        __builtin_amdgcn_global_load_lds((const unsigned*)p_, (LAS unsigned*)(img_ + P5_X1 + wv * 1024), 16, 0, 0); \
+        __builtin_amdgcn_global_load_lds((const unsigned*)(p_ + (tl_ < SEQ - 1 ? LD_RKV : 0)), (LAS unsigned*)(img_ + P5_X2 + wv * 1024), 16, 0, 0); \
+        __builtin_amdgcn_global_load_lds((const unsigned*)(Z + (size_t)m_ * LD_Z + h_ * 64 + cg * 8), (LAS unsigned*)(img_ + P5_ZW + wv * 1024), 16, 0, 0); \
+        __builtin_amdgcn_global_load_lds((const unsigned*)(cff + (size_t)m_ * 16 + h_), (LAS unsigned*)(img_ + P5_CF + wv * 256), 4, 0, 0); \
+        __builtin_amdgcn_global_load_lds((const unsigned*)(cfb + (size_t)m_ * 16 + h_), (LAS unsigned*)(img_ + P5_CF + 2048 + wv * 256), 4, 0, 0); } while (0)
     for (int ub = vb; ub < NU / 16; ub += G) {
-    const int u0 = ub * 16, u1 = u0 + 16;
+    const int u0 = ub * 16;
     float pc0[8], pc1[8], pc2[8], plw[8], plb[8];
-    if (u0 < NU) { const int chn0 = ((u0 >> 7) & 15) * 64 + cg * 8;
-#pragma unroll
-        for (int e = 0; e < 8; ++e) { pc0[e] = cwp[2048 + chn0 + e]; pc1[e] = cwp[3072 + 2048 + chn0 + e]; pc2[e] = cwp[2 * 3072 + 2048 + chn0 + e]; plw[e] = lnw[chn0 + e]; plb[e] = lnb[chn0 + e]; }
-        P5_LOAD(cur, u0); }
-    for (int u = u0; u < u1; ++u) {
-        const int cf = u & 127, h = (u >> 7) & 15, b = u >> 11;
-        __syncthreads();
-        *(LAS u32x4*)(lds + (tid >> 3) * 144 + (tid & 7) * 16) = cur.yf;
-        *(LAS u32x4*)(lds + 9216 + (tid >> 3) * 144 + (tid & 7) * 16) = cur.yb;
+    { const int chn0 = ((u0 >> 7) & 15) * 64 + cg * 8;
+#pragma unroll
+        for (int e = 0; e < 8; ++e) { pc0[e] = cwp[2048 + chn0 + e]; pc1[e] = cwp[3072 + 2048 + chn0 + e]; pc2[e] = cwp[2 * 3072 + 2048 + chn0 + e]; plw[e] = lnw[chn0 + e]; plb[e] = lnb[chn0 + e]; } }
+    asm volatile("s_waitcnt vmcnt(0)" ::: "memory");
+    __builtin_amdgcn_s_barrier();
+    P5_DMA(0, u0); P5_DMA(1, u0 + 1);
+    for (int k = 0; k < 16; ++k) {
+        const int u = u0 + k, cf = u & 127, h = (u >> 7) & 15, b = u >> 11;
+        const LAS unsigned char* img = lds + (k & 1) * P5_IMG;
+        if (k < 15) asm volatile("s_waitcnt vmcnt(8)" ::: "memory"); else asm volatile("s_waitcnt vmcnt(0)" ::: "memory");
+        __builtin_amdgcn_s_barrier();
         const int m = b * SEQ + cf * 64 + tk, tl = cf * 64 + tk, ch0 = h * 64 + cg * 8;
-        float xa[8], xb[8], xc[8], z[8], y[8];
-        unpack8(cur.x0, xa); unpack8(cur.x1, xb); unpack8(cur.x2, xc); unpack8(cur.zw, z);
-        const float cf_ = cur.cf; const float wl = tl > 0 ? 1.f : 0.f, wr = tl < SEQ - 1 ? 1.f : 0.f;
-        if (u + 1 < u1) P5_LOAD(nxt, u + 1);
-        __syncthreads();
-        float sy = 0.f;
-#pragma unroll
-        for (int e = 0; e < 8; ++e) { const int i = cg * 8 + e; y[e] = bf2f(*(const LAS bf16_t*)(lds + i * 144 + tk * 2)) + bf2f(*(const LAS bf16_t*)(lds + 9216 + i * 144 + (63 - tk) * 2)); sy += y[e]; }
+        const u32x4 qx0 = *(const LAS u32x4*)(img + P5_X0 + tid * 16), qx1 = *(const LAS u32x4*)(img + P5_X1 + tid * 16), qx2 = *(const LAS u32x4*)(img + P5_X2 + tid * 16), qzw = *(const LAS u32x4*)(img + P5_ZW + tid * 16);
+        const float cf_ = *(const LAS float*)(img + P5_CF + tid * 4) + *(const LAS float*)(img + P5_CF + 2048 + tid * 4);
+        float y[8]; float sy = 0.f; const int tb = 63 - tk;
+#pragma unroll
+        for (int e = 0; e < 8; ++e) { const int i = cg * 8 + e;
+            y[e] = bf2f(*(const LAS bf16_t*)(img + P5_YF + i * 128 + (((tk >> 3) ^ cg) << 4) + (tk & 7) * 2)) + bf2f(*(const LAS bf16_t*)(img + P5_YB + i * 128 + (((tb >> 3) ^ cg) << 4) + (tb & 7) * 2)); sy += y[e]; }
+        asm volatile("s_waitcnt lgkmcnt(0)" ::: "memory");
+        __builtin_amdgcn_s_barrier();
+        if (k + 2 < 16) P5_DMA(k & 1, u + 2);
+        float xa[8], xb[8], xc[8], z[8];
+        unpack8(qx0, xa); unpack8(qx1, xb); unpack8(qx2, xc); unpack8(qzw, z);
+        const float wl = tl > 0 ? 1.f : 0.f, wr = tl < SEQ - 1 ? 1.f : 0.f;
         const float mu = cs::sum_oct(sy) * (1.f / 64.f);
         float sv = 0.f;
 #pragma unroll
@@ -1003,59 +1088,69 @@
         for (int e = 0; e < 8; ++e) { const float v = pc0[e] * (wl * xa[e]) + pc1[e] * xb[e] + pc2[e] * (wr * xc[e]);
             o[e] = (y[e] * rstd * plw[e] + plb[e] + cf_ * v) * siluf_(z[e]); }
         *(u32x4*)(Z + (size_t)m * LD_Z + ch0) = pack8c(o);
-        cur = nxt;
-    }
-    }
-#undef P5_LOAD
+    }
+    }
+    asm volatile("s_waitcnt vmcnt(0)" ::: "memory");
+#undef P5_DMA
 }
 
 __device__ __forceinline__ void p7_mla(const Args& a, int gw, int NGW, int lane) {
     const bf16_t* Usm = (const bf16_t*)(a.ws + WS_USM); bf16_t* Q = (bf16_t*)(a.ws + WS_QRAW); bf16_t* KV = (bf16_t*)(a.ws + WS_KV); bf16_t* KR = (bf16_t*)(a.ws + WS_KR);
-    const float* qg = kin(22); const float* kg = kin(23);
     const int h = lane >> 3, j = lane & 7;
-    float inv[8];
-#pragma unroll
-    for (int e = 0; e < 8; ++e) inv[e] = exp2f(-(float)(8 * (j & 1) + e) * 0.8304820237218406f);
+    float qg0[8], qg1[8], qg2[8], kg0[8], kg1[8], kg2[8], inv[8];
+    { const float* qg = kin(22); const float* kg = kin(23);
+#pragma unroll
+      for (int e = 0; e < 8; ++e) { qg0[e] = qg[8 * j + e]; qg1[e] = qg[64 + 8 * j + e]; qg2[e] = qg[128 + 8 * j + e]; kg0[e] = kg[8 * j + e]; kg1[e] = kg[64 + 8 * j + e]; kg2[e] = kg[128 + 8 * j + e];
+          inv[e] = exp2f(-(float)(8 * (j & 1) + e) * 0.8304820237218406f); } }
+    struct Row { u32x4 qd, kr, q0, q1, q2, k0, k1, v0, v1; u32x2 kvd; };
+#define P7_LOAD(R, m_) do { const bf16_t* us_ = Usm + (size_t)(m_) * LD_SM; R.qd = *(const u32x4*)(us_ + 8 * lane); R.kvd = *(const u32x2*)(us_ + 512 + 4 * lane); R.kr = *(const u32x4*)(us_ + 1024 + 8 * j); \
+        if ((m_) < TX) { const bf16_t* qp_ = Q + (size_t)(m_) * LD_Q + h * QKD + 8 * j; R.q0 = *(const u32x4*)qp_; R.q1 = *(const u32x4*)(qp_ + 64); R.q2 = *(const u32x4*)(qp_ + 128); } \
+        const bf16_t* kp_ = KV + (size_t)(m_) * LD_KV + h * 256 + 8 * j; R.k0 = *(const u32x4*)kp_; R.k1 = *(const u32x4*)(kp_ + 64); R.v0 = *(const u32x4*)(kp_ + 128); R.v1 = *(const u32x4*)(kp_ + 192); } while (0)
+    Row cur, nxt;
+    if (gw < TT) P7_LOAD(cur, gw);
     for (int m = gw; m < TT; m += NGW) {
+        if (m + NGW < TT) P7_LOAD(nxt, m + NGW);
         const bool latent = m < TX; const int tl = m % SEQ;
         const float pos = (float)((j < 4) ? (tl >> 6) : (tl & 63));
         float cs[8], sn[8];
 #pragma unroll
         for (int e = 0; e < 8; ++e) { const float ang = pos * inv[e]; float t = ang * 0.15915494309189535f; t -= floorf(t); sn[e] = __builtin_amdgcn_sinf(t); cs[e] = __builtin_amdgcn_cosf(t); }
         float f[8];
-        unpack8(*(const u32x4*)(Usm + (size_t)m * LD_SM + 8 * lane), f); const float s_q = rsqrtf(wave_sum(sum8sq(f)) * (1.f / QL) + EPS);
-        { const u32x2 w = *(const u32x2*)(Usm + (size_t)m * LD_SM + 512 + 4 * lane); const float t0 = bflo(w.x), t1 = bfhi(w.x), t2 = bflo(w.y), t3 = bfhi(w.y); f[0] = (t0 * t0 + t1 * t1) + (t2 * t2 + t3 * t3); }
+        unpack8(cur.qd, f); const float s_q = rsqrtf(wave_sum(sum8sq(f)) * (1.f / QL) + EPS);
+        { const float t0 = bflo(cur.kvd.x), t1 = bfhi(cur.kvd.x), t2 = bflo(cur.kvd.y), t3 = bfhi(cur.kvd.y); f[0] = (t0 * t0 + t1 * t1) + (t2 * t2 + t3 * t3); }
         const float s_kv = rsqrtf(wave_sum(f[0]) * (1.f / KVL) + EPS);
-        float kr[8]; unpack8(*(const u32x4*)(Usm + (size_t)m * LD_SM + 1024 + 8 * j), kr);
+        float kr[8]; unpack8(cur.kr, kr);
         if (latent) {
             bf16_t* qp = Q + (size_t)m * LD_Q + h * QKD + 8 * j;
             float q0[8], q1[8], q2[8];
-            unpack8(*(const u32x4*)(qp), q0); unpack8(*(const u32x4*)(qp + 64), q1); unpack8(*(const u32x4*)(qp + 128), q2);
+            unpack8(cur.q0, q0); unpack8(cur.q1, q1); unpack8(cur.q2, q2);
 #pragma unroll
             for (int e = 0; e < 8; ++e) { q0[e] *= s_q; q1[e] *= s_q; q2[e] *= s_q; }
-            const float rq = rsqrtf(red8(sum8sq(q0) + sum8sq(q1) + sum8sq(q2)) * (1.f / QKD) + EPS);
-#pragma unroll
-            for (int e = 0; e < 8; ++e) { q0[e] *= rq * qg[8 * j + e]; q1[e] *= rq * qg[64 + 8 * j + e]; q2[e] *= rq * qg[128 + 8 * j + e]; }
-#pragma unroll
-            for (int e = 0; e < 8; ++e) { const float pr = __shfl_xor(q2[e], 2); q2[e] = (j & 2) ? (q2[e] * cs[e] + pr * sn[e]) : (q2[e] * cs[e] - pr * sn[e]); }
-            *(u32x4*)(qp) = pack8(q0); *(u32x4*)(qp + 64) = pack8(q1); *(u32x4*)(qp + 128) = pack8(q2);
+            const float rq = rsqrtf(cs::sum_oct(sum8sq(q0) + sum8sq(q1) + sum8sq(q2)) * (1.f / QKD) + EPS);
+#pragma unroll
+            for (int e = 0; e < 8; ++e) { q0[e] *= rq * qg0[e]; q1[e] *= rq * qg1[e]; q2[e] *= rq * qg2[e]; }
+#pragma unroll
+            for (int e = 0; e < 8; ++e) { const float pr = __int_as_float(__builtin_amdgcn_update_dpp(0, __float_as_int(q2[e]), 0x4E, 0xF, 0xF, true)); q2[e] = (j & 2) ? (q2[e] * cs[e] + pr * sn[e]) : (q2[e] * cs[e] - pr * sn[e]); }
+            *(u32x4*)(qp) = pack8c(q0); *(u32x4*)(qp + 64) = pack8c(q1); *(u32x4*)(qp + 128) = pack8c(q2);
         }
         {
             bf16_t* kp = KV + (size_t)m * LD_KV + h * 256 + 8 * j;
             float k0[8], k1[8], v0[8], v1[8];
-            unpack8(*(const u32x4*)(kp), k0); unpack8(*(const u32x4*)(kp + 64), k1); unpack8(*(const u32x4*)(kp + 128), v0); unpack8(*(const u32x4*)(kp + 192), v1);
+            unpack8(cur.k0, k0); unpack8(cur.k1, k1); unpack8(cur.v0, v0); unpack8(cur.v1, v1);
 #pragma unroll
             for (int e = 0; e < 8; ++e) { k0[e] *= s_kv; k1[e] *= s_kv; v0[e] *= s_kv; v1[e] *= s_kv; }
-            const float rk = rsqrtf(red8(sum8sq(k0) + sum8sq(k1) + sum8sq(kr)) * (1.f / QKD) + EPS);
+            const float rk = rsqrtf(cs::sum_oct(sum8sq(k0) + sum8sq(k1) + sum8sq(kr)) * (1.f / QKD) + EPS);
             float ro[8];
 #pragma unroll
-            for (int e = 0; e < 8; ++e) { k0[e] *= rk * kg[8 * j + e]; k1[e] *= rk * kg[64 + 8 * j + e]; ro[e] = kr[e] * rk * kg[128 + 8 * j + e]; }
-#pragma unroll
-            for (int e = 0; e < 8; ++e) { const float pr = __shfl_xor(ro[e], 2); if (latent) ro[e] = (j & 2) ? (ro[e] * cs[e] + pr * sn[e]) : (ro[e] * cs[e] - pr * sn[e]); }
-            *(u32x4*)(kp) = pack8(k0); *(u32x4*)(kp + 64) = pack8(k1); *(u32x4*)(kp + 128) = pack8(v0); *(u32x4*)(kp + 192) = pack8(v1);
-            *(u32x4*)(KR + (size_t)m * LD_KR + h * 64 + 8 * j) = pack8(ro);
-        }
-    }
+            for (int e = 0; e < 8; ++e) { k0[e] *= rk * kg0[e]; k1[e] *= rk * kg1[e]; ro[e] = kr[e] * rk * kg2[e]; }
+#pragma unroll
+            for (int e = 0; e < 8; ++e) { const float pr = __int_as_float(__builtin_amdgcn_update_dpp(0, __float_as_int(ro[e]), 0x4E, 0xF, 0xF, true)); if (latent) ro[e] = (j & 2) ? (ro[e] * cs[e] + pr * sn[e]) : (ro[e] * cs[e] - pr * sn[e]); }
+            *(u32x4*)(kp) = pack8c(k0); *(u32x4*)(kp + 64) = pack8c(k1); *(u32x4*)(kp + 128) = pack8c(v0); *(u32x4*)(kp + 192) = pack8c(v1);
+            *(u32x4*)(KR + (size_t)m * LD_KR + h * 64 + 8 * j) = pack8c(ro);
+        }
+        cur = nxt;
+    }
+#undef P7_LOAD
 }
 
 
@@ -1142,16 +1237,19 @@
 #endif
 #define DUP(k) for (int rep_ = 0; rep_ < (((PROBE_DUP >> (k)) & 1) ? 2 : 1); ++rep_)
 #define IN(k) (((PHMASK >> (k)) & 1) && lo <= (k) && (k) < hi)
-#define SEAM(k) do { if (IN(k) && IN((k) + 1)) { if ((k) == 0) grid.sync(); else xcd_barrier(xbar); } } while (0)
-
-    if (IN(0)) DUP(0) p0_mod(args, lds, bx, tid);
+#define SEAM(k) do { if (IN(k) && IN((k) + 1)) { if ((k) == 0 && lo < -1000) grid.sync(); else xcd_barrier(xbar); } } while (0)
+
+    constexpr int W_P0 = 512;
+    if (IN(0)) DUP(0) { p0_mod(args, lds, bx, tid); if (bx >= 192 && G == 256) p0_weights<false>(args, lds, (bx - 192) * NWAVES + wave, 64 * NWAVES, wave, lane, 0, W_P0); }
     SEAM(0);
-    if (IN(1)) DUP(1) { p1_hm(args, lds, gw, NGW, lane); __syncthreads(); p0_weights<false>(args, lds, gw, NGW, wave, lane); }
+    if (IN(1)) DUP(1) { p1_hm(args, lds, gw, NGW, lane); __syncthreads(); p0_weights<false>(args, lds, gw, NGW, wave, lane, G == 256 ? W_P0 : 0); }
     SEAM(1);
     if (IN(2)) DUP(2) {
         pg8::Gemm g{(const bf16_t*)(ws + WS_HM), (const bf16_t*)(ws + WS_WIN), TT, NIN, DM, DM, DM}; pg8::StaticOrder S; S.init(TT, NIN, G, bx);
         pg8::EpiInProj E{(bf16_t*)(ws + WS_URKV), (bf16_t*)(ws + WS_UZ), (bf16_t*)(ws + WS_USM), (bf16_t*)args.out};
         pg8::gemm_phase<pg8::EpiInProj>(lds, g, S, E);
+        { const int nfull = S.nwg / G, first_idle = S.nwg - nfull * G;
+          if (bx >= first_idle) p0_weights<true>(args, lds, (bx - first_idle) * NWAVES + wave, (G - first_idle) * NWAVES, wave, lane); }
     }
     SEAM(2);
     if (IN(3)) DUP(3) { for (int u = bx; u < 256; u += G) cs::scan_stage1(lds, ws, u, tid, wave, lane); }
@@ -1159,13 +1257,13 @@
     if (IN(4)) DUP(4) {
         for (int u = bx; u < 256; u += G) cs::scan_stage2(lds, ws, (u & 7) * 8 + ((u >> 3) >> 2), (u >> 3) & 3, tid, wave, lane); }
     SEAM(4);
-    if (IN(5)) DUP(5) { p5_finish(lds, ws, vcu, G); __syncthreads(); p0_weights<true>(args, lds, gw, NGW, wave, lane); }
+    if (IN(5)) DUP(5) { p5_finish(lds, ws, vcu, G); }
     SEAM(5);
     if (IN(6)) DUP(6) {
-        { pg8::Gemm g{(const bf16_t*)(ws + WS_USM), (const bf16_t*)(ws + WS_WUQ), TX, 1536, 512, LD_SM, 512}; pg8::StaticOrder S; S.init(TX, 1536, G, bx);
-          pg8::EpiBf16 E{(bf16_t*)(ws + WS_QRAW), LD_Q}; pg8::gemm_phase<pg8::EpiBf16>(lds, g, S, E); }
-        { pg8::Gemm g{(const bf16_t*)(ws + WS_USM) + 512, (const bf16_t*)(ws + WS_WUKV), TT, 2048, 256, LD_SM, 256}; pg8::StaticOrder S; S.init(TT, 2048, G, G - 1 - bx);
-          pg8::EpiBf16 E{(bf16_t*)(ws + WS_KV), LD_KV}; pg8::gemm_phase<pg8::EpiBf16>(lds, g, S, E); }
+        pg8::Gemm g{(const bf16_t*)(ws + WS_USM), (const bf16_t*)(ws + WS_WUQ), TX, 1536, 512, LD_SM, 512};
+        pg8::DualOrder S; S.S0.init(TX, 1536, G, bx); S.S1.init(TT, 2048, G, G - 1 - bx); S.A1 = (const bf16_t*)(ws + WS_USM) + 512; S.B1 = (const bf16_t*)(ws + WS_WUKV); S.nt1 = 256 / pg8::BK;
+        S.n0 = bx < S.S0.nwg ? (S.S0.nwg - bx + G - 1) / G : 0;
+        pg8::EpiP6 E{(bf16_t*)(ws + WS_QRAW), (bf16_t*)(ws + WS_KV)}; pg8::gemm_phase<pg8::EpiP6, pg8::DualOrder>(lds, g, S, E);
     }
     SEAM(6);
     if (IN(7)) DUP(7) p7_mla(args, gw, NGW, lane);
```

New measurement: 2.286 ms, median of 2. -6.5%, faster.
